# Optimization experiments

Hardware: AMD Instinct MI355X
Metric: run time of the kernel (lower is better)

Reference implementation:

```python
"""Hybrid bidirectional encoder block (Hymba-style parallel head groups).

One layer:
  h  = RMSNorm(x)
  [q_r | k_r | v_r | g_r | c_q | c_kv | k_rope] = h @ W_in      (single combined input projection)
  head group A: bidirectional multi-scale retention (chunkwise-recurrent form, one scan per direction,
                separate per-head decays per direction, GroupNorm per head, swish output gate)
  head group B: multi-head latent attention (low-rank q / kv latents, decoupled shared rotary key,
                per-head QK RMS norm, dense bidirectional softmax swept over 128-query blocks)
  x  = x + concat([A, B]) @ W_o
  x  = x + SwiGLU(RMSNorm(x))
Inputs: x (BATCH, SEQ, D_MODEL) float32, positions (BATCH, SEQ) int32, per-layer weights stacked on a
leading DEPTH axis. Output: (BATCH, SEQ, D_MODEL).
"""
import jax, jax.numpy as jnp
from jax import lax
import numpy as np

D_MODEL = 1024
BATCH = 16
SEQ = 4096
DEPTH = 1

RET_HEADS = 8
RET_HEAD_DIM = 64
RET_WIDTH = RET_HEADS * RET_HEAD_DIM
RET_CHUNK = 128
MLA_HEADS = 8
MLA_Q_RANK = 256
MLA_KV_RANK = 128
MLA_NOPE_DIM = 64
MLA_ROPE_DIM = 32
MLA_QK_DIM = MLA_NOPE_DIM + MLA_ROPE_DIM
MLA_V_DIM = 64
MLA_WIDTH = MLA_HEADS * MLA_V_DIM
Q_BLOCK = 128
MIX_WIDTH = RET_WIDTH + MLA_WIDTH
IN_WIDTH = 4 * RET_WIDTH + MLA_Q_RANK + MLA_KV_RANK + MLA_ROPE_DIM
D_FF = -(-8 * D_MODEL // (3 * 256)) * 256
ROPE_BASE = 10000.0
EPS = 1e-6
GN_EPS = 1e-5


def rms_norm(x, g, eps=EPS):
    xf = x.astype(jnp.float32)
    y = xf * lax.rsqrt(jnp.mean(xf * xf, axis=-1, keepdims=True) + eps)
    return (y * g.astype(jnp.float32)).astype(x.dtype)


def rotary(x, positions):
    half = x.shape[-1] // 2
    inv_freq = ROPE_BASE ** (-jnp.arange(half, dtype=jnp.float32) / half)
    ang = positions.astype(jnp.float32)[..., None] * inv_freq
    cos = jnp.cos(ang)[:, :, None, :]
    sin = jnp.sin(ang)[:, :, None, :]
    xf = x.astype(jnp.float32)
    x1, x2 = xf[..., :half], xf[..., half:]
    out = jnp.concatenate([x1 * cos - x2 * sin, x2 * cos + x1 * sin], axis=-1)
    return out.astype(x.dtype)


def retention_one_direction(q, k, v, log_gamma, strict):
    C = q.shape[3]
    idx = jnp.arange(C, dtype=jnp.float32)
    diff = idx[:, None] - idx[None, :]
    mask = (diff > 0) if strict else (diff >= 0)
    lg = log_gamma[:, None, None]
    decay = jnp.where(mask, jnp.exp(lg * jnp.where(mask, diff, 0.0)), 0.0)
    scores = jnp.einsum('bhncd,bhnmd->bhncm', q, k) * decay[None, :, None]
    inner = jnp.einsum('bhncm,bhnmd->bhncd', scores, v)
    zeta = jnp.exp(log_gamma[:, None] * (C - 1 - idx)[None, :])
    xi = jnp.exp(log_gamma[:, None] * (idx + 1)[None, :])
    chunk_kv = jnp.einsum('bhncd,bhnce->nbhde', k * zeta[None, :, None, :, None], v)
    chunk_decay = jnp.exp(log_gamma * C)[None, :, None, None]

    def step(state, kv):
        return state * chunk_decay + kv, state

    _, prev = lax.scan(step, jnp.zeros_like(chunk_kv[0]), chunk_kv)
    cross = jnp.einsum('bhncd,nbhde->bhnce', q, prev) * xi[None, :, None, :, None]
    return inner + cross


def retention_mixer(q, k, v, g, positions, logit_fwd, logit_bwd):
    B, S, _ = q.shape
    n_chunks = S // RET_CHUNK

    def heads(t):
        return t.reshape(B, S, RET_HEADS, RET_HEAD_DIM)

    qh = rotary(heads(q), positions).astype(jnp.float32)
    kh = rotary(heads(k), positions).astype(jnp.float32) * (RET_HEAD_DIM ** -0.5)
    vh = heads(v).astype(jnp.float32)

    def chunked(t):
        return t.transpose(0, 2, 1, 3).reshape(B, RET_HEADS, n_chunks, RET_CHUNK, RET_HEAD_DIM)

    lg_f = jax.nn.log_sigmoid(logit_fwd.astype(jnp.float32))
    lg_b = jax.nn.log_sigmoid(logit_bwd.astype(jnp.float32))
    o_f = retention_one_direction(chunked(qh), chunked(kh), chunked(vh), lg_f, strict=False)
    o_b = retention_one_direction(chunked(jnp.flip(qh, 1)), chunked(jnp.flip(kh, 1)),
                                  chunked(jnp.flip(vh, 1)), lg_b, strict=True)
    o = (o_f.reshape(B, RET_HEADS, S, RET_HEAD_DIM)
         + jnp.flip(o_b.reshape(B, RET_HEADS, S, RET_HEAD_DIM), axis=2))
    mu = jnp.mean(o, axis=-1, keepdims=True)
    var = jnp.mean(jnp.square(o - mu), axis=-1, keepdims=True)
    o = (o - mu) * lax.rsqrt(var + GN_EPS)
    o = o.transpose(0, 2, 1, 3).reshape(B, S, RET_WIDTH)
    return (jax.nn.silu(g.astype(jnp.float32)) * o).astype(g.dtype)


def mla_mixer(c_q, c_kv, k_rope, positions, q_a_norm_g, w_uq, kv_a_norm_g, w_ukv, q_norm_g, k_norm_g):
    B, S, _ = c_q.shape
    q = (rms_norm(c_q, q_a_norm_g) @ w_uq).reshape(B, S, MLA_HEADS, MLA_QK_DIM)
    kv = (rms_norm(c_kv, kv_a_norm_g) @ w_ukv).reshape(B, S, MLA_HEADS, MLA_NOPE_DIM + MLA_V_DIM)
    k_nope, v = kv[..., :MLA_NOPE_DIM], kv[..., MLA_NOPE_DIM:]
    k_pe = jnp.broadcast_to(k_rope[:, :, None, :], (B, S, MLA_HEADS, MLA_ROPE_DIM))
    k = jnp.concatenate([k_nope, k_pe], axis=-1)
    q = rms_norm(q, q_norm_g)
    k = rms_norm(k, k_norm_g)
    q = jnp.concatenate([q[..., :MLA_NOPE_DIM], rotary(q[..., MLA_NOPE_DIM:], positions)], axis=-1)
    k = jnp.concatenate([k[..., :MLA_NOPE_DIM], rotary(k[..., MLA_NOPE_DIM:], positions)], axis=-1)
    scale = MLA_QK_DIM ** -0.5
    n_blocks = S // Q_BLOCK
    q_blocks = q.reshape(B, n_blocks, Q_BLOCK, MLA_HEADS, MLA_QK_DIM).transpose(1, 0, 2, 3, 4)

    def attend(qb):
        s = jnp.einsum('bqhd,bkhd->bhqk', qb, k).astype(jnp.float32) * scale
        p = jax.nn.softmax(s, axis=-1)
        return jnp.einsum('bhqk,bkhd->bqhd', p.astype(v.dtype), v)

    o = lax.map(attend, q_blocks)
    return o.transpose(1, 0, 2, 3, 4).reshape(B, S, MLA_WIDTH)


def swiglu(h, w_gate, w_up, w_down):
    a = jax.nn.silu((h @ w_gate).astype(jnp.float32)).astype(h.dtype)
    return (a * (h @ w_up)) @ w_down


def setup_inputs(seed: int = 0) -> dict:
    key = jax.random.key(seed)
    ks = jax.random.split(key, 20)
    f32 = jnp.float32

    def w(k, shape, fan_in):
        return jax.random.normal(k, shape, f32) * (fan_in ** -0.5)

    def gain(k, shape):
        return jnp.ones(shape, f32) + 0.01 * jax.random.normal(k, shape, f32)

    base_logit = jnp.asarray(np.log(2.0 ** (5 + np.arange(RET_HEADS)) - 1.0), dtype=f32)
    x = jax.random.normal(ks[0], (BATCH, SEQ, D_MODEL), f32)
    offset = jax.random.randint(ks[1], (BATCH, 1), 0, 1024, dtype=jnp.int32)
    positions = (jnp.arange(SEQ, dtype=jnp.int32)[None, :] + offset).astype(jnp.int32)
    return {
        'x': x,
        'positions': positions,
        'norm1_g': gain(ks[2], (DEPTH, D_MODEL)),
        'w_in': w(ks[3], (DEPTH, D_MODEL, IN_WIDTH), D_MODEL),
        'ret_decay_logit_fwd': base_logit[None] + 0.1 * jax.random.normal(ks[4], (DEPTH, RET_HEADS), f32),
        'ret_decay_logit_bwd': base_logit[None] + 0.1 * jax.random.normal(ks[5], (DEPTH, RET_HEADS), f32),
        'q_a_norm_g': gain(ks[6], (DEPTH, MLA_Q_RANK)),
        'w_uq': w(ks[7], (DEPTH, MLA_Q_RANK, MLA_HEADS * MLA_QK_DIM), MLA_Q_RANK),
        'kv_a_norm_g': gain(ks[8], (DEPTH, MLA_KV_RANK)),
        'w_ukv': w(ks[9], (DEPTH, MLA_KV_RANK, MLA_HEADS * (MLA_NOPE_DIM + MLA_V_DIM)), MLA_KV_RANK),
        'q_norm_g': gain(ks[10], (DEPTH, MLA_QK_DIM)),
        'k_norm_g': gain(ks[11], (DEPTH, MLA_QK_DIM)),
        'w_o': w(ks[12], (DEPTH, MIX_WIDTH, D_MODEL), MIX_WIDTH),
        'norm2_g': gain(ks[13], (DEPTH, D_MODEL)),
        'w_gate': w(ks[14], (DEPTH, D_MODEL, D_FF), D_MODEL),
        'w_up': w(ks[15], (DEPTH, D_MODEL, D_FF), D_MODEL),
        'w_down': w(ks[16], (DEPTH, D_FF, D_MODEL), D_FF),
    }


def reference(x, positions, norm1_g, w_in, ret_decay_logit_fwd, ret_decay_logit_bwd, q_a_norm_g, w_uq,
              kv_a_norm_g, w_ukv, q_norm_g, k_norm_g, w_o, norm2_g, w_gate, w_up, w_down):
    split_points = [RET_WIDTH, 2 * RET_WIDTH, 3 * RET_WIDTH, 4 * RET_WIDTH,
                    4 * RET_WIDTH + MLA_Q_RANK, 4 * RET_WIDTH + MLA_Q_RANK + MLA_KV_RANK]
    for layer in range(DEPTH):
        h = rms_norm(x, norm1_g[layer])
        proj = h @ w_in[layer]
        q_r, k_r, v_r, g_r, c_q, c_kv, k_rope = jnp.split(proj, split_points, axis=-1)
        y_ret = retention_mixer(q_r, k_r, v_r, g_r, positions,
                                ret_decay_logit_fwd[layer], ret_decay_logit_bwd[layer])
        y_mla = mla_mixer(c_q, c_kv, k_rope, positions, q_a_norm_g[layer], w_uq[layer],
                          kv_a_norm_g[layer], w_ukv[layer], q_norm_g[layer], k_norm_g[layer])
        x = x + jnp.concatenate([y_ret, y_mla], axis=-1) @ w_o[layer]
        x = x + swiglu(rms_norm(x, norm2_g[layer]), w_gate[layer], w_up[layer], w_down[layer])
    return x
```

## Files before the change

### kernel.hip

```cpp
#include <hip/hip_runtime.h>
#include <hip/hip_cooperative_groups.h>
#include <cstdio>
#include <cstdint>
#include <cmath>
namespace cg = cooperative_groups;
namespace pg8 {
#define PG8_LAS __attribute__((address_space(3)))
typedef unsigned short bf16_t;
typedef short bf16x8 __attribute__((ext_vector_type(8)));
typedef float f32x4 __attribute__((ext_vector_type(4)));
typedef unsigned u32x4 __attribute__((ext_vector_type(4)));
constexpr int BM = 256, BK = 64, HALF = 128, HTB = HALF * BK * 2  , STAGE_BYTES = 8 * HTB, NXCD = 8, WGM = 8;

__host__ __device__ __forceinline__ int lds_byte(int r, int c) { const int st = (r >> 4) * 2 + (c >> 5), rr = r & 15, cc = c & 31, ob = rr * 64 + cc * 2; return st * 1024 + (ob ^ (((ob >> 9) & 1) << 5)); }
__host__ __device__ __forceinline__ void stage_rc(int b, int& R, int& C) { const int st = b / 1024, sb = b % 1024, swz = sb ^ (((sb >> 9) & 1) << 5); R = (st >> 1) * 16 + swz / 64; C = (st & 1) * 32 + (swz % 64) / 2; }
__host__ __device__ __forceinline__ int perm32(int rho) { const int n = rho >> 4, i = rho & 15; return 8 * (i >> 2) + 4 * n + (i & 3); }

struct Unit { int pm, pn; };
struct Gemm { const bf16_t* A; const bf16_t* Bt; int M, N, K; };

struct StaticOrder {
    int nM, nN, nwg, G, c;
    __host__ __device__ void init(int M, int N, int G_, int c_) { nM = M / BM; nN = N / BM; nwg = nM * nN; G = G_; c = c_; }
    __host__ __device__ bool next(int i, Unit& u) const {
        const long L = (long)i * G + c; if (L >= nwg) return false;
        int wgid = (int)L; { const int q = nwg / NXCD, r = nwg % NXCD, xcd = wgid % NXCD, off = wgid / NXCD; wgid = (xcd < r ? xcd * (q + 1) : r * (q + 1) + (xcd - r) * q) + off; }
        const int nig = WGM * nN, gid = wgid / nig, fm = gid * WGM, gsz = (nM - fm) < WGM ? (nM - fm) : WGM;
        u.pm = fm + ((wgid % nig) % gsz); u.pn = (wgid % nig) / gsz; return true;
    }
    __device__ __forceinline__ void a_ready(const Unit&) const {}
    __device__ __forceinline__ void done(const Unit&) const {}
};

__device__ __forceinline__ unsigned cvt_pk_bf16(float lo, float hi) { unsigned r; asm volatile("v_cvt_pk_bf16_f32 %0, %1, %2" : "=v"(r) : "v"(lo), "v"(hi)); return r; }
typedef float f32x2 __attribute__((ext_vector_type(2)));
__device__ __forceinline__ f32x2 gelu_pk(f32x2 v) {
    const f32x2 av = __builtin_elementwise_abs(v), d = av * 0.2316418882f + 1.0f;
    f32x2 t; t.x = __builtin_amdgcn_rcpf(d.x); t.y = __builtin_amdgcn_rcpf(d.y);
    f32x2 q = t * 0.5307027145f + (-0.7265760135f); q = q * t + 0.7107068705f; q = q * t + (-0.142248368f); q = q * t + 0.127414796f; q = q * t;
    const f32x2 s = (v * v) * (-0.72134752044f);
    f32x2 e; e.x = __builtin_amdgcn_exp2f(s.x); e.y = __builtin_amdgcn_exp2f(s.y);
    const f32x2 m = v * (q * e), r = v - m;
    f32x2 o; o.x = v.x < 0.f ? m.x : r.x; o.y = v.y < 0.f ? m.y : r.y; return o;
}

template <int ACT  > struct EpiBf16 {
    static constexpr bool PERM = true, AFTER_DRAIN = false; static_assert(ACT == 0 || ACT == 1, "EpiBf16: ACT is 0 (none) or 1 (gelu_pk)");
    bf16_t* O; int ldc; const float* bias; int split_cols; size_t split_stride; float scale0;
    __device__ __forceinline__ void operator()(const f32x4 (&acc)[2][2][4][2], const Unit& u, int wr, int wc, int fr, int fq) const {
        const int row0 = u.pm * BM + wr * 64 + fr; int colt = u.pn * BM; bf16_t* base = O;
        float sc = 1.f; if (split_cols) { const int t = colt / split_cols; base += (size_t)t * split_stride; colt -= t * split_cols; if (t == 0) sc = scale0; }
        const int col0 = colt + wc * 32 + 8 * fq, bcol0 = u.pn * BM + wc * 32 + 8 * fq;
        f32x4 bv[2][2];
#pragma unroll
        for (int bj = 0; bj < 2; ++bj)
#pragma unroll
            for (int n = 0; n < 2; ++n) bv[bj][n] = bias ? *(const f32x4*)(bias + bcol0 + bj * HALF + 4 * n) : (f32x4){0.f, 0.f, 0.f, 0.f};
#pragma unroll
        for (int ai = 0; ai < 2; ++ai)
#pragma unroll
            for (int m = 0; m < 4; ++m) { bf16_t* rowp = base + (size_t)(row0 + ai * HALF + m * 16) * ldc + col0;
#pragma unroll
                for (int bj = 0; bj < 2; ++bj) { f32x4 v0 = acc[ai][bj][m][0] + bv[bj][0], v1 = acc[ai][bj][m][1] + bv[bj][1];
                    if (ACT == 1) { f32x2 a = gelu_pk((f32x2){v0[0], v0[1]}), b = gelu_pk((f32x2){v0[2], v0[3]}), c = gelu_pk((f32x2){v1[0], v1[1]}), d = gelu_pk((f32x2){v1[2], v1[3]});
                        v0 = (f32x4){a.x, a.y, b.x, b.y}; v1 = (f32x4){c.x, c.y, d.x, d.y}; }
                    v0 = v0 * sc; v1 = v1 * sc; u32x4 w; w.x = cvt_pk_bf16(v0[0], v0[1]); w.y = cvt_pk_bf16(v0[2], v0[3]); w.z = cvt_pk_bf16(v1[0], v1[1]); w.w = cvt_pk_bf16(v1[2], v1[3]);
                    *(u32x4*)(rowp + bj * HALF) = w; } }
    }
};
typedef unsigned u32x2 __attribute__((ext_vector_type(2)));
struct EpiResid {
    static constexpr bool PERM = false, AFTER_DRAIN = false; static constexpr int LANE_T = 0;
    const float* base; float* out; bf16_t* xb; float* ssq; int ldc;
    __device__ __forceinline__ void operator()(const f32x4 (&acc)[2][2][4][2], const Unit& u, int wr, int wc, int fr, int fq) const {
        const int col0 = u.pn * BM + wc * 32 + 4 * fq;
#pragma unroll
        for (int ai = 0; ai < 2; ++ai)
#pragma unroll
            for (int m = 0; m < 4; ++m) { const int r = u.pm * BM + ai * HALF + wr * 64 + m * 16 + fr; const size_t off = (size_t)r * ldc + col0; float s = 0.f;
#pragma unroll
                for (int bj = 0; bj < 2; ++bj)
#pragma unroll
                    for (int n = 0; n < 2; ++n) { const f32x4 bs = *(const f32x4*)(base + off + bj * HALF + n * 16); const f32x4 o = bs + acc[ai][bj][m][n];
                        *(f32x4*)(out + off + bj * HALF + n * 16) = o; u32x2 w; w.x = cvt_pk_bf16(o[0], o[1]); w.y = cvt_pk_bf16(o[2], o[3]);
                        *(u32x2*)(xb + off + bj * HALF + n * 16) = w; s += (o[0] * o[0] + o[1] * o[1]) + (o[2] * o[2] + o[3] * o[3]); }
                s += __shfl_xor(s, 16); s += __shfl_xor(s, 32);
                if (fq == 0) ssq[(size_t)r * 16 + u.pn * 4 + wc] = s; }
    }
};
struct EpiSwiGLU {
    static constexpr bool PERM = true, AFTER_DRAIN = false; static constexpr int LANE_T = 0;
    bf16_t* O; int ldc; const float* ssq; float inv_d, eps;
    __device__ __forceinline__ void operator()(const f32x4 (&acc)[2][2][4][2], const Unit& u, int wr, int wc, int fr, int fq) const {
        const int col0 = u.pn * HALF + wc * 32 + 8 * fq;
#pragma unroll
        for (int ai = 0; ai < 2; ++ai)
#pragma unroll
            for (int m = 0; m < 4; ++m) { const int r = u.pm * BM + ai * HALF + wr * 64 + m * 16 + fr;
                const f32x4* sp = (const f32x4*)(ssq + (size_t)r * 16); const f32x4 a = sp[0], b = sp[1], c = sp[2], d = sp[3];
                const float ss = ((a[0] + a[1]) + (a[2] + a[3])) + ((b[0] + b[1]) + (b[2] + b[3])) + ((c[0] + c[1]) + (c[2] + c[3])) + ((d[0] + d[1]) + (d[2] + d[3]));
                const float rstd = 1.0f / sqrtf(ss * inv_d + eps);
                float v[8];
#pragma unroll
                for (int n = 0; n < 2; ++n)
#pragma unroll
                    for (int e = 0; e < 4; ++e) { const float g = acc[ai][0][m][n][e] * rstd, up = acc[ai][1][m][n][e] * rstd;
                        const float sg = g * __builtin_amdgcn_rcpf(1.0f + __builtin_amdgcn_exp2f(-1.4426950408889634f * g)); v[n * 4 + e] = sg * up; }
                u32x4 w; w.x = cvt_pk_bf16(v[0], v[1]); w.y = cvt_pk_bf16(v[2], v[3]); w.z = cvt_pk_bf16(v[4], v[5]); w.w = cvt_pk_bf16(v[6], v[7]);
                *(u32x4*)(O + (size_t)r * ldc + col0) = w; }
    }
};
struct EpiAccOut {
    static constexpr bool PERM = false, AFTER_DRAIN = false; static constexpr int LANE_T = 0;
    float* out; int ldc;
    __device__ __forceinline__ void operator()(const f32x4 (&acc)[2][2][4][2], const Unit& u, int wr, int wc, int fr, int fq) const {
        const int col0 = u.pn * BM + wc * 32 + 4 * fq;
#pragma unroll
        for (int ai = 0; ai < 2; ++ai)
#pragma unroll
            for (int m = 0; m < 4; ++m) { float* rowp = out + (size_t)(u.pm * BM + ai * HALF + wr * 64 + m * 16 + fr) * ldc + col0;
#pragma unroll
                for (int bj = 0; bj < 2; ++bj)
#pragma unroll
                    for (int n = 0; n < 2; ++n) { const f32x4 bs = *(const f32x4*)(rowp + bj * HALF + n * 16); *(f32x4*)(rowp + bj * HALF + n * 16) = bs + acc[ai][bj][m][n]; } }
    }
};

struct EpiProj {
    static constexpr bool PERM = true, AFTER_DRAIN = false; static constexpr int LANE_T = 0;
    bf16_t* O; int ldc; const float* rot;
    __device__ __forceinline__ void operator()(const f32x4 (&acc)[2][2][4][2], const Unit& u, int wr, int wc, int fr, int fq) const {
        const int row0 = u.pm * BM + wr * 64 + fr;
        if (u.pn < 4) {
            const float ksc = (u.pn >= 2) ? 0.125f : 1.0f; const int col_lo = u.pn * BM + wc * 64 + 8 * fq;
#pragma unroll
            for (int ai = 0; ai < 2; ++ai)
#pragma unroll
                for (int m = 0; m < 4; ++m) { const int r = row0 + ai * HALF + m * 16; const f32x4* rp = (const f32x4*)(rot + ((size_t)r * 32 + 8 * fq) * 2); bf16_t* rowp = O + (size_t)r * ldc + col_lo;
                    const f32x4 c0 = rp[0], c1 = rp[1], c2 = rp[2], c3 = rp[3];
                    const f32x4 a0 = acc[ai][0][m][0], a1 = acc[ai][0][m][1], b0 = acc[ai][1][m][0], b1 = acc[ai][1][m][1];
                    float lo[8], hi[8];
                    lo[0] = a0[0] * c0[0] - b0[0] * c0[1]; hi[0] = b0[0] * c0[0] + a0[0] * c0[1]; lo[1] = a0[1] * c0[2] - b0[1] * c0[3]; hi[1] = b0[1] * c0[2] + a0[1] * c0[3];
                    lo[2] = a0[2] * c1[0] - b0[2] * c1[1]; hi[2] = b0[2] * c1[0] + a0[2] * c1[1]; lo[3] = a0[3] * c1[2] - b0[3] * c1[3]; hi[3] = b0[3] * c1[2] + a0[3] * c1[3];
                    lo[4] = a1[0] * c2[0] - b1[0] * c2[1]; hi[4] = b1[0] * c2[0] + a1[0] * c2[1]; lo[5] = a1[1] * c2[2] - b1[1] * c2[3]; hi[5] = b1[1] * c2[2] + a1[1] * c2[3];
                    lo[6] = a1[2] * c3[0] - b1[2] * c3[1]; hi[6] = b1[2] * c3[0] + a1[2] * c3[1]; lo[7] = a1[3] * c3[2] - b1[3] * c3[3]; hi[7] = b1[3] * c3[2] + a1[3] * c3[3];
                    u32x4 w; w.x = cvt_pk_bf16(lo[0] * ksc, lo[1] * ksc); w.y = cvt_pk_bf16(lo[2] * ksc, lo[3] * ksc); w.z = cvt_pk_bf16(lo[4] * ksc, lo[5] * ksc); w.w = cvt_pk_bf16(lo[6] * ksc, lo[7] * ksc);
                    *(u32x4*)rowp = w;
                    w.x = cvt_pk_bf16(hi[0] * ksc, hi[1] * ksc); w.y = cvt_pk_bf16(hi[2] * ksc, hi[3] * ksc); w.z = cvt_pk_bf16(hi[4] * ksc, hi[5] * ksc); w.w = cvt_pk_bf16(hi[6] * ksc, hi[7] * ksc);
                    *(u32x4*)(rowp + 32) = w; }
        } else {
            const int col0 = u.pn * BM + wc * 32 + 8 * fq;
#pragma unroll
            for (int ai = 0; ai < 2; ++ai)
#pragma unroll
                for (int m = 0; m < 4; ++m) { bf16_t* rowp = O + (size_t)(row0 + ai * HALF + m * 16) * ldc + col0;
#pragma unroll
                    for (int bj = 0; bj < 2; ++bj) { const f32x4 v0 = acc[ai][bj][m][0], v1 = acc[ai][bj][m][1];
                        u32x4 w; w.x = cvt_pk_bf16(v0[0], v0[1]); w.y = cvt_pk_bf16(v0[2], v0[3]); w.z = cvt_pk_bf16(v1[0], v1[1]); w.w = cvt_pk_bf16(v1[2], v1[3]);
                        *(u32x4*)(rowp + bj * HALF) = w; } }
        }
    }
};

#define PG8_FENCE() asm volatile("" ::: "memory")
struct EpiResid2 {
    static constexpr bool PERM = false, AFTER_DRAIN = false; static constexpr int LANE_T = 0;
    const float* base; bf16_t* xb; float* ssq; int ldc;
    __device__ __forceinline__ void operator()(const f32x4 (&acc)[2][2][4][2], const Unit& u, int wr, int wc, int fr, int fq) const {
        const int col0 = u.pn * BM + wc * 32 + 4 * fq; const int rowb = u.pm * BM + wr * 64 + fr;
        f32x4 b0[4], b1[4], b2[4];
#define PG8_R2_LOAD(B, g) do { const float* p_ = base + (size_t)(rowb + ((g) >> 2) * HALF + ((g) & 3) * 16) * ldc + col0; B[0] = *(const f32x4*)(p_); B[1] = *(const f32x4*)(p_ + 16); B[2] = *(const f32x4*)(p_ + HALF); B[3] = *(const f32x4*)(p_ + HALF + 16); } while (0)
#define PG8_R2_PROC(B, g) do { const int ai_ = (g) >> 2, m_ = (g) & 3; const int r_ = rowb + ai_ * HALF + m_ * 16; bf16_t* q_ = xb + (size_t)r_ * ldc + col0; float s_ = 0.f; \
            _Pragma("unroll") for (int bj = 0; bj < 2; ++bj) _Pragma("unroll") for (int n = 0; n < 2; ++n) { const f32x4 o = B[bj * 2 + n] + acc[ai_][bj][m_][n]; \
                u32x2 w; w.x = cvt_pk_bf16(o[0], o[1]); w.y = cvt_pk_bf16(o[2], o[3]); *(u32x2*)(q_ + bj * HALF + n * 16) = w; s_ += (o[0] * o[0] + o[1] * o[1]) + (o[2] * o[2] + o[3] * o[3]); } \
            s_ += __shfl_xor(s_, 16); s_ += __shfl_xor(s_, 32); if (fq == 0) ssq[(size_t)r_ * 16 + u.pn * 4 + wc] = s_; } while (0)
        PG8_R2_LOAD(b0, 0); PG8_R2_LOAD(b1, 1); PG8_FENCE();
        PG8_R2_LOAD(b2, 2); PG8_FENCE(); PG8_R2_PROC(b0, 0); PG8_FENCE();
        PG8_R2_LOAD(b0, 3); PG8_FENCE(); PG8_R2_PROC(b1, 1); PG8_FENCE();
        PG8_R2_LOAD(b1, 4); PG8_FENCE(); PG8_R2_PROC(b2, 2); PG8_FENCE();
        PG8_R2_LOAD(b2, 5); PG8_FENCE(); PG8_R2_PROC(b0, 3); PG8_FENCE();
        PG8_R2_LOAD(b0, 6); PG8_FENCE(); PG8_R2_PROC(b1, 4); PG8_FENCE();
        PG8_R2_LOAD(b1, 7); PG8_FENCE(); PG8_R2_PROC(b2, 5); PG8_FENCE();
        PG8_R2_PROC(b0, 6); PG8_FENCE(); PG8_R2_PROC(b1, 7);
#undef PG8_R2_LOAD
#undef PG8_R2_PROC
    }
};
struct EpiSwiGLU2 {
    static constexpr bool PERM = true, AFTER_DRAIN = false; static constexpr int LANE_T = 0;
    bf16_t* O; int ldc; const float* rstd;
    __device__ __forceinline__ void operator()(const f32x4 (&acc)[2][2][4][2], const Unit& u, int wr, int wc, int fr, int fq) const {
        const int col0 = u.pn * HALF + wc * 32 + 8 * fq; const int rowb = u.pm * BM + wr * 64 + fr;
        float rs[8];
#pragma unroll
        for (int g = 0; g < 8; ++g) rs[g] = rstd[rowb + (g >> 2) * HALF + (g & 3) * 16];
        PG8_FENCE();
#pragma unroll
        for (int g = 0; g < 8; ++g) { const int ai = g >> 2, m = g & 3; const float r_ = rs[g], c1 = -1.4426950408889634f * r_, r2 = r_ * r_; float v[8];
#pragma unroll
            for (int n = 0; n < 2; ++n)
#pragma unroll
                for (int e = 0; e < 4; ++e) { const float gt = acc[ai][0][m][n][e], up = acc[ai][1][m][n][e];
                    v[n * 4 + e] = (gt * up) * (r2 * __builtin_amdgcn_rcpf(1.0f + __builtin_amdgcn_exp2f(gt * c1))); }
            u32x4 w; w.x = cvt_pk_bf16(v[0], v[1]); w.y = cvt_pk_bf16(v[2], v[3]); w.z = cvt_pk_bf16(v[4], v[5]); w.w = cvt_pk_bf16(v[6], v[7]);
            *(u32x4*)(O + (size_t)(rowb + ai * HALF + m * 16) * ldc + col0) = w; }
    }
};
struct EpiOut2 {
    static constexpr bool PERM = false, AFTER_DRAIN = false; static constexpr int LANE_T = 0;
    const bf16_t* xb; float* out; int ldc;
    __device__ __forceinline__ void operator()(const f32x4 (&acc)[2][2][4][2], const Unit& u, int wr, int wc, int fr, int fq) const {
        const int col0 = u.pn * BM + wc * 32 + 4 * fq; const int rowb = u.pm * BM + wr * 64 + fr;
        u32x2 xr[8][4];
#pragma unroll
        for (int g = 0; g < 8; ++g) { const bf16_t* p_ = xb + (size_t)(rowb + (g >> 2) * HALF + (g & 3) * 16) * ldc + col0;
            xr[g][0] = *(const u32x2*)(p_); xr[g][1] = *(const u32x2*)(p_ + 16); xr[g][2] = *(const u32x2*)(p_ + HALF); xr[g][3] = *(const u32x2*)(p_ + HALF + 16); }
        PG8_FENCE();
#pragma unroll
        for (int g = 0; g < 8; ++g) { const int ai = g >> 2, m = g & 3; float* q_ = out + (size_t)(rowb + ai * HALF + m * 16) * ldc + col0;
#pragma unroll
            for (int bj = 0; bj < 2; ++bj)
#pragma unroll
                for (int n = 0; n < 2; ++n) { const u32x2 w = xr[g][bj * 2 + n]; f32x4 b;
                    b[0] = __builtin_bit_cast(float, w.x << 16); b[1] = __builtin_bit_cast(float, w.x & 0xffff0000u); b[2] = __builtin_bit_cast(float, w.y << 16); b[3] = __builtin_bit_cast(float, w.y & 0xffff0000u);
                    *(f32x4*)(q_ + bj * HALF + n * 16) = b + acc[ai][bj][m][n]; } }
    }
};
struct EpiProj2 {
    static constexpr bool PERM = true, AFTER_DRAIN = false; static constexpr int LANE_T = 0;
    bf16_t* O; int ldc; const float* rot;
    __device__ __forceinline__ void operator()(const f32x4 (&acc)[2][2][4][2], const Unit& u, int wr, int wc, int fr, int fq) const {
        const int row0 = u.pm * BM + wr * 64 + fr;
        if (u.pn < 4) {
            const float ksc = (u.pn >= 2) ? 0.125f : 1.0f; const int col_lo = u.pn * BM + wc * 64 + 8 * fq;
            f32x4 c0_[4], c1_[4], c2_[4];
#define PG8_P2_LOAD(C, g) do { const f32x4* rp_ = (const f32x4*)(rot + ((size_t)(row0 + ((g) >> 2) * HALF + ((g) & 3) * 16) * 32 + 8 * fq) * 2); C[0] = rp_[0]; C[1] = rp_[1]; C[2] = rp_[2]; C[3] = rp_[3]; } while (0)
#define PG8_P2_PROC(C, g) do { const int ai_ = (g) >> 2, m_ = (g) & 3; bf16_t* rowp = O + (size_t)(row0 + ai_ * HALF + m_ * 16) * ldc + col_lo; \
                const f32x4 a0 = acc[ai_][0][m_][0], a1 = acc[ai_][0][m_][1], b0 = acc[ai_][1][m_][0], b1 = acc[ai_][1][m_][1]; float lo[8], hi[8]; \
                lo[0] = a0[0] * C[0][0] - b0[0] * C[0][1]; hi[0] = b0[0] * C[0][0] + a0[0] * C[0][1]; lo[1] = a0[1] * C[0][2] - b0[1] * C[0][3]; hi[1] = b0[1] * C[0][2] + a0[1] * C[0][3]; \
                lo[2] = a0[2] * C[1][0] - b0[2] * C[1][1]; hi[2] = b0[2] * C[1][0] + a0[2] * C[1][1]; lo[3] = a0[3] * C[1][2] - b0[3] * C[1][3]; hi[3] = b0[3] * C[1][2] + a0[3] * C[1][3]; \
                lo[4] = a1[0] * C[2][0] - b1[0] * C[2][1]; hi[4] = b1[0] * C[2][0] + a1[0] * C[2][1]; lo[5] = a1[1] * C[2][2] - b1[1] * C[2][3]; hi[5] = b1[1] * C[2][2] + a1[1] * C[2][3]; \
                lo[6] = a1[2] * C[3][0] - b1[2] * C[3][1]; hi[6] = b1[2] * C[3][0] + a1[2] * C[3][1]; lo[7] = a1[3] * C[3][2] - b1[3] * C[3][3]; hi[7] = b1[3] * C[3][2] + a1[3] * C[3][3]; \
                u32x4 w; w.x = cvt_pk_bf16(lo[0] * ksc, lo[1] * ksc); w.y = cvt_pk_bf16(lo[2] * ksc, lo[3] * ksc); w.z = cvt_pk_bf16(lo[4] * ksc, lo[5] * ksc); w.w = cvt_pk_bf16(lo[6] * ksc, lo[7] * ksc); \
                *(u32x4*)rowp = w; \
                w.x = cvt_pk_bf16(hi[0] * ksc, hi[1] * ksc); w.y = cvt_pk_bf16(hi[2] * ksc, hi[3] * ksc); w.z = cvt_pk_bf16(hi[4] * ksc, hi[5] * ksc); w.w = cvt_pk_bf16(hi[6] * ksc, hi[7] * ksc); \
                *(u32x4*)(rowp + 32) = w; } while (0)
            PG8_P2_LOAD(c0_, 0); PG8_P2_LOAD(c1_, 1); PG8_FENCE();
            PG8_P2_LOAD(c2_, 2); PG8_FENCE(); PG8_P2_PROC(c0_, 0); PG8_FENCE();
            PG8_P2_LOAD(c0_, 3); PG8_FENCE(); PG8_P2_PROC(c1_, 1); PG8_FENCE();
            PG8_P2_LOAD(c1_, 4); PG8_FENCE(); PG8_P2_PROC(c2_, 2); PG8_FENCE();
            PG8_P2_LOAD(c2_, 5); PG8_FENCE(); PG8_P2_PROC(c0_, 3); PG8_FENCE();
            PG8_P2_LOAD(c0_, 6); PG8_FENCE(); PG8_P2_PROC(c1_, 4); PG8_FENCE();
            PG8_P2_LOAD(c1_, 7); PG8_FENCE(); PG8_P2_PROC(c2_, 5); PG8_FENCE();
            PG8_P2_PROC(c0_, 6); PG8_FENCE(); PG8_P2_PROC(c1_, 7);
#undef PG8_P2_LOAD
#undef PG8_P2_PROC
        } else {
            const int col0 = u.pn * BM + wc * 32 + 8 * fq;
#pragma unroll
            for (int ai = 0; ai < 2; ++ai)
#pragma unroll
                for (int m = 0; m < 4; ++m) { bf16_t* rowp = O + (size_t)(row0 + ai * HALF + m * 16) * ldc + col0;
#pragma unroll
                    for (int bj = 0; bj < 2; ++bj) { const f32x4 v0 = acc[ai][bj][m][0], v1 = acc[ai][bj][m][1];
                        u32x4 w; w.x = cvt_pk_bf16(v0[0], v0[1]); w.y = cvt_pk_bf16(v0[2], v0[3]); w.z = cvt_pk_bf16(v1[0], v1[1]); w.w = cvt_pk_bf16(v1[2], v1[3]);
                        *(u32x4*)(rowp + bj * HALF) = w; } }
        }
    }
};

__device__ __forceinline__ float oct_sum(float v) {
    v += __int_as_float(__builtin_amdgcn_update_dpp(0, __float_as_int(v), 0xB1, 0xf, 0xf, false));
    v += __int_as_float(__builtin_amdgcn_update_dpp(0, __float_as_int(v), 0x4E, 0xf, 0xf, false));
    v += __int_as_float(__builtin_amdgcn_update_dpp(0, __float_as_int(v), 0x141, 0xf, 0xf, false));
    return v;
}
struct EpiOut5 {
    static constexpr bool PERM = false, AFTER_DRAIN = false; static constexpr int LANE_T = 2;
    const bf16_t* xb; float* out; int ldc;
    __device__ __forceinline__ void operator()(const f32x4 (&acc)[2][2][4][2], const Unit& u, int wr, int wc, int rr, int c) const {
        const int col0 = u.pn * BM + wc * 32 + 4 * c; const int rowb = u.pm * BM + wr * 64 + rr;
        u32x2 xr[8][4];
#pragma unroll
        for (int g = 0; g < 8; ++g) { const bf16_t* p_ = xb + (size_t)(rowb + (g >> 2) * HALF + (g & 3) * 16) * ldc + col0;
            xr[g][0] = *(const u32x2*)(p_); xr[g][1] = *(const u32x2*)(p_ + 8 * (size_t)ldc); xr[g][2] = *(const u32x2*)(p_ + HALF); xr[g][3] = *(const u32x2*)(p_ + 8 * (size_t)ldc + HALF); }
        PG8_FENCE();
#pragma unroll
        for (int g = 0; g < 8; ++g) { const int ai = g >> 2, m = g & 3; float* q_ = out + (size_t)(rowb + ai * HALF + m * 16) * ldc + col0;
#pragma unroll
            for (int bj = 0; bj < 2; ++bj)
#pragma unroll
                for (int I = 0; I < 2; ++I) { const u32x2 w = xr[g][bj * 2 + I]; f32x4 b;
                    b[0] = __builtin_bit_cast(float, w.x << 16); b[1] = __builtin_bit_cast(float, w.x & 0xffff0000u); b[2] = __builtin_bit_cast(float, w.y << 16); b[3] = __builtin_bit_cast(float, w.y & 0xffff0000u);
                    *(f32x4*)(q_ + (size_t)(8 * I) * ldc + bj * HALF) = b + acc[ai][bj][m][I]; } }
    }
};
struct EpiResid5 {
    static constexpr bool PERM = false, AFTER_DRAIN = false; static constexpr int LANE_T = 2;
    const float* base; bf16_t* xb; float* ssq; int ldc;
    __device__ __forceinline__ void operator()(const f32x4 (&acc)[2][2][4][2], const Unit& u, int wr, int wc, int rr, int c) const {
        const int col0 = u.pn * BM + wc * 32 + 4 * c; const int rowb = u.pm * BM + wr * 64 + rr;
        f32x4 b0[4], b1[4], b2[4];
#define PG8_R5_LOAD(B, g) do { const float* p_ = base + (size_t)(rowb + ((g) >> 2) * HALF + ((g) & 3) * 16) * ldc + col0; B[0] = *(const f32x4*)(p_); B[1] = *(const f32x4*)(p_ + 8 * (size_t)ldc); B[2] = *(const f32x4*)(p_ + HALF); B[3] = *(const f32x4*)(p_ + 8 * (size_t)ldc + HALF); } while (0)
#define PG8_R5_PROC(B, g) do { const int ai_ = (g) >> 2, m_ = (g) & 3; const int r_ = rowb + ai_ * HALF + m_ * 16; bf16_t* q_ = xb + (size_t)r_ * ldc + col0; \
            _Pragma("unroll") for (int I = 0; I < 2; ++I) { float s_ = 0.f; \
                _Pragma("unroll") for (int bj = 0; bj < 2; ++bj) { const f32x4 o = B[bj * 2 + I] + acc[ai_][bj][m_][I]; \
                    u32x2 w; w.x = cvt_pk_bf16(o[0], o[1]); w.y = cvt_pk_bf16(o[2], o[3]); *(u32x2*)(q_ + (size_t)(8 * I) * ldc + bj * HALF) = w; s_ += (o[0] * o[0] + o[1] * o[1]) + (o[2] * o[2] + o[3] * o[3]); } \
                s_ = oct_sum(s_); if (c == 0) ssq[(size_t)(r_ + 8 * I) * 16 + u.pn * 4 + wc] = s_; } } while (0)
        PG8_R5_LOAD(b0, 0); PG8_R5_LOAD(b1, 1); PG8_FENCE();
        PG8_R5_LOAD(b2, 2); PG8_FENCE(); PG8_R5_PROC(b0, 0); PG8_FENCE();
        PG8_R5_LOAD(b0, 3); PG8_FENCE(); PG8_R5_PROC(b1, 1); PG8_FENCE();
        PG8_R5_LOAD(b1, 4); PG8_FENCE(); PG8_R5_PROC(b2, 2); PG8_FENCE();
        PG8_R5_LOAD(b2, 5); PG8_FENCE(); PG8_R5_PROC(b0, 3); PG8_FENCE();
        PG8_R5_LOAD(b0, 6); PG8_FENCE(); PG8_R5_PROC(b1, 4); PG8_FENCE();
        PG8_R5_LOAD(b1, 7); PG8_FENCE(); PG8_R5_PROC(b2, 5); PG8_FENCE();
        PG8_R5_PROC(b0, 6); PG8_FENCE(); PG8_R5_PROC(b1, 7);
#undef PG8_R5_LOAD
#undef PG8_R5_PROC
    }
};

struct EpiProj3 {
    static constexpr bool PERM = true, AFTER_DRAIN = false; static constexpr int LANE_T = 0;
    bf16_t* O; int ldc; const int* pos;
    __device__ __forceinline__ void operator()(const f32x4 (&acc)[2][2][4][2], const Unit& u, int wr, int wc, int fr, int fq) const {
        const int row0 = u.pm * BM + wr * 64 + fr;
        if (u.pn < 4) {
            const float ksc = (u.pn >= 2) ? 0.125f : 1.0f; const int col_lo = u.pn * BM + wc * 64 + 8 * fq;
            f32x4 c0_[4], c1_[4], c2_[4];
            float inv[8]; int pp[8];
#pragma unroll
            for (int jj = 0; jj < 8; ++jj) inv[jj] = __builtin_amdgcn_exp2f(-(float)(8 * fq + jj) * (13.287712379549449f / 32.0f));
#pragma unroll
            for (int g = 0; g < 8; ++g) pp[g] = pos[row0 + (g >> 2) * HALF + (g & 3) * 16];
            PG8_FENCE();
#define PG8_P2_LOAD(C, g) do { const float p_ = (float)pp[g]; _Pragma("unroll") for (int jj = 0; jj < 8; ++jj) { const float ang_ = p_ * inv[jj]; const float rev_ = ang_ * 0.15915494f; \
                const float x_ = __builtin_amdgcn_fractf(rev_) + (__builtin_fmaf(ang_, 0.15915494f, -rev_) + ang_ * 6.4206383e-9f);     \
                C[jj >> 1][(jj & 1) * 2] = __builtin_amdgcn_cosf(x_); C[jj >> 1][(jj & 1) * 2 + 1] = __builtin_amdgcn_sinf(x_); } } while (0)
#define PG8_P2_PROC(C, g) do { const int ai_ = (g) >> 2, m_ = (g) & 3; bf16_t* rowp = O + (size_t)(row0 + ai_ * HALF + m_ * 16) * ldc + col_lo; \
                const f32x4 a0 = acc[ai_][0][m_][0], a1 = acc[ai_][0][m_][1], b0 = acc[ai_][1][m_][0], b1 = acc[ai_][1][m_][1]; float lo[8], hi[8]; \
                lo[0] = a0[0] * C[0][0] - b0[0] * C[0][1]; hi[0] = b0[0] * C[0][0] + a0[0] * C[0][1]; lo[1] = a0[1] * C[0][2] - b0[1] * C[0][3]; hi[1] = b0[1] * C[0][2] + a0[1] * C[0][3]; \
                lo[2] = a0[2] * C[1][0] - b0[2] * C[1][1]; hi[2] = b0[2] * C[1][0] + a0[2] * C[1][1]; lo[3] = a0[3] * C[1][2] - b0[3] * C[1][3]; hi[3] = b0[3] * C[1][2] + a0[3] * C[1][3]; \
                lo[4] = a1[0] * C[2][0] - b1[0] * C[2][1]; hi[4] = b1[0] * C[2][0] + a1[0] * C[2][1]; lo[5] = a1[1] * C[2][2] - b1[1] * C[2][3]; hi[5] = b1[1] * C[2][2] + a1[1] * C[2][3]; \
                lo[6] = a1[2] * C[3][0] - b1[2] * C[3][1]; hi[6] = b1[2] * C[3][0] + a1[2] * C[3][1]; lo[7] = a1[3] * C[3][2] - b1[3] * C[3][3]; hi[7] = b1[3] * C[3][2] + a1[3] * C[3][3]; \
                u32x4 w; w.x = cvt_pk_bf16(lo[0] * ksc, lo[1] * ksc); w.y = cvt_pk_bf16(lo[2] * ksc, lo[3] * ksc); w.z = cvt_pk_bf16(lo[4] * ksc, lo[5] * ksc); w.w = cvt_pk_bf16(lo[6] * ksc, lo[7] * ksc); \
                *(u32x4*)rowp = w; \
                w.x = cvt_pk_bf16(hi[0] * ksc, hi[1] * ksc); w.y = cvt_pk_bf16(hi[2] * ksc, hi[3] * ksc); w.z = cvt_pk_bf16(hi[4] * ksc, hi[5] * ksc); w.w = cvt_pk_bf16(hi[6] * ksc, hi[7] * ksc); \
                *(u32x4*)(rowp + 32) = w; } while (0)
            PG8_P2_LOAD(c0_, 0); PG8_P2_LOAD(c1_, 1); PG8_FENCE();
            PG8_P2_LOAD(c2_, 2); PG8_FENCE(); PG8_P2_PROC(c0_, 0); PG8_FENCE();
            PG8_P2_LOAD(c0_, 3); PG8_FENCE(); PG8_P2_PROC(c1_, 1); PG8_FENCE();
            PG8_P2_LOAD(c1_, 4); PG8_FENCE(); PG8_P2_PROC(c2_, 2); PG8_FENCE();
            PG8_P2_LOAD(c2_, 5); PG8_FENCE(); PG8_P2_PROC(c0_, 3); PG8_FENCE();
            PG8_P2_LOAD(c0_, 6); PG8_FENCE(); PG8_P2_PROC(c1_, 4); PG8_FENCE();
            PG8_P2_LOAD(c1_, 7); PG8_FENCE(); PG8_P2_PROC(c2_, 5); PG8_FENCE();
            PG8_P2_PROC(c0_, 6); PG8_FENCE(); PG8_P2_PROC(c1_, 7);
#undef PG8_P2_LOAD
#undef PG8_P2_PROC
        } else {
            const int col0 = u.pn * BM + wc * 32 + 8 * fq;
#pragma unroll
            for (int ai = 0; ai < 2; ++ai)
#pragma unroll
                for (int m = 0; m < 4; ++m) { bf16_t* rowp = O + (size_t)(row0 + ai * HALF + m * 16) * ldc + col0;
#pragma unroll
                    for (int bj = 0; bj < 2; ++bj) { const f32x4 v0 = acc[ai][bj][m][0], v1 = acc[ai][bj][m][1];
                        u32x4 w; w.x = cvt_pk_bf16(v0[0], v0[1]); w.y = cvt_pk_bf16(v0[2], v0[3]); w.z = cvt_pk_bf16(v1[0], v1[1]); w.w = cvt_pk_bf16(v1[2], v1[3]);
                        *(u32x4*)(rowp + bj * HALF) = w; } }
        }
    }
};

__device__ __forceinline__ void lane_exchange(f32x4 (&acc)[2][2][4][2], int lane) {
    const bool hi_ = (lane & 8) != 0; const int rr_ = lane >> 3, c_ = lane & 7; const int pa = (rr_ + 8 * (c_ >> 2) + 16 * (c_ & 3)) << 2;
#pragma unroll
    for (int a = 0; a < 2; ++a)
#pragma unroll
        for (int b = 0; b < 2; ++b)
#pragma unroll
            for (int m = 0; m < 4; ++m)
#pragma unroll
                for (int e = 0; e < 4; ++e) { const float a0 = acc[a][b][m][0][e], a1 = acc[a][b][m][1][e]; const float snd = hi_ ? a0 : a1;
                    const float rcv = __int_as_float(__builtin_amdgcn_update_dpp(0, __float_as_int(snd), 0x128, 0xf, 0xf, false));
                    const float d0 = hi_ ? rcv : a0, d1 = hi_ ? a1 : rcv;
                    acc[a][b][m][0][e] = __int_as_float(__builtin_amdgcn_ds_bpermute(pa, __float_as_int(d0))); acc[a][b][m][1][e] = __int_as_float(__builtin_amdgcn_ds_bpermute(pa, __float_as_int(d1))); }
}
struct EpiOut6 {
    static constexpr bool PERM = false, AFTER_DRAIN = false; static constexpr int LANE_T = 3;
    const bf16_t* xb; float* out; int ldc;
    __device__ __forceinline__ void run(f32x4 (&acc)[2][2][4][2], const Unit& u, int wr, int wc, int lane) const {
        const int rr = lane >> 3, c = lane & 7;
        const int col0 = u.pn * BM + wc * 32 + 4 * c; const int rowb = u.pm * BM + wr * 64 + rr;
        u32x2 xr[8][4];
#pragma unroll
        for (int g = 0; g < 8; ++g) { const bf16_t* p_ = xb + (size_t)(rowb + (g >> 2) * HALF + (g & 3) * 16) * ldc + col0;
            xr[g][0] = *(const u32x2*)(p_); xr[g][1] = *(const u32x2*)(p_ + 8 * (size_t)ldc); xr[g][2] = *(const u32x2*)(p_ + HALF); xr[g][3] = *(const u32x2*)(p_ + 8 * (size_t)ldc + HALF); }
        PG8_FENCE();
        lane_exchange(acc, lane);
        PG8_FENCE();
#pragma unroll
        for (int g = 0; g < 8; ++g) { const int ai = g >> 2, m = g & 3; float* q_ = out + (size_t)(rowb + ai * HALF + m * 16) * ldc + col0;
#pragma unroll
            for (int bj = 0; bj < 2; ++bj)
#pragma unroll
                for (int I = 0; I < 2; ++I) { const u32x2 w = xr[g][bj * 2 + I]; f32x4 b;
                    b[0] = __builtin_bit_cast(float, w.x << 16); b[1] = __builtin_bit_cast(float, w.x & 0xffff0000u); b[2] = __builtin_bit_cast(float, w.y << 16); b[3] = __builtin_bit_cast(float, w.y & 0xffff0000u);
                    *(f32x4*)(q_ + (size_t)(8 * I) * ldc + bj * HALF) = b + acc[ai][bj][m][I]; } }
    }
};
struct EpiResid6 {
    static constexpr bool PERM = false, AFTER_DRAIN = false; static constexpr int LANE_T = 3;
    const float* base; bf16_t* xb; float* ssq; int ldc;
    __device__ __forceinline__ void run(f32x4 (&acc)[2][2][4][2], const Unit& u, int wr, int wc, int lane) const {
        const int rr = lane >> 3, c = lane & 7;
        const int col0 = u.pn * BM + wc * 32 + 4 * c; const int rowb = u.pm * BM + wr * 64 + rr;
        f32x4 b0[4], b1[4], b2[4];
#define PG8_R5_LOAD(B, g) do { const float* p_ = base + (size_t)(rowb + ((g) >> 2) * HALF + ((g) & 3) * 16) * ldc + col0; B[0] = *(const f32x4*)(p_); B[1] = *(const f32x4*)(p_ + 8 * (size_t)ldc); B[2] = *(const f32x4*)(p_ + HALF); B[3] = *(const f32x4*)(p_ + 8 * (size_t)ldc + HALF); } while (0)
#define PG8_R5_PROC(B, g) do { const int ai_ = (g) >> 2, m_ = (g) & 3; const int r_ = rowb + ai_ * HALF + m_ * 16; bf16_t* q_ = xb + (size_t)r_ * ldc + col0; \
            _Pragma("unroll") for (int I = 0; I < 2; ++I) { float s_ = 0.f; \
                _Pragma("unroll") for (int bj = 0; bj < 2; ++bj) { const f32x4 o = B[bj * 2 + I] + acc[ai_][bj][m_][I]; \
                    u32x2 w; w.x = cvt_pk_bf16(o[0], o[1]); w.y = cvt_pk_bf16(o[2], o[3]); *(u32x2*)(q_ + (size_t)(8 * I) * ldc + bj * HALF) = w; s_ += (o[0] * o[0] + o[1] * o[1]) + (o[2] * o[2] + o[3] * o[3]); } \
                s_ = oct_sum(s_); if (c == 0) ssq[(size_t)(r_ + 8 * I) * 16 + u.pn * 4 + wc] = s_; } } while (0)
        PG8_R5_LOAD(b0, 0); PG8_R5_LOAD(b1, 1); PG8_FENCE();
        lane_exchange(acc, lane);
        PG8_FENCE(); PG8_R5_LOAD(b2, 2); PG8_FENCE(); PG8_R5_PROC(b0, 0); PG8_FENCE();
        PG8_R5_LOAD(b0, 3); PG8_FENCE(); PG8_R5_PROC(b1, 1); PG8_FENCE();
        PG8_R5_LOAD(b1, 4); PG8_FENCE(); PG8_R5_PROC(b2, 2); PG8_FENCE();
        PG8_R5_LOAD(b2, 5); PG8_FENCE(); PG8_R5_PROC(b0, 3); PG8_FENCE();
        PG8_R5_LOAD(b0, 6); PG8_FENCE(); PG8_R5_PROC(b1, 4); PG8_FENCE();
        PG8_R5_LOAD(b1, 7); PG8_FENCE(); PG8_R5_PROC(b2, 5); PG8_FENCE();
        PG8_R5_PROC(b0, 6); PG8_FENCE(); PG8_R5_PROC(b1, 7);
#undef PG8_R5_LOAD
#undef PG8_R5_PROC
    }
};

struct EpiSwiGLU2N {
    static constexpr bool PERM = true, AFTER_DRAIN = false; static constexpr int LANE_T = 0;
    bf16_t* O; int ldc; const float* rstd;
    __device__ __forceinline__ void operator()(const f32x4 (&acc)[2][2][4][2], const Unit& u, int wr, int wc, int fr, int fq) const {
        const int col0 = u.pn * HALF + wc * 32 + 8 * fq; const int rowb = u.pm * BM + wr * 64 + fr;
        float rs[8];
#pragma unroll
        for (int g = 0; g < 8; ++g) rs[g] = rstd[rowb + (g >> 2) * HALF + (g & 3) * 16];
        PG8_FENCE();
#pragma unroll
        for (int g = 0; g < 8; ++g) { const int ai = g >> 2, m = g & 3; const float r_ = rs[g], c1 = -1.4426950408889634f * r_, r2 = r_ * r_; float v[8];
#pragma unroll
            for (int n = 0; n < 2; ++n)
#pragma unroll
                for (int e = 0; e < 4; ++e) { const float gt = acc[ai][0][m][n][e], up = acc[ai][1][m][n][e];
                    v[n * 4 + e] = (gt * up) * (r2 * __builtin_amdgcn_rcpf(1.0f + __builtin_amdgcn_exp2f(gt * c1))); }
            u32x4 w; w.x = cvt_pk_bf16(v[0], v[1]); w.y = cvt_pk_bf16(v[2], v[3]); w.z = cvt_pk_bf16(v[4], v[5]); w.w = cvt_pk_bf16(v[6], v[7]);
            __builtin_nontemporal_store(w, (u32x4*)(O + (size_t)(rowb + ai * HALF + m * 16) * ldc + col0)); }
    }
};
struct EpiProj3N {
    static constexpr bool PERM = true, AFTER_DRAIN = false; static constexpr int LANE_T = 0;
    bf16_t* O; int ldc; const int* pos;
    __device__ __forceinline__ void operator()(const f32x4 (&acc)[2][2][4][2], const Unit& u, int wr, int wc, int fr, int fq) const {
        const int row0 = u.pm * BM + wr * 64 + fr;
        if (u.pn < 4) {
            const float ksc = (u.pn >= 2) ? 0.125f : 1.0f; const int col_lo = u.pn * BM + wc * 64 + 8 * fq;
            f32x4 c0_[4], c1_[4], c2_[4];
            float inv[8]; int pp[8];
#pragma unroll
            for (int jj = 0; jj < 8; ++jj) inv[jj] = __builtin_amdgcn_exp2f(-(float)(8 * fq + jj) * (13.287712379549449f / 32.0f));
#pragma unroll
            for (int g = 0; g < 8; ++g) pp[g] = pos[row0 + (g >> 2) * HALF + (g & 3) * 16];
            PG8_FENCE();
#define PG8_P2_LOAD(C, g) do { const float p_ = (float)pp[g]; _Pragma("unroll") for (int jj = 0; jj < 8; ++jj) { const float ang_ = p_ * inv[jj]; const float rev_ = ang_ * 0.15915494f; \
                const float x_ = __builtin_amdgcn_fractf(rev_) + (__builtin_fmaf(ang_, 0.15915494f, -rev_) + ang_ * 6.4206383e-9f);     \
                C[jj >> 1][(jj & 1) * 2] = __builtin_amdgcn_cosf(x_); C[jj >> 1][(jj & 1) * 2 + 1] = __builtin_amdgcn_sinf(x_); } } while (0)
#define PG8_P2_PROC(C, g) do { const int ai_ = (g) >> 2, m_ = (g) & 3; bf16_t* rowp = O + (size_t)(row0 + ai_ * HALF + m_ * 16) * ldc + col_lo; \
                const f32x4 a0 = acc[ai_][0][m_][0], a1 = acc[ai_][0][m_][1], b0 = acc[ai_][1][m_][0], b1 = acc[ai_][1][m_][1]; float lo[8], hi[8]; \
                lo[0] = a0[0] * C[0][0] - b0[0] * C[0][1]; hi[0] = b0[0] * C[0][0] + a0[0] * C[0][1]; lo[1] = a0[1] * C[0][2] - b0[1] * C[0][3]; hi[1] = b0[1] * C[0][2] + a0[1] * C[0][3]; \
                lo[2] = a0[2] * C[1][0] - b0[2] * C[1][1]; hi[2] = b0[2] * C[1][0] + a0[2] * C[1][1]; lo[3] = a0[3] * C[1][2] - b0[3] * C[1][3]; hi[3] = b0[3] * C[1][2] + a0[3] * C[1][3]; \
                lo[4] = a1[0] * C[2][0] - b1[0] * C[2][1]; hi[4] = b1[0] * C[2][0] + a1[0] * C[2][1]; lo[5] = a1[1] * C[2][2] - b1[1] * C[2][3]; hi[5] = b1[1] * C[2][2] + a1[1] * C[2][3]; \
                lo[6] = a1[2] * C[3][0] - b1[2] * C[3][1]; hi[6] = b1[2] * C[3][0] + a1[2] * C[3][1]; lo[7] = a1[3] * C[3][2] - b1[3] * C[3][3]; hi[7] = b1[3] * C[3][2] + a1[3] * C[3][3]; \
                u32x4 w; w.x = cvt_pk_bf16(lo[0] * ksc, lo[1] * ksc); w.y = cvt_pk_bf16(lo[2] * ksc, lo[3] * ksc); w.z = cvt_pk_bf16(lo[4] * ksc, lo[5] * ksc); w.w = cvt_pk_bf16(lo[6] * ksc, lo[7] * ksc); \
                __builtin_nontemporal_store(w, (u32x4*)rowp); \
                w.x = cvt_pk_bf16(hi[0] * ksc, hi[1] * ksc); w.y = cvt_pk_bf16(hi[2] * ksc, hi[3] * ksc); w.z = cvt_pk_bf16(hi[4] * ksc, hi[5] * ksc); w.w = cvt_pk_bf16(hi[6] * ksc, hi[7] * ksc); \
                __builtin_nontemporal_store(w, (u32x4*)(rowp + 32)); } while (0)
            PG8_P2_LOAD(c0_, 0); PG8_P2_LOAD(c1_, 1); PG8_FENCE();
            PG8_P2_LOAD(c2_, 2); PG8_FENCE(); PG8_P2_PROC(c0_, 0); PG8_FENCE();
            PG8_P2_LOAD(c0_, 3); PG8_FENCE(); PG8_P2_PROC(c1_, 1); PG8_FENCE();
            PG8_P2_LOAD(c1_, 4); PG8_FENCE(); PG8_P2_PROC(c2_, 2); PG8_FENCE();
            PG8_P2_LOAD(c2_, 5); PG8_FENCE(); PG8_P2_PROC(c0_, 3); PG8_FENCE();
            PG8_P2_LOAD(c0_, 6); PG8_FENCE(); PG8_P2_PROC(c1_, 4); PG8_FENCE();
            PG8_P2_LOAD(c1_, 7); PG8_FENCE(); PG8_P2_PROC(c2_, 5); PG8_FENCE();
            PG8_P2_PROC(c0_, 6); PG8_FENCE(); PG8_P2_PROC(c1_, 7);
#undef PG8_P2_LOAD
#undef PG8_P2_PROC
        } else {
            const int col0 = u.pn * BM + wc * 32 + 8 * fq;
#pragma unroll
            for (int ai = 0; ai < 2; ++ai)
#pragma unroll
                for (int m = 0; m < 4; ++m) { bf16_t* rowp = O + (size_t)(row0 + ai * HALF + m * 16) * ldc + col0;
#pragma unroll
                    for (int bj = 0; bj < 2; ++bj) { const f32x4 v0 = acc[ai][bj][m][0], v1 = acc[ai][bj][m][1];
                        u32x4 w; w.x = cvt_pk_bf16(v0[0], v0[1]); w.y = cvt_pk_bf16(v0[2], v0[3]); w.z = cvt_pk_bf16(v1[0], v1[1]); w.w = cvt_pk_bf16(v1[2], v1[3]);
                        __builtin_nontemporal_store(w, (u32x4*)(rowp + bj * HALF)); } }
        }
    }
};

struct EpiOut6N {
    static constexpr bool PERM = false, AFTER_DRAIN = false; static constexpr int LANE_T = 3;
    const bf16_t* xb; float* out; int ldc;
    __device__ __forceinline__ void run(f32x4 (&acc)[2][2][4][2], const Unit& u, int wr, int wc, int lane) const {
        const int rr = lane >> 3, c = lane & 7;
        const int col0 = u.pn * BM + wc * 32 + 4 * c; const int rowb = u.pm * BM + wr * 64 + rr;
        u32x2 xr[8][4];
#pragma unroll
        for (int g = 0; g < 8; ++g) { const bf16_t* p_ = xb + (size_t)(rowb + (g >> 2) * HALF + (g & 3) * 16) * ldc + col0;
            xr[g][0] = *(const u32x2*)(p_); xr[g][1] = *(const u32x2*)(p_ + 8 * (size_t)ldc); xr[g][2] = *(const u32x2*)(p_ + HALF); xr[g][3] = *(const u32x2*)(p_ + 8 * (size_t)ldc + HALF); }
        PG8_FENCE();
        lane_exchange(acc, lane);
        PG8_FENCE();
#pragma unroll
        for (int g = 0; g < 8; ++g) { const int ai = g >> 2, m = g & 3; float* q_ = out + (size_t)(rowb + ai * HALF + m * 16) * ldc + col0;
#pragma unroll
            for (int bj = 0; bj < 2; ++bj)
#pragma unroll
                for (int I = 0; I < 2; ++I) { const u32x2 w = xr[g][bj * 2 + I]; f32x4 b;
                    b[0] = __builtin_bit_cast(float, w.x << 16); b[1] = __builtin_bit_cast(float, w.x & 0xffff0000u); b[2] = __builtin_bit_cast(float, w.y << 16); b[3] = __builtin_bit_cast(float, w.y & 0xffff0000u);
                    __builtin_nontemporal_store(b + acc[ai][bj][m][I], (f32x4*)(q_ + (size_t)(8 * I) * ldc + bj * HALF)); } }
    }
};

struct EpiOut6L {
    static constexpr bool PERM = false, AFTER_DRAIN = false; static constexpr int LANE_T = 3;
    const bf16_t* xb; float* out; int ldc;
    __device__ __forceinline__ void run(f32x4 (&acc)[2][2][4][2], const Unit& u, int wr, int wc, int lane) const {
        const int rr = lane >> 3, c = lane & 7;
        const int col0 = u.pn * BM + wc * 32 + 4 * c; const int rowb = u.pm * BM + wr * 64 + rr;
        u32x2 xr[8][4];
#pragma unroll
        for (int g = 0; g < 8; ++g) { const bf16_t* p_ = xb + (size_t)(rowb + (g >> 2) * HALF + (g & 3) * 16) * ldc + col0;
            xr[g][0] = __builtin_nontemporal_load((const u32x2*)(p_)); xr[g][1] = __builtin_nontemporal_load((const u32x2*)(p_ + 8 * (size_t)ldc)); xr[g][2] = __builtin_nontemporal_load((const u32x2*)(p_ + HALF)); xr[g][3] = __builtin_nontemporal_load((const u32x2*)(p_ + 8 * (size_t)ldc + HALF)); }
        PG8_FENCE();
        lane_exchange(acc, lane);
        PG8_FENCE();
#pragma unroll
        for (int g = 0; g < 8; ++g) { const int ai = g >> 2, m = g & 3; float* q_ = out + (size_t)(rowb + ai * HALF + m * 16) * ldc + col0;
#pragma unroll
            for (int bj = 0; bj < 2; ++bj)
#pragma unroll
                for (int I = 0; I < 2; ++I) { const u32x2 w = xr[g][bj * 2 + I]; f32x4 b;
                    b[0] = __builtin_bit_cast(float, w.x << 16); b[1] = __builtin_bit_cast(float, w.x & 0xffff0000u); b[2] = __builtin_bit_cast(float, w.y << 16); b[3] = __builtin_bit_cast(float, w.y & 0xffff0000u);
                    *(f32x4*)(q_ + (size_t)(8 * I) * ldc + bj * HALF) = b + acc[ai][bj][m][I]; } }
    }
};
struct EpiResid6L {
    static constexpr bool PERM = false, AFTER_DRAIN = false; static constexpr int LANE_T = 3;
    const float* base; bf16_t* xb; float* ssq; int ldc;
    __device__ __forceinline__ void run(f32x4 (&acc)[2][2][4][2], const Unit& u, int wr, int wc, int lane) const {
        const int rr = lane >> 3, c = lane & 7;
        const int col0 = u.pn * BM + wc * 32 + 4 * c; const int rowb = u.pm * BM + wr * 64 + rr;
        f32x4 b0[4], b1[4], b2[4];
#define PG8_R5_LOAD(B, g) do { const float* p_ = base + (size_t)(rowb + ((g) >> 2) * HALF + ((g) & 3) * 16) * ldc + col0; B[0] = __builtin_nontemporal_load((const f32x4*)(p_)); B[1] = __builtin_nontemporal_load((const f32x4*)(p_ + 8 * (size_t)ldc)); B[2] = __builtin_nontemporal_load((const f32x4*)(p_ + HALF)); B[3] = __builtin_nontemporal_load((const f32x4*)(p_ + 8 * (size_t)ldc + HALF)); } while (0)
#define PG8_R5_PROC(B, g) do { const int ai_ = (g) >> 2, m_ = (g) & 3; const int r_ = rowb + ai_ * HALF + m_ * 16; bf16_t* q_ = xb + (size_t)r_ * ldc + col0; \
            _Pragma("unroll") for (int I = 0; I < 2; ++I) { float s_ = 0.f; \
                _Pragma("unroll") for (int bj = 0; bj < 2; ++bj) { const f32x4 o = B[bj * 2 + I] + acc[ai_][bj][m_][I]; \
                    u32x2 w; w.x = cvt_pk_bf16(o[0], o[1]); w.y = cvt_pk_bf16(o[2], o[3]); *(u32x2*)(q_ + (size_t)(8 * I) * ldc + bj * HALF) = w; s_ += (o[0] * o[0] + o[1] * o[1]) + (o[2] * o[2] + o[3] * o[3]); } \
                s_ = oct_sum(s_); if (c == 0) ssq[(size_t)(r_ + 8 * I) * 16 + u.pn * 4 + wc] = s_; } } while (0)
        PG8_R5_LOAD(b0, 0); PG8_R5_LOAD(b1, 1); PG8_FENCE();
        lane_exchange(acc, lane);
        PG8_FENCE(); PG8_R5_LOAD(b2, 2); PG8_FENCE(); PG8_R5_PROC(b0, 0); PG8_FENCE();
        PG8_R5_LOAD(b0, 3); PG8_FENCE(); PG8_R5_PROC(b1, 1); PG8_FENCE();
        PG8_R5_LOAD(b1, 4); PG8_FENCE(); PG8_R5_PROC(b2, 2); PG8_FENCE();
        PG8_R5_LOAD(b2, 5); PG8_FENCE(); PG8_R5_PROC(b0, 3); PG8_FENCE();
        PG8_R5_LOAD(b0, 6); PG8_FENCE(); PG8_R5_PROC(b1, 4); PG8_FENCE();
        PG8_R5_LOAD(b1, 7); PG8_FENCE(); PG8_R5_PROC(b2, 5); PG8_FENCE();
        PG8_R5_PROC(b0, 6); PG8_FENCE(); PG8_R5_PROC(b1, 7);
#undef PG8_R5_LOAD
#undef PG8_R5_PROC
    }
};

struct EpiResid7 {
    static constexpr bool PERM = false, AFTER_DRAIN = false; static constexpr int LANE_T = 3;
    const float* base; bf16_t* xb; float* ssq; int ldc;
    __device__ __forceinline__ void run(f32x4 (&acc)[2][2][4][2], const Unit& u, int wr, int wc, int lane) const {
        const int rr = lane >> 3, c = lane & 7;
        const int col0 = u.pn * BM + wc * 32 + 4 * c; const int rowb = u.pm * BM + wr * 64 + rr;
        f32x4 b0[4], b1[4], b2[4];
        float k0_ = 0.f, k1_ = 0.f;
#define PG8_R5_LOAD(B, g) do { const float* p_ = base + (size_t)(rowb + ((g) >> 2) * HALF + ((g) & 3) * 16) * ldc + col0; B[0] = __builtin_nontemporal_load((const f32x4*)(p_)); B[1] = __builtin_nontemporal_load((const f32x4*)(p_ + 8 * (size_t)ldc)); B[2] = __builtin_nontemporal_load((const f32x4*)(p_ + HALF)); B[3] = __builtin_nontemporal_load((const f32x4*)(p_ + 8 * (size_t)ldc + HALF)); } while (0)
#define PG8_R5_PROC(B, g) do { const int ai_ = (g) >> 2, m_ = (g) & 3; const int r_ = rowb + ai_ * HALF + m_ * 16; bf16_t* q_ = xb + (size_t)r_ * ldc + col0; \
            _Pragma("unroll") for (int I = 0; I < 2; ++I) { float s_ = 0.f; \
                _Pragma("unroll") for (int bj = 0; bj < 2; ++bj) { const f32x4 o = B[bj * 2 + I] + acc[ai_][bj][m_][I]; \
                    u32x2 w; w.x = cvt_pk_bf16(o[0], o[1]); w.y = cvt_pk_bf16(o[2], o[3]); *(u32x2*)(q_ + (size_t)(8 * I) * ldc + bj * HALF) = w; s_ += (o[0] * o[0] + o[1] * o[1]) + (o[2] * o[2] + o[3] * o[3]); } \
                s_ = oct_sum(s_); if ((2 * (g) + I) < 8) { k0_ = (c == ((2 * (g) + I) & 7)) ? s_ : k0_; } else { k1_ = (c == ((2 * (g) + I) & 7)) ? s_ : k1_; } } } while (0)
        PG8_R5_LOAD(b0, 0); PG8_R5_LOAD(b1, 1); PG8_FENCE();
        lane_exchange(acc, lane);
        PG8_FENCE(); PG8_R5_LOAD(b2, 2); PG8_FENCE(); PG8_R5_PROC(b0, 0); PG8_FENCE();
        PG8_R5_LOAD(b0, 3); PG8_FENCE(); PG8_R5_PROC(b1, 1); PG8_FENCE();
        PG8_R5_LOAD(b1, 4); PG8_FENCE(); PG8_R5_PROC(b2, 2); PG8_FENCE();
        PG8_R5_LOAD(b2, 5); PG8_FENCE(); PG8_R5_PROC(b0, 3); PG8_FENCE();
        PG8_R5_LOAD(b0, 6); PG8_FENCE(); PG8_R5_PROC(b1, 4); PG8_FENCE();
        PG8_R5_LOAD(b1, 7); PG8_FENCE(); PG8_R5_PROC(b2, 5); PG8_FENCE();
        PG8_R5_PROC(b0, 6); PG8_FENCE(); PG8_R5_PROC(b1, 7);
        { const int rw_ = rowb + (c >> 1) * 16 + 8 * (c & 1); ssq[(size_t)rw_ * 16 + u.pn * 4 + wc] = k0_; ssq[(size_t)(rw_ + HALF) * 16 + u.pn * 4 + wc] = k1_; }
#undef PG8_R5_LOAD
#undef PG8_R5_PROC
    }
};

struct EpiProj4 {
    static constexpr bool PERM = true, AFTER_DRAIN = false; static constexpr int LANE_T = 0;
    bf16_t* O; int ldc; const int* pos;
    __device__ __forceinline__ void operator()(const f32x4 (&acc)[2][2][4][2], const Unit& u, int wr, int wc, int fr, int fq) const {
        const int row0 = u.pm * BM + wr * 64 + fr;
        if (u.pn < 4) {
            const float ksc = (u.pn >= 2) ? 0.125f : 1.0f; const int col_lo = u.pn * BM + wc * 64 + 8 * fq;
            f32x4 c0_[4], c1_[4], c2_[4];
            float inv[8]; int pp[8];
#pragma unroll
            for (int jj = 0; jj < 8; ++jj) inv[jj] = __builtin_amdgcn_exp2f(-(float)(8 * fq + jj) * (13.287712379549449f / 32.0f));
#pragma unroll
            for (int g = 0; g < 8; ++g) pp[g] = pos[row0 + (g >> 2) * HALF + (g & 3) * 16];
            PG8_FENCE();
#define PG8_P2_LOAD(C, g) do { const float p_ = (float)pp[g]; _Pragma("unroll") for (int jj = 0; jj < 8; ++jj) { const float ang_ = p_ * inv[jj]; const float rev_ = ang_ * 0.15915494f; \
                const float x_ = __builtin_amdgcn_fractf(rev_) + (__builtin_fmaf(ang_, 0.15915494f, -rev_) + ang_ * 6.4206383e-9f);     \
                C[jj >> 1][(jj & 1) * 2] = __builtin_amdgcn_cosf(x_); C[jj >> 1][(jj & 1) * 2 + 1] = __builtin_amdgcn_sinf(x_); } } while (0)
#define PG8_P2_PROC(C, g) do { const int ai_ = (g) >> 2, m_ = (g) & 3; bf16_t* rowp = O + (size_t)(row0 + ai_ * HALF + m_ * 16) * ldc + col_lo; \
                const f32x4 a0 = acc[ai_][0][m_][0], a1 = acc[ai_][0][m_][1], b0 = acc[ai_][1][m_][0], b1 = acc[ai_][1][m_][1]; float lo[8], hi[8]; \
                lo[0] = a0[0] * C[0][0] - b0[0] * C[0][1]; hi[0] = b0[0] * C[0][0] + a0[0] * C[0][1]; lo[1] = a0[1] * C[0][2] - b0[1] * C[0][3]; hi[1] = b0[1] * C[0][2] + a0[1] * C[0][3]; \
                lo[2] = a0[2] * C[1][0] - b0[2] * C[1][1]; hi[2] = b0[2] * C[1][0] + a0[2] * C[1][1]; lo[3] = a0[3] * C[1][2] - b0[3] * C[1][3]; hi[3] = b0[3] * C[1][2] + a0[3] * C[1][3]; \
                lo[4] = a1[0] * C[2][0] - b1[0] * C[2][1]; hi[4] = b1[0] * C[2][0] + a1[0] * C[2][1]; lo[5] = a1[1] * C[2][2] - b1[1] * C[2][3]; hi[5] = b1[1] * C[2][2] + a1[1] * C[2][3]; \
                lo[6] = a1[2] * C[3][0] - b1[2] * C[3][1]; hi[6] = b1[2] * C[3][0] + a1[2] * C[3][1]; lo[7] = a1[3] * C[3][2] - b1[3] * C[3][3]; hi[7] = b1[3] * C[3][2] + a1[3] * C[3][3]; \
                u32x4 w; w.x = cvt_pk_bf16(lo[0] * ksc, lo[1] * ksc); w.y = cvt_pk_bf16(lo[2] * ksc, lo[3] * ksc); w.z = cvt_pk_bf16(lo[4] * ksc, lo[5] * ksc); w.w = cvt_pk_bf16(lo[6] * ksc, lo[7] * ksc); \
                *(u32x4*)rowp = w; \
                w.x = cvt_pk_bf16(hi[0] * ksc, hi[1] * ksc); w.y = cvt_pk_bf16(hi[2] * ksc, hi[3] * ksc); w.z = cvt_pk_bf16(hi[4] * ksc, hi[5] * ksc); w.w = cvt_pk_bf16(hi[6] * ksc, hi[7] * ksc); \
                *(u32x4*)(rowp + 32) = w; } while (0)
            PG8_P2_LOAD(c0_, 0); PG8_P2_LOAD(c1_, 1); PG8_FENCE();
            PG8_P2_LOAD(c2_, 2); PG8_FENCE(); PG8_P2_PROC(c0_, 0); PG8_FENCE();
            PG8_P2_LOAD(c0_, 3); PG8_FENCE(); PG8_P2_PROC(c1_, 1); PG8_FENCE();
            PG8_P2_LOAD(c1_, 4); PG8_FENCE(); PG8_P2_PROC(c2_, 2); PG8_FENCE();
            PG8_P2_LOAD(c2_, 5); PG8_FENCE(); PG8_P2_PROC(c0_, 3); PG8_FENCE();
            PG8_P2_LOAD(c0_, 6); PG8_FENCE(); PG8_P2_PROC(c1_, 4); PG8_FENCE();
            PG8_P2_LOAD(c1_, 7); PG8_FENCE(); PG8_P2_PROC(c2_, 5); PG8_FENCE();
            PG8_P2_PROC(c0_, 6); PG8_FENCE(); PG8_P2_PROC(c1_, 7);
#undef PG8_P2_LOAD
#undef PG8_P2_PROC
        } else {
            const int col0 = u.pn * BM + wc * 32 + 8 * fq;
#pragma unroll
            for (int ai = 0; ai < 2; ++ai)
#pragma unroll
                for (int m = 0; m < 4; ++m) { bf16_t* rowp = O + (size_t)(row0 + ai * HALF + m * 16) * ldc + col0;
#pragma unroll
                    for (int bj = 0; bj < 2; ++bj) { const f32x4 v0 = acc[ai][bj][m][0], v1 = acc[ai][bj][m][1];
                        u32x4 w; w.x = cvt_pk_bf16(v0[0], v0[1]); w.y = cvt_pk_bf16(v0[2], v0[3]); w.z = cvt_pk_bf16(v1[0], v1[1]); w.w = cvt_pk_bf16(v1[2], v1[3]);
                        if (!(u.pn == 9 && bj == 1 && wc > 0)) *(u32x4*)(rowp + bj * HALF) = w; } }
        }
    }
};

struct EpiSwiGLU3 {
    static constexpr bool PERM = true, AFTER_DRAIN = false; static constexpr int LANE_T = 0;
    bf16_t* O; int ldc; const PG8_LAS int* plist; const PG8_LAS float* rtab;
    __device__ __forceinline__ void operator()(const f32x4 (&acc)[2][2][4][2], const Unit& u, int wr, int wc, int fr, int fq) const {
        const int col0 = u.pn * HALF + wc * 32 + 8 * fq; const int rowb = u.pm * BM + wr * 64 + fr;
        int slot = 0; { const int n = plist[0]; for (int k = 1; k < n; ++k) if (plist[1 + k] == u.pm) slot = k; }
        const PG8_LAS float* rp = rtab + slot * 256 + wr * 64 + fr;
        float rs[8];
#pragma unroll
        for (int g = 0; g < 8; ++g) rs[g] = rp[(g >> 2) * HALF + (g & 3) * 16];
#pragma unroll
        for (int g = 0; g < 8; ++g) { const int ai = g >> 2, m = g & 3; const float r_ = rs[g], c1 = -1.4426950408889634f * r_, r2 = r_ * r_; float v[8];
#pragma unroll
            for (int n = 0; n < 2; ++n)
#pragma unroll
                for (int e = 0; e < 4; ++e) { const float gt = acc[ai][0][m][n][e], up = acc[ai][1][m][n][e];
                    v[n * 4 + e] = (gt * up) * (r2 * __builtin_amdgcn_rcpf(1.0f + __builtin_amdgcn_exp2f(gt * c1))); }
            u32x4 w; w.x = cvt_pk_bf16(v[0], v[1]); w.y = cvt_pk_bf16(v[2], v[3]); w.z = cvt_pk_bf16(v[4], v[5]); w.w = cvt_pk_bf16(v[6], v[7]);
            __builtin_nontemporal_store(w, (u32x4*)(O + (size_t)(rowb + ai * HALF + m * 16) * ldc + col0)); }
    }
};
template <class Epi, class Sched, bool ALIGN_EPI = false, bool SP2 = false>
__device__ __forceinline__ void gemm_phase(PG8_LAS unsigned char* lds, const Gemm g, const Sched& S, const Epi& E) {
    int tid_ = threadIdx.x; asm volatile("" : "+v"(tid_));
    const int tid = tid_, wid = __builtin_amdgcn_readfirstlane(tid >> 6), lane = tid & 63, wr = wid >> 2, wc = wid & 3, fr = lane & 15, fq = lane >> 4;
    const int K = g.K, nt = K / BK;
    unsigned voffA[2], voffB[2];
#pragma unroll
    for (int i = 0; i < 2; ++i) { int R, C; stage_rc(tid * 16 + i * 8192, R, C); const int Rb = Epi::PERM ? ((R & ~31) + perm32(R & 31)) : R;
        voffA[i] = (unsigned)(R * K + C) * 2u; voffB[i] = (unsigned)(Rb * K + C) * 2u; }
    const size_t kstep = (size_t)(BK * 2);
    const size_t hstep = (size_t)HALF * K * 2;
    const size_t tstep = 2 * hstep;
    const unsigned ldsw = (unsigned)wid * 1024u;
    const int aoff = lds_byte(wr * 64 + fr, fq * 8), boff = lds_byte(wc * 32 + fr, fq * 8);
#define PG8_SA(b, h) (((b) * 2 + (h)) * HTB)
#define PG8_SB(b, h) ((4 + (b) * 2 + (h)) * HTB)
#define PG8_STAGE(bufoff, gbase, voff) do { _Pragma("unroll") for (int _i = 0; _i < 2; ++_i) \
        __builtin_amdgcn_global_load_lds((const unsigned*)((const char*)(gbase) + (voff)[_i]), (PG8_LAS unsigned*)(lds + (bufoff) + ldsw + _i * 8192), 16, 0, 0); } while (0)
#define PG8_LDA(dst, b, h) do { _Pragma("unroll") for (int m = 0; m < 4; ++m) _Pragma("unroll") for (int k = 0; k < 2; ++k) dst[m][k] = *(const PG8_LAS bf16x8*)(lds + PG8_SA(b, h) + aoff + m * 2048 + k * 1024); } while (0)
#define PG8_LDB(dst, b, h) do { _Pragma("unroll") for (int n = 0; n < 2; ++n) _Pragma("unroll") for (int k = 0; k < 2; ++k) dst[n][k] = *(const PG8_LAS bf16x8*)(lds + PG8_SB(b, h) + boff + n * 2048 + k * 1024); } while (0)
#define PG8_MMA(ai, bj, At, Bt) do { __builtin_amdgcn_s_setprio(1); _Pragma("unroll") for (int m = 0; m < 4; ++m) _Pragma("unroll") for (int n = 0; n < 2; ++n) _Pragma("unroll") for (int k = 0; k < 2; ++k) \
        acc[ai][bj][m][n] = __builtin_amdgcn_mfma_f32_16x16x32_bf16(Bt[n][k], At[m][k], acc[ai][bj][m][n], 0, 0, 0); __builtin_amdgcn_s_setprio(0); } while (0)
#define PG8_WAIT_V(n) asm volatile("s_waitcnt vmcnt(" #n ")" ::: "memory")
#define PG8_WAIT_L(n) asm volatile("s_waitcnt lgkmcnt(" #n ")" ::: "memory")
#define PG8_BAR __builtin_amdgcn_s_barrier()
#define PG8_SCHED __builtin_amdgcn_sched_barrier(0)
    Unit cur, nxt; int ui = 0;
    if (!S.next(0, cur)) return;
    f32x4 acc[2][2][4][2];
#pragma unroll
    for (int a = 0; a < 2; ++a)
#pragma unroll
        for (int b = 0; b < 2; ++b)
#pragma unroll
            for (int m = 0; m < 4; ++m)
#pragma unroll
                for (int n = 0; n < 2; ++n) acc[a][b][m][n] = (f32x4){0.f, 0.f, 0.f, 0.f};
    bf16x8 At[4][2], B0[2][2], B1[2][2];
    const char* cA = (const char*)g.A + (size_t)cur.pm * tstep; const char* cB = (const char*)g.Bt + (size_t)cur.pn * tstep;
    S.a_ready(cur);
    if constexpr (SP2) {
        PG8_STAGE(PG8_SB(0, 0), cB, voffB); PG8_STAGE(PG8_SB(0, 1), cB + hstep, voffB); PG8_STAGE(PG8_SA(0, 0), cA, voffA); PG8_STAGE(PG8_SA(0, 1), cA + hstep, voffA);
        if (wr == 1) PG8_BAR;
        PG8_WAIT_V(2); PG8_BAR;
        PG8_STAGE(PG8_SB(1, 0), cB + kstep, voffB); PG8_STAGE(PG8_SA(1, 0), cA + kstep, voffA); PG8_STAGE(PG8_SB(1, 1), cB + hstep + kstep, voffB);
        PG8_WAIT_V(6); PG8_BAR;
    } else {
        PG8_STAGE(PG8_SB(0, 0), cB, voffB); PG8_STAGE(PG8_SA(0, 0), cA, voffA); PG8_STAGE(PG8_SB(0, 1), cB + hstep, voffB); PG8_STAGE(PG8_SA(0, 1), cA + hstep, voffA);
        if (wr == 1) PG8_BAR;
        PG8_WAIT_V(4); PG8_BAR;
        PG8_STAGE(PG8_SB(1, 0), cB + kstep, voffB); PG8_STAGE(PG8_SA(1, 0), cA + kstep, voffA); PG8_STAGE(PG8_SB(1, 1), cB + hstep + kstep, voffB);
        PG8_WAIT_V(6); PG8_BAR;
    }
    for (;;) {
        const bool has_next = S.next(ui + 1, nxt);
        const char* nA = has_next ? (const char*)g.A + (size_t)nxt.pm * tstep : cA; const char* nB = has_next ? (const char*)g.Bt + (size_t)nxt.pn * tstep : cB;
        for (int t = 0; t < nt; t += 2) {
            const bool last = (t == nt - 2);
            const char* a1 = cA + (size_t)(t + 1) * kstep;
            const char* a2 = last ? nA : cA + (size_t)(t + 2) * kstep; const char* b2 = last ? nB : cB + (size_t)(t + 2) * kstep;
            const char* a3 = a2 + kstep; const char* b3 = b2 + kstep;
            if (last && has_next) S.a_ready(nxt);
            if constexpr (SP2) {
            PG8_LDB(B0, 0, 0); PG8_LDB(B1, 0, 1); PG8_SCHED; PG8_LDA(At, 0, 0); PG8_STAGE(PG8_SA(1, 1), a1 + hstep, voffA);
            PG8_WAIT_V(8); PG8_WAIT_L(0); PG8_BAR; PG8_MMA(0, 0, At, B0); PG8_MMA(0, 1, At, B1); PG8_BAR; PG8_SCHED;
            PG8_LDA(At, 0, 1); PG8_STAGE(PG8_SB(0, 0), b2, voffB); PG8_STAGE(PG8_SB(0, 1), b2 + hstep, voffB); PG8_STAGE(PG8_SA(0, 0), a2, voffA);
            PG8_WAIT_V(8); PG8_WAIT_L(0); PG8_BAR; PG8_MMA(1, 0, At, B0); PG8_MMA(1, 1, At, B1); PG8_BAR; PG8_SCHED;
            PG8_LDB(B0, 1, 0); PG8_LDB(B1, 1, 1); PG8_SCHED; PG8_LDA(At, 1, 0); PG8_STAGE(PG8_SA(0, 1), a2 + hstep, voffA);
            PG8_WAIT_V(8); PG8_WAIT_L(0); PG8_BAR; PG8_MMA(0, 0, At, B0); PG8_MMA(0, 1, At, B1); PG8_BAR; PG8_SCHED;
            PG8_LDA(At, 1, 1); PG8_STAGE(PG8_SB(1, 0), b3, voffB); PG8_STAGE(PG8_SB(1, 1), b3 + hstep, voffB); PG8_STAGE(PG8_SA(1, 0), a3, voffA);
            PG8_WAIT_V(8); PG8_WAIT_L(0); PG8_BAR; PG8_MMA(1, 0, At, B0); PG8_MMA(1, 1, At, B1); PG8_BAR; PG8_SCHED;
            } else {
            PG8_LDB(B0, 0, 0); PG8_SCHED; PG8_LDA(At, 0, 0); PG8_STAGE(PG8_SA(1, 1), a1 + hstep, voffA);
            PG8_WAIT_L(8); PG8_BAR; PG8_WAIT_L(0); PG8_MMA(0, 0, At, B0); PG8_BAR; PG8_SCHED;
            PG8_LDB(B1, 0, 1); PG8_STAGE(PG8_SB(0, 0), b2, voffB);
            PG8_BAR; PG8_WAIT_L(0); PG8_MMA(0, 1, At, B1); PG8_BAR;
            PG8_LDA(At, 0, 1); PG8_STAGE(PG8_SA(0, 0), a2, voffA);
            PG8_BAR; PG8_WAIT_L(0); PG8_MMA(1, 0, At, B0); PG8_BAR; PG8_SCHED;
            PG8_STAGE(PG8_SB(0, 1), b2 + hstep, voffB);
            PG8_WAIT_V(6); PG8_BAR; PG8_MMA(1, 1, At, B1); PG8_BAR;
            PG8_LDB(B0, 1, 0); PG8_SCHED; PG8_LDA(At, 1, 0); PG8_STAGE(PG8_SA(0, 1), a2 + hstep, voffA);
            PG8_WAIT_L(8); PG8_BAR; PG8_WAIT_L(0); PG8_MMA(0, 0, At, B0); PG8_BAR; PG8_SCHED;
            PG8_LDB(B1, 1, 1); PG8_STAGE(PG8_SB(1, 0), b3, voffB);
            PG8_BAR; PG8_WAIT_L(0); PG8_MMA(0, 1, At, B1); PG8_BAR;
            PG8_LDA(At, 1, 1); PG8_STAGE(PG8_SA(1, 0), a3, voffA);
            PG8_BAR; PG8_WAIT_L(0); PG8_MMA(1, 0, At, B0); PG8_BAR; PG8_SCHED;
            PG8_STAGE(PG8_SB(1, 1), b3 + hstep, voffB);
            PG8_WAIT_V(6); PG8_BAR; PG8_MMA(1, 1, At, B1); PG8_BAR;
            }
        }
        if constexpr (ALIGN_EPI) { if (wr == 0) PG8_BAR; }
        if constexpr (Epi::LANE_T == 3) { E.run(acc, cur, wr, wc, lane); S.done(cur); }
        else if constexpr (Epi::LANE_T == 2) {
            const bool hi_ = (lane & 8) != 0; const int rr_ = lane >> 3, c_ = lane & 7; const int pa = (rr_ + 8 * (c_ >> 2) + 16 * (c_ & 3)) << 2;
#pragma unroll
            for (int a = 0; a < 2; ++a)
#pragma unroll
                for (int b = 0; b < 2; ++b)
#pragma unroll
                    for (int m = 0; m < 4; ++m)
#pragma unroll
                        for (int e = 0; e < 4; ++e) { const float a0 = acc[a][b][m][0][e], a1 = acc[a][b][m][1][e]; const float snd = hi_ ? a0 : a1;
                            const float rcv = __int_as_float(__builtin_amdgcn_update_dpp(0, __float_as_int(snd), 0x128, 0xf, 0xf, false));
                            const float d0 = hi_ ? rcv : a0, d1 = hi_ ? a1 : rcv;
                            acc[a][b][m][0][e] = __int_as_float(__builtin_amdgcn_ds_bpermute(pa, __float_as_int(d0))); acc[a][b][m][1][e] = __int_as_float(__builtin_amdgcn_ds_bpermute(pa, __float_as_int(d1))); }
            E(acc, cur, wr, wc, rr_, c_); S.done(cur);
        } else if constexpr (Epi::LANE_T == 1) {
            const int pa = ((lane >> 2) + 16 * (lane & 3)) << 2;
#pragma unroll
            for (int a = 0; a < 2; ++a)
#pragma unroll
                for (int b = 0; b < 2; ++b)
#pragma unroll
                    for (int m = 0; m < 4; ++m)
#pragma unroll
                        for (int n = 0; n < 2; ++n)
#pragma unroll
                            for (int e = 0; e < 4; ++e) { const float t_ = acc[a][b][m][n][e]; acc[a][b][m][n][e] = __int_as_float(__builtin_amdgcn_ds_bpermute(pa, __float_as_int(t_))); }
            E(acc, cur, wr, wc, lane >> 2, lane & 3); S.done(cur);
        } else if constexpr (!Epi::AFTER_DRAIN) { E(acc, cur, wr, wc, fr, fq); S.done(cur); }
        if (!has_next) break;
#pragma unroll
        for (int a = 0; a < 2; ++a)
#pragma unroll
            for (int b = 0; b < 2; ++b)
#pragma unroll
                for (int m = 0; m < 4; ++m)
#pragma unroll
                    for (int n = 0; n < 2; ++n) acc[a][b][m][n] = (f32x4){0.f, 0.f, 0.f, 0.f};
        cur = nxt; cA = nA; cB = nB; ++ui;
        if constexpr (ALIGN_EPI) { if (wr == 1) PG8_BAR; }
    }
    PG8_WAIT_V(0);
    if constexpr (!ALIGN_EPI) { if (wr == 0) PG8_BAR; }
    PG8_BAR;
    if constexpr (Epi::AFTER_DRAIN) { E.fused(acc, cur, wr, wc, fr, fq, lds, wid, lane); S.done(cur); }
#undef PG8_SA
#undef PG8_SB
#undef PG8_STAGE
#undef PG8_LDA
#undef PG8_LDB
#undef PG8_MMA
#undef PG8_WAIT_V
#undef PG8_WAIT_L
#undef PG8_BAR
#undef PG8_SCHED
}
}
#define EPI4 EpiResid7
#define EPI6 EpiOut6L
#define EPI1 EpiProj4
#define EPI1_ARG a.pos

constexpr int NWAVES = 8, NTHR = NWAVES * 64;
constexpr int BATCH = 16, SEQ = 4096, DM = 1024, M = BATCH * SEQ;
constexpr int RH = 8, RD = 64, RW = 512, RCH = 128;
constexpr int MH = 8, QRANK = 256, KVRANK = 128, NOPE = 64, ROPE = 32, QKD = 96, VD = 64, MW = 512;
constexpr int NIN = 2464, NINP = 2560, DFF = 2816, NGU = 2 * DFF;
constexpr int C_Q = 0, C_K = 512, C_V = 1024, C_G = 1536, C_CQ = 2048, C_CKV = 2304, C_KR = 2432;
constexpr float EPS = 1e-6f, GN_EPS = 1e-5f;
constexpr int BH = BATCH * MH;
constexpr float ATT_C2 = 0.10206207261596577f * 1.4426950408889634f;

constexpr size_t MiB = 1u << 20;
constexpr size_t WS_LG = 131072;
constexpr size_t WS_ROT = 1 * MiB;
constexpr size_t WS_SSQ = 17 * MiB;
constexpr size_t WS_RSTD = 21 * MiB;
constexpr size_t WS_WIN = 22 * MiB;
constexpr size_t WS_WUQ = 27 * MiB;
constexpr size_t WS_WUKV = 28 * MiB;
constexpr size_t WS_WO = 29 * MiB;
constexpr size_t WS_WGU = 31 * MiB;
constexpr size_t WS_WDN = 42 * MiB;
constexpr size_t WS_XN = 48 * MiB;
constexpr size_t WS_MIX = 176 * MiB;
constexpr size_t WS_PROJ = 304 * MiB;
constexpr size_t WS_QM = 624 * MiB;
constexpr size_t WS_KM = 720 * MiB;
constexpr size_t WS_VM = 816 * MiB;
constexpr size_t WS_ACT = 304 * MiB;
constexpr size_t WS_RB = 880 * MiB;
constexpr size_t WS_END = 912 * MiB;
static_assert(WS_ACT + (size_t)M * DFF * 2 <= WS_KM, "act overlay");

constexpr int LDS_BYTES = 163840;

#define LAS __attribute__((address_space(3)))
typedef unsigned short bf16;
typedef unsigned v4u __attribute__((ext_vector_type(4)));
typedef unsigned v2u __attribute__((ext_vector_type(2)));
typedef float f32x4 __attribute__((ext_vector_type(4)));
#define LDS_WAIT() asm volatile("s_waitcnt lgkmcnt(0)" ::: "memory")
__device__ __forceinline__ unsigned f2bf(float f) { unsigned u = __builtin_bit_cast(unsigned, f); return (u + 0x7fffu + ((u >> 16) & 1u)) >> 16; }
__device__ __forceinline__ unsigned pk2(float lo, float hi) { return f2bf(lo) | (f2bf(hi) << 16); }
__device__ __forceinline__ float bf2f(unsigned short b) { return __builtin_bit_cast(float, (unsigned)b << 16); }
__device__ __forceinline__ float bflo(unsigned w) { return __builtin_bit_cast(float, w << 16); }
__device__ __forceinline__ float bfhi(unsigned w) { return __builtin_bit_cast(float, w & 0xffff0000u); }
__device__ __forceinline__ float wave_sum(float v) {
#pragma unroll
    for (int o = 1; o < 64; o <<= 1) v += __shfl_xor(v, o);
    return v;
}

struct Args { const float* x; const int* pos; const float* g1; const float* w_in; const float* lf; const float* lb; const float* qag; const float* w_uq; const float* kvag; const float* w_ukv;
              const float* qng; const float* kng; const float* w_o; const float* g2; const float* w_gate; const float* w_up; const float* w_down; float* out; unsigned char* ws; };

__device__ __forceinline__ void tr_item(const float* W, int N, const float* ks, bf16* WT, int ldt, int k0, int n0, int orow0, LAS float* scr, int lane) {
    { f32x4 v[8];
#pragma unroll
      for (int i = 0; i < 8; ++i) v[i] = *(const f32x4*)(W + (size_t)(k0 + 8 * i + (lane >> 3)) * N + n0 + 4 * (lane & 7));
#pragma unroll
      for (int i = 0; i < 8; ++i) { const int kk = 8 * i + (lane >> 3); const float s_ = ks ? ks[k0 + kk] : 1.0f;
#pragma unroll
          for (int e = 0; e < 4; ++e) scr[kk * 33 + 4 * (lane & 7) + e] = v[i][e] * s_; } }
    LDS_WAIT(); asm volatile("" ::: "memory");
    const int c = lane & 7;
#pragma unroll
    for (int j = 0; j < 4; ++j) { const int n = (lane >> 3) + 8 * j; const LAS float* s = scr + (8 * c) * 33 + n;
        v4u o; o.x = pk2(s[0 * 33], s[1 * 33]); o.y = pk2(s[2 * 33], s[3 * 33]); o.z = pk2(s[4 * 33], s[5 * 33]); o.w = pk2(s[6 * 33], s[7 * 33]);
        *(v4u*)(WT + (size_t)(orow0 + n) * ldt + k0 + 8 * c) = o; }
    LDS_WAIT(); asm volatile("" ::: "memory");
}
__device__ __forceinline__ void p0_prologue(const Args& a, LAS unsigned char* lds, int gw, int NGW, int wave, int lane) {
    unsigned char* ws = a.ws;
    LAS float* scr = (LAS float*)(lds + wave * 16384);
    bf16* Wt_in = (bf16*)(ws + WS_WIN); bf16* Wt_uq = (bf16*)(ws + WS_WUQ); bf16* Wt_ukv = (bf16*)(ws + WS_WUKV); bf16* Wt_o = (bf16*)(ws + WS_WO); bf16* Wt_gu = (bf16*)(ws + WS_WGU); bf16* Wt_dn = (bf16*)(ws + WS_WDN);
    constexpr int I_IN = (DM / 64) * (NIN / 32), I_UQ = (QRANK / 64) * (MH * QKD / 32), I_UKV = (KVRANK / 64) * (MH * 128 / 32), I_O = (DM / 64) * (DM / 32), I_G = (DM / 64) * (DFF / 32), I_D = (DFF / 64) * (DM / 32);
    constexpr int NITEMS = I_IN + I_UQ + I_UKV + I_O + 2 * I_G + I_D;
    for (int it = gw; it < NITEMS; it += NGW) {
        int r = it;
        if (r < I_IN) { const int nb = NIN / 32, kb = r / nb, n0 = 32 * (r % nb); tr_item(a.w_in, NIN, nullptr, Wt_in, DM, 64 * kb, n0, n0 < 1024 ? (n0 & ~255) + ((n0 >> 5) & 1) * 128 + ((n0 >> 6) & 3) * 32 : n0, scr, lane); continue; } r -= I_IN;
        if (r < I_UQ) { const int nb = MH * QKD / 32, kb = r / nb, n0 = 32 * (r % nb); tr_item(a.w_uq, MH * QKD, a.qag, Wt_uq, QRANK, 64 * kb, n0, n0, scr, lane); continue; } r -= I_UQ;
        if (r < I_UKV) { const int nb = MH * 128 / 32, kb = r / nb, n0 = 32 * (r % nb); tr_item(a.w_ukv, MH * 128, a.kvag, Wt_ukv, KVRANK, 64 * kb, n0, n0, scr, lane); continue; } r -= I_UKV;
        if (r < I_O) { const int nb = DM / 32, kb = r / nb, n0 = 32 * (r % nb); tr_item(a.w_o, DM, nullptr, Wt_o, DM, 64 * kb, n0, n0, scr, lane); continue; } r -= I_O;
        if (r < I_G) { const int nb = DFF / 32, kb = r / nb, n0 = 32 * (r % nb); tr_item(a.w_gate, DFF, a.g2, Wt_gu, DM, 64 * kb, n0, (n0 / 128) * 256 + (n0 % 128), scr, lane); continue; } r -= I_G;
        if (r < I_G) { const int nb = DFF / 32, kb = r / nb, n0 = 32 * (r % nb); tr_item(a.w_up, DFF, a.g2, Wt_gu, DM, 64 * kb, n0, (n0 / 128) * 256 + 128 + (n0 % 128), scr, lane); continue; } r -= I_G;
        { const int nb = DM / 32, kb = r / nb, n0 = 32 * (r % nb); tr_item(a.w_down, DM, nullptr, Wt_dn, DFF, 64 * kb, n0, n0, scr, lane); }
    }
    if (gw == 0 && lane < 2 * RH) ((float*)(ws + WS_LG))[lane] = (float)(-log1p(exp(-(double)(lane < RH ? a.lf[lane] : a.lb[lane - RH]))) * 1.4426950408889634);
    { const int gt = gw * 64 + lane, NGT = NGW * 64; v4u z = {0u, 0u, 0u, 0u}; v4u* p = (v4u*)(Wt_in + (size_t)NIN * DM);
      for (int i = gt; i < (NINP - NIN) * DM / 8; i += NGT) p[i] = z; }
    { bf16* XN = (bf16*)(ws + WS_XN); f32x4 gv[4];
#pragma unroll
      for (int j = 0; j < 4; ++j) gv[j] = ((const f32x4*)a.g1)[lane + 64 * j];
      for (int m = gw; m < M; m += NGW) { const f32x4* xr = (const f32x4*)(a.x + (size_t)m * DM) + lane; f32x4 v[4]; float s = 0.f;
#pragma unroll
          for (int j = 0; j < 4; ++j) { v[j] = xr[64 * j]; s += (v[j].x * v[j].x + v[j].y * v[j].y) + (v[j].z * v[j].z + v[j].w * v[j].w); }
          const float rstd = 1.0f / sqrtf(wave_sum(s) * (1.f / DM) + EPS);
          unsigned long long* o8 = (unsigned long long*)(XN + (size_t)m * DM) + lane;
#pragma unroll
          for (int j = 0; j < 4; ++j) { const f32x4 y = v[j] * rstd * gv[j]; o8[64 * j] = (unsigned long long)pk2(y.x, y.y) | ((unsigned long long)pk2(y.z, y.w) << 32); } } }
}

namespace p2f {
using bf16x8 = __attribute__((ext_vector_type(8))) short;
using f32x16 = __attribute__((ext_vector_type(16))) float;
constexpr int WQ_BYTES = QKD * QRANK * 2, WKV_BYTES = 128 * KVRANK * 2;
constexpr int QST = 208, VST = 144;
constexpr int A_STAGE = 2 * WQ_BYTES, A_STAGE_W = 32 * QST;
constexpr int B_STAGE = 2 * WKV_BYTES, B_STAGE_W = 32 * QST + 32 * VST;
constexpr int L_G = 156672;
static_assert(A_STAGE + 8 * A_STAGE_W <= L_G && B_STAGE + 8 * B_STAGE_W <= L_G && L_G + 768 <= LDS_BYTES - 64, "P2 LDS map");
__device__ __forceinline__ int crow(int r, int hi) { return (r & 3) + 8 * (r >> 2) + 4 * hi; }
__device__ __forceinline__ float swap_add(float v) { auto rr = __builtin_amdgcn_permlane32_swap(__float_as_uint(v), __float_as_uint(v), false, false); return __uint_as_float(rr[0]) + __uint_as_float(rr[1]); }
__device__ __forceinline__ float sumsq8(bf16x8 v) { float s = 0.f;
#pragma unroll
  for (int j = 0; j < 8; ++j) { const float f = bf2f((unsigned short)v[j]); s += f * f; } return s; }
typedef float f32x2_t __attribute__((ext_vector_type(2))); typedef __bf16 bf16x2_t __attribute__((ext_vector_type(2)));
__device__ __forceinline__ unsigned cvt2(float lo, float hi) { f32x2_t v = {lo, hi}; bf16x2_t b = __builtin_convertvector(v, bf16x2_t); return __builtin_bit_cast(unsigned, b); }
__device__ __forceinline__ v2u pk4(float a, float b, float c, float d) { v2u w; w.x = cvt2(a, b); w.y = cvt2(c, d); return w; }
__device__ __forceinline__ void glds16(const void* gsrc, unsigned lds_dst) { unsigned keep;
  asm volatile("s_mov_b32 %0, m0\n\ts_mov_b32 m0, %2\n\ts_nop 0\n\tglobal_load_lds_dwordx4 %1, off\n\ts_mov_b32 m0, %0" : "=&s"(keep) : "v"(gsrc), "s"(lds_dst) : "memory"); }
#define P2_WAIT_BAR() asm volatile("s_waitcnt vmcnt(0) lgkmcnt(0)\n\ts_barrier" ::: "memory")
#define P2_WAIT_BAR_N(N) asm volatile("s_waitcnt vmcnt(" #N ") lgkmcnt(0)\n\ts_barrier" ::: "memory")
__device__ __forceinline__ void run(const Args& a, unsigned char* lds, int bid, int G) {
  unsigned char* ws = a.ws;
  const bf16* PROJ = (const bf16*)(ws + WS_PROJ); const bf16* Wt_uq = (const bf16*)(ws + WS_WUQ); const bf16* Wt_ukv = (const bf16*)(ws + WS_WUKV);
  bf16* QM = (bf16*)(ws + WS_QM); bf16* KM = (bf16*)(ws + WS_KM); bf16* VM = (bf16*)(ws + WS_VM);
  int tid_ = threadIdx.x; asm volatile("" : "+v"(tid_));
  const int tid = tid_, lane = tid & 63, r32 = lane & 31, hi = lane >> 5; const int wid = __builtin_amdgcn_readfirstlane(tid >> 6);
  const unsigned lds0 = (unsigned)(uintptr_t)lds;
  float* gl = (float*)(lds + L_G);
  __syncthreads();
  if (tid < 96) gl[tid] = a.qng[tid]; else if (tid < 192) gl[tid] = a.kng[tid - 96];
  for (int tb = bid; tb < M / 256; tb += G) {
    const int m0 = tb * 256 + wid * 32, m = m0 + r32, b = m / SEQ, s = m % SEQ, s0 = m0 % SEQ;
    const bf16* prow = PROJ + (size_t)m * NINP;
    const float posf = (float)a.pos[m];
    float rotx[8];
#pragma unroll
    for (int r = 0; r < 8; ++r) { const float ang_ = posf * __builtin_amdgcn_exp2f(-(float)crow(r, hi) * (13.287712379549449f / 16.0f)); const float rev_ = ang_ * 0.15915494f;
      rotx[r] = __builtin_amdgcn_fractf(rev_) + (__builtin_fmaf(ang_, 0.15915494f, -rev_) + ang_ * 6.4206383e-9f); }
    {
#define P2_DMA_Q(h, buf) do { int ll_ = lane; asm volatile("" : "+v"(ll_)); const int rl_ = 2 * wid + (ll_ >> 5), p_ = ll_ & 31, c_ = (p_ & 16) | ((p_ & 15) ^ (rl_ & 15)); const bf16* ls_ = Wt_uq + rl_ * QRANK + c_ * 8; \
        _Pragma("unroll") for (int i_ = 0; i_ < 6; ++i_) glds16(ls_ + (size_t)((h) * QKD + 16 * i_) * QRANK, (unsigned)__builtin_amdgcn_readfirstlane(lds0 + (buf) * WQ_BYTES + (wid + 8 * i_) * 1024)); } while (0)
      P2_WAIT_BAR();
      P2_DMA_Q(0, 0);
      bf16x8 bq[16];
#pragma unroll
      for (int k = 0; k < 16; ++k) bq[k] = *(const bf16x8*)(prow + C_CQ + 16 * k + 8 * hi);
      float sq = 0.f;
#pragma unroll
      for (int k = 0; k < 16; ++k) sq += sumsq8(bq[k]);
      sq = swap_add(sq);
      const float rq = __builtin_amdgcn_rsqf(sq * (1.f / QRANK) + EPS);
      unsigned char* stg = lds + A_STAGE + wid * A_STAGE_W;
      for (int h = 0; h < MH; ++h) {
        if (h == 0) { P2_WAIT_BAR(); } else { P2_WAIT_BAR_N(6); }
        if (h + 1 < MH) P2_DMA_Q(h + 1, (h + 1) & 1);
        const unsigned char* wb = lds + (h & 1) * WQ_BYTES;
        f32x16 acc[3] = {};
#pragma unroll
        for (int k = 0; k < 16; ++k)
#pragma unroll
          for (int t = 0; t < 3; ++t) { const int row = 32 * t + r32, c = 2 * k + hi; const bf16x8 af = *(const bf16x8*)(wb + row * 512 + (((c & 16) | ((c & 15) ^ (row & 15))) << 4));
            acc[t] = __builtin_amdgcn_mfma_f32_32x32x16_bf16(af, bq[k], acc[t], 0, 0, 0); }
        float ss = 0.f;
#pragma unroll
        for (int t = 0; t < 3; ++t)
#pragma unroll
          for (int r = 0; r < 16; ++r) ss += acc[t][r] * acc[t][r];
        ss = swap_add(ss);
        const float rr = ATT_C2 * rq * __builtin_amdgcn_rsqf(rq * rq * ss * (1.f / QKD) + EPS);
        unsigned char* srow = stg + r32 * QST;
#pragma unroll
        for (int t = 0; t < 2; ++t)
#pragma unroll
          for (int q4 = 0; q4 < 4; ++q4) { const int f0 = 32 * t + 8 * q4 + 4 * hi; const f32x4 g = *(const f32x4*)(gl + f0);
            *(v2u*)(srow + f0 * 2) = pk4(acc[t][4 * q4] * rr * g[0], acc[t][4 * q4 + 1] * rr * g[1], acc[t][4 * q4 + 2] * rr * g[2], acc[t][4 * q4 + 3] * rr * g[3]); }
        float y[16];
#pragma unroll
        for (int q4 = 0; q4 < 4; ++q4) { const f32x4 g = *(const f32x4*)(gl + 64 + 8 * q4 + 4 * hi);
#pragma unroll
          for (int e = 0; e < 4; ++e) y[4 * q4 + e] = acc[2][4 * q4 + e] * rr * g[e]; }
        float lo[8], up[8];
        {
#pragma unroll
        for (int r = 0; r < 8; ++r) { float x_ = rotx[r]; asm volatile("" : "+v"(x_));
          const float cs_ = __builtin_amdgcn_cosf(x_), sn_ = __builtin_amdgcn_sinf(x_);
          lo[r] = y[r] * cs_ - y[r + 8] * sn_; up[r] = y[r + 8] * cs_ + y[r] * sn_; } }
        *(v2u*)(srow + (64 + 4 * hi) * 2) = pk4(lo[0], lo[1], lo[2], lo[3]); *(v2u*)(srow + (72 + 4 * hi) * 2) = pk4(lo[4], lo[5], lo[6], lo[7]);
        *(v2u*)(srow + (80 + 4 * hi) * 2) = pk4(up[0], up[1], up[2], up[3]); *(v2u*)(srow + (88 + 4 * hi) * 2) = pk4(up[4], up[5], up[6], up[7]);
        bf16* qp = QM + ((size_t)(b * MH + h) * SEQ + s0) * QKD;
#pragma unroll
        for (int i = 0; i < 6; ++i) { int ll = lane; asm volatile("" : "+v"(ll)); const int idx = i * 64 + ll, row = (idx * 5462) >> 16, ch = idx - 12 * row; __builtin_nontemporal_store(*(const v4u*)(stg + row * QST + ch * 16), (v4u*)(qp + idx * 8)); }
      }
#undef P2_DMA_Q
    }
    {
#define P2_DMA_KV(h, buf) do { int ll_ = lane; asm volatile("" : "+v"(ll_)); const int rl_ = 4 * wid + (ll_ >> 4), c_ = (ll_ & 15) ^ (rl_ & 15); const bf16* ls_ = Wt_ukv + rl_ * KVRANK + c_ * 8; \
        _Pragma("unroll") for (int i_ = 0; i_ < 4; ++i_) glds16(ls_ + (size_t)((h) * 128 + 32 * i_) * KVRANK, (unsigned)__builtin_amdgcn_readfirstlane(lds0 + (buf) * WKV_BYTES + (wid + 8 * i_) * 1024)); } while (0)
      P2_WAIT_BAR_N(6);
      P2_DMA_KV(0, 0);
      bf16x8 bkv[8]; float krf[16];
#pragma unroll
      for (int k = 0; k < 8; ++k) bkv[k] = *(const bf16x8*)(prow + C_CKV + 16 * k + 8 * hi);
#pragma unroll
      for (int q4 = 0; q4 < 4; ++q4) { const v2u w = *(const v2u*)(prow + C_KR + 8 * q4 + 4 * hi); krf[4 * q4] = bflo(w.x); krf[4 * q4 + 1] = bfhi(w.x); krf[4 * q4 + 2] = bflo(w.y); krf[4 * q4 + 3] = bfhi(w.y); }
      float skv = 0.f, skr = 0.f;
#pragma unroll
      for (int k = 0; k < 8; ++k) skv += sumsq8(bkv[k]);
#pragma unroll
      for (int r = 0; r < 16; ++r) skr += krf[r] * krf[r];
      skv = swap_add(skv); skr = swap_add(skr);
      const float rkv = __builtin_amdgcn_rsqf(skv * (1.f / KVRANK) + EPS);
      unsigned char* stg = lds + B_STAGE + wid * B_STAGE_W; unsigned char* stv = stg + 32 * QST;
      for (int h = 0; h < MH; ++h) {
        if (h == 0) { P2_WAIT_BAR(); } else { P2_WAIT_BAR_N(10); }
        if (h + 1 < MH) P2_DMA_KV(h + 1, (h + 1) & 1);
        const unsigned char* wb = lds + (h & 1) * WKV_BYTES;
        f32x16 acc[4] = {};
#pragma unroll
        for (int k = 0; k < 8; ++k)
#pragma unroll
          for (int t = 0; t < 4; ++t) { const int row = 32 * t + r32, c = 2 * k + hi; const bf16x8 af = *(const bf16x8*)(wb + row * 256 + ((c ^ (row & 15)) << 4));
            acc[t] = __builtin_amdgcn_mfma_f32_32x32x16_bf16(af, bkv[k], acc[t], 0, 0, 0); }
        float ss = 0.f;
#pragma unroll
        for (int t = 0; t < 2; ++t)
#pragma unroll
          for (int r = 0; r < 16; ++r) ss += acc[t][r] * acc[t][r];
        ss = swap_add(ss);
        const float rk = __builtin_amdgcn_rsqf((rkv * rkv * ss + skr) * (1.f / QKD) + EPS), rr = rkv * rk;
        unsigned char* srow = stg + r32 * QST; unsigned char* vrow = stv + r32 * VST;
#pragma unroll
        for (int t = 0; t < 2; ++t)
#pragma unroll
          for (int q4 = 0; q4 < 4; ++q4) { const int f0 = 32 * t + 8 * q4 + 4 * hi; const f32x4 g = *(const f32x4*)(gl + 96 + f0);
            *(v2u*)(srow + f0 * 2) = pk4(acc[t][4 * q4] * rr * g[0], acc[t][4 * q4 + 1] * rr * g[1], acc[t][4 * q4 + 2] * rr * g[2], acc[t][4 * q4 + 3] * rr * g[3]);
            *(v2u*)(vrow + f0 * 2) = pk4(acc[2 + t][4 * q4] * rkv, acc[2 + t][4 * q4 + 1] * rkv, acc[2 + t][4 * q4 + 2] * rkv, acc[2 + t][4 * q4 + 3] * rkv); }
        float y[16];
#pragma unroll
        for (int q4 = 0; q4 < 4; ++q4) { const f32x4 g = *(const f32x4*)(gl + 96 + 64 + 8 * q4 + 4 * hi);
#pragma unroll
          for (int e = 0; e < 4; ++e) y[4 * q4 + e] = krf[4 * q4 + e] * rk * g[e]; }
        float lo[8], up[8];
        {
#pragma unroll
        for (int r = 0; r < 8; ++r) { float x_ = rotx[r]; asm volatile("" : "+v"(x_));
          const float cs_ = __builtin_amdgcn_cosf(x_), sn_ = __builtin_amdgcn_sinf(x_);
          lo[r] = y[r] * cs_ - y[r + 8] * sn_; up[r] = y[r + 8] * cs_ + y[r] * sn_; } }
        *(v2u*)(srow + (64 + 4 * hi) * 2) = pk4(lo[0], lo[1], lo[2], lo[3]); *(v2u*)(srow + (72 + 4 * hi) * 2) = pk4(lo[4], lo[5], lo[6], lo[7]);
        *(v2u*)(srow + (80 + 4 * hi) * 2) = pk4(up[0], up[1], up[2], up[3]); *(v2u*)(srow + (88 + 4 * hi) * 2) = pk4(up[4], up[5], up[6], up[7]);
        bf16* kp = KM + ((size_t)(b * MH + h) * SEQ + s0) * QKD; bf16* vp = VM + ((size_t)(b * MH + h) * SEQ + s0) * VD;
#pragma unroll
        for (int i = 0; i < 6; ++i) { int ll = lane; asm volatile("" : "+v"(ll)); const int idx = i * 64 + ll, row = (idx * 5462) >> 16, ch = idx - 12 * row; __builtin_nontemporal_store(*(const v4u*)(stg + row * QST + ch * 16), (v4u*)(kp + idx * 8)); }
#pragma unroll
        for (int i = 0; i < 4; ++i) { int ll = lane; asm volatile("" : "+v"(ll)); const int idx = i * 64 + ll, row = idx >> 3, ch = idx & 7; __builtin_nontemporal_store(*(const v4u*)(stv + row * VST + ch * 16), (v4u*)(vp + idx * 8)); }
      }
#undef P2_DMA_KV
    }
  }
  P2_WAIT_BAR();
}
#undef P2_WAIT_BAR
#undef P2_WAIT_BAR_N
}

namespace att {
using bf16x8 = __attribute__((ext_vector_type(8))) short;
using s16x4  = __attribute__((ext_vector_type(4))) short;
using f32x16 = __attribute__((ext_vector_type(16))) float;
using u32x4  = __attribute__((ext_vector_type(4))) unsigned;
constexpr int NW = 8, QBLK = 32, KVBLK = 64, DQK = 96, DV = 64;
constexpr float SCALE = 0.10206207261596577f;
constexpr float THR = 8.f;
constexpr int KROW = 208;
constexpr int SHM_K = KVBLK * KROW, SHM_V = KVBLK * DV * 2;
constexpr int L_V = 0, L_K = 2 * SHM_V, L_WS = L_K + 2 * SHM_K, L_OST = L_WS + NW * 64 * 4, L_BYTES = L_OST + NW * 4096;
#define ATT_SBAR() __builtin_amdgcn_sched_barrier(0)
__device__ __forceinline__ int crow(int r, int hi) { return (r & 3) + 8 * (r >> 2) + 4 * hi; }
__device__ __forceinline__ unsigned cvtpk(float lo, float hi) { unsigned r; asm volatile("v_cvt_pk_bf16_f32 %0, %1, %2" : "=v"(r) : "v"(lo), "v"(hi)); return r; }
__device__ __forceinline__ void partialSM(f32x16& p0, f32x16& p1, float& m_reg, float& mn, float& alpha) {
  constexpr float C = 1.0f;
  float pmax = p0[0];
#pragma unroll
  for (int r = 1; r < 16; ++r) pmax = fmaxf(pmax, p0[r]);
#pragma unroll
  for (int r = 0; r < 16; ++r) pmax = fmaxf(pmax, p1[r]);
  { auto rr = __builtin_amdgcn_permlane32_swap(__float_as_uint(pmax), __float_as_uint(pmax), false, false);
    pmax = fmaxf(__uint_as_float(rr[0]), __uint_as_float(rr[1])); }
  if (__builtin_expect(__all(pmax - m_reg <= THR * 1.4426950408889634f), 1)) { mn = m_reg; alpha = 1.f; }
  else { mn = fmaxf(m_reg, pmax); alpha = __builtin_amdgcn_exp2f((m_reg - mn) * C); m_reg = mn; }
  const float mnC = -mn * C;
#pragma unroll
  for (int r = 0; r < 16; ++r) p0[r] = fmaf(p0[r], C, mnC);
#pragma unroll
  for (int r = 0; r < 16; ++r) p1[r] = fmaf(p1[r], C, mnC);
#pragma unroll
  for (int r = 0; r < 16; ++r) p0[r] = __builtin_amdgcn_exp2f(p0[r]);
}
__device__ __forceinline__ void finishSM(f32x16& p0, f32x16& p1, float alpha, float& l_reg, bf16x8& pa0, bf16x8& pa1, bf16x8& pa2, bf16x8& pa3) {
#pragma unroll
  for (int r = 0; r < 16; ++r) p1[r] = __builtin_amdgcn_exp2f(p1[r]);
  float ps = 0;
#pragma unroll
  for (int r = 0; r < 16; ++r) ps += p0[r];
#pragma unroll
  for (int r = 0; r < 16; ++r) ps += p1[r];
  { auto rr = __builtin_amdgcn_permlane32_swap(__float_as_uint(ps), __float_as_uint(ps), false, false);
    ps = __uint_as_float(rr[0]) + __uint_as_float(rr[1]); }
  l_reg = l_reg * alpha + ps;
#define ATT_PK4(P, BASE, OUT) do { unsigned a0 = cvtpk(P[BASE + 0], P[BASE + 1]), a1 = cvtpk(P[BASE + 2], P[BASE + 3]);   \
    unsigned b0 = cvtpk(P[BASE + 4], P[BASE + 5]), b1 = cvtpk(P[BASE + 6], P[BASE + 7]);                              \
    auto r0 = __builtin_amdgcn_permlane32_swap(a0, b0, false, false); auto r1 = __builtin_amdgcn_permlane32_swap(a1, b1, false, false); \
    u32x4 w = {r0[0], r1[0], r0[1], r1[1]}; OUT = __builtin_bit_cast(bf16x8, w); } while (0)
  ATT_PK4(p0, 0, pa0); ATT_PK4(p0, 8, pa1); ATT_PK4(p1, 0, pa2); ATT_PK4(p1, 8, pa3);
#undef ATT_PK4
}
__device__ __forceinline__ void qkt(f32x16& p0, f32x16& p1, const char* Ks, const bf16x8* qr, int r32, int hi) {
  p0 = f32x16{}; p1 = f32x16{};
#pragma unroll
  for (int d0 = 0; d0 < 6; ++d0) { const int cb = (d0 * 16 + hi * 8) * 2;
    const bf16x8 b0 = *reinterpret_cast<const bf16x8*>(Ks + r32 * KROW + cb);
    const bf16x8 b1 = *reinterpret_cast<const bf16x8*>(Ks + (32 + r32) * KROW + cb);
    p0 = __builtin_amdgcn_mfma_f32_32x32x16_bf16(b0, qr[d0], p0, 0, 0, 0);
    p1 = __builtin_amdgcn_mfma_f32_32x32x16_bf16(b1, qr[d0], p1, 0, 0, 0); }
}
__device__ __forceinline__ int v_st(int k, int c) { const int kk = (k & ~0xC) | ((k & 4) << 1) | ((k & 8) >> 1); return ((kk >> 3) * 2 + (c >> 5)) * 512 + ((kk & 7) * 32 + (c & 31)) * 2; }
__device__ __forceinline__ int v_rd_base(int lane) { return ((lane & 3) << 3) | (((lane >> 2) & 3) << 6) | (((lane >> 4) & 1) << 5) | (((lane >> 5) & 1) << 8); }
constexpr int v_rd_off(int d0, int ks, int half) { return d0 * 512 + ks * 2048 + half * 1024; }
template <int OFF> __device__ __forceinline__ s16x4 tr_read(int vb) {
  s16x4 r; asm volatile("ds_read_b64_tr_b16 %0, %1 offset:%2" : "=&v"(r) : "v"(vb), "i"(OFF) : "memory"); return r;
}
template <int D0> __device__ __forceinline__ void pv_one(f32x16& od, int vb, bf16x8 pa0, bf16x8 pa1, bf16x8 pa2, bf16x8 pa3) {
  const s16x4 l0 = tr_read<v_rd_off(D0, 0, 0)>(vb), h0 = tr_read<v_rd_off(D0, 0, 1)>(vb), l1 = tr_read<v_rd_off(D0, 1, 0)>(vb), h1 = tr_read<v_rd_off(D0, 1, 1)>(vb);
  const s16x4 l2 = tr_read<v_rd_off(D0, 2, 0)>(vb), h2 = tr_read<v_rd_off(D0, 2, 1)>(vb), l3 = tr_read<v_rd_off(D0, 3, 0)>(vb), h3 = tr_read<v_rd_off(D0, 3, 1)>(vb);
  asm volatile("s_waitcnt lgkmcnt(0)" ::: "memory"); ATT_SBAR();
#define ATT_PK(L, H) (bf16x8){L[0], L[1], L[2], L[3], H[0], H[1], H[2], H[3]}
  od = __builtin_amdgcn_mfma_f32_32x32x16_bf16(pa0, ATT_PK(l0, h0), od, 0, 0, 0);
  od = __builtin_amdgcn_mfma_f32_32x32x16_bf16(pa1, ATT_PK(l1, h1), od, 0, 0, 0);
  od = __builtin_amdgcn_mfma_f32_32x32x16_bf16(pa2, ATT_PK(l2, h2), od, 0, 0, 0);
  od = __builtin_amdgcn_mfma_f32_32x32x16_bf16(pa3, ATT_PK(l3, h3), od, 0, 0, 0);
#undef ATT_PK
}
__device__ __forceinline__ void pv_d0(f32x16* o, int vb, bf16x8 pa0, bf16x8 pa1, bf16x8 pa2, bf16x8 pa3) {
  pv_one<0>(o[0], vb, pa0, pa1, pa2, pa3); pv_one<1>(o[1], vb, pa0, pa1, pa2, pa3);
}
__device__ __forceinline__ void attn_unit(const unsigned short* __restrict__ Qb, const unsigned short* __restrict__ Kh, const unsigned short* __restrict__ Vh, unsigned short* Ob, int ldo, int seq, char* lds) {
  int tid_ = threadIdx.x; asm volatile("" : "+v"(tid_));
  const int tid = tid_, wid = tid >> 6, lane = tid & 63, r32 = lane & 31, hi = lane >> 5;
  char* V_lds = lds + L_V; char* K_lds = lds + L_K;
  float* ws = (float*)(lds + L_WS) + wid * 64; float* li_l = ws; float* al_l = ws + 32;
  float m_reg = -1e30f, l_reg = 0; f32x16 o[2] = {}; bf16x8 qr[6];
  const unsigned short* Qw = Qb + (long)(wid * QBLK + r32) * DQK + hi * 8;
#pragma unroll
  for (int d0 = 0; d0 < 6; ++d0) qr[d0] = *reinterpret_cast<const bf16x8*>(Qw + d0 * 16);
  const int sr = tid >> 3, sc = (tid & 7) * 8, sr2 = tid >> 2, sc2 = 64 + (tid & 3) * 8; const bool two = tid < 256;
  const int vst = v_st(sr, sc), kst = sr * KROW + sc * 2, kst2 = sr2 * KROW + sc2 * 2;
  const int vb0 = (int)(uintptr_t)V_lds + v_rd_base(lane);
  struct { bf16x8 v, k, k2; } sg[2];
#define ATT_SLOAD(i, k0) do { sg[i].v = *reinterpret_cast<const bf16x8*>(&Vh[(long)((k0) + sr) * DV + sc]); sg[i].k = *reinterpret_cast<const bf16x8*>(&Kh[(long)((k0) + sr) * DQK + sc]); \
    if (two) sg[i].k2 = *reinterpret_cast<const bf16x8*>(&Kh[(long)((k0) + sr2) * DQK + sc2]); } while (0)
#define ATT_SWRITE(b, i) do { *(bf16x8*)(V_lds + (b) * SHM_V + vst) = sg[i].v; *(bf16x8*)(K_lds + (b) * SHM_K + kst) = sg[i].k; if (two) *(bf16x8*)(K_lds + (b) * SHM_K + kst2) = sg[i].k2; } while (0)
#define ATT_RESC(a) do { if (__any((a) < 1.f)) { if (hi == 0) al_l[r32] = (a); asm volatile("s_waitcnt lgkmcnt(0)" ::: "memory"); \
    _Pragma("unroll") for (int d = 0; d < 2; ++d) _Pragma("unroll") for (int r = 0; r < 16; ++r) o[d][r] *= al_l[crow(r, hi)]; } } while (0)
  f32x16 pA0, pA1, pB0, pB1; float mnA, mnB, alA, alB; bf16x8 pa0, pa1, pa2, pa3; const int NT = seq / KVBLK;
  ATT_SLOAD(0, 0); ATT_SWRITE(0, 0); __syncthreads();
  qkt(pA0, pA1, K_lds, qr, r32, hi); partialSM(pA0, pA1, m_reg, mnA, alA);
  ATT_SLOAD(1, KVBLK); ATT_SLOAD(0, 2 * KVBLK);
  ATT_SWRITE(1, 1); __syncthreads();
  for (int j = 1; j + 1 < NT; j += 2) {
    ATT_SBAR(); qkt(pB0, pB1, K_lds + SHM_K, qr, r32, hi);
    finishSM(pA0, pA1, alA, l_reg, pa0, pa1, pa2, pa3); ATT_SBAR();
    ATT_SLOAD(1, (j + 2) * KVBLK); ATT_SBAR();
    pv_d0(o, vb0, pa0, pa1, pa2, pa3); partialSM(pB0, pB1, m_reg, mnB, alB);
    __syncthreads(); ATT_SWRITE(0, 0);
    ATT_RESC(alB); __syncthreads();
    ATT_SBAR(); qkt(pA0, pA1, K_lds, qr, r32, hi);
    finishSM(pB0, pB1, alB, l_reg, pa0, pa1, pa2, pa3); ATT_SBAR();
    if (j + 3 < NT) ATT_SLOAD(0, (j + 3) * KVBLK); ATT_SBAR();
    pv_d0(o, vb0 + SHM_V, pa0, pa1, pa2, pa3); partialSM(pA0, pA1, m_reg, mnA, alA);
    __syncthreads(); ATT_SWRITE(1, 1);
    ATT_RESC(alA); __syncthreads();
  }
  ATT_SBAR(); qkt(pB0, pB1, K_lds + SHM_K, qr, r32, hi);
  finishSM(pA0, pA1, alA, l_reg, pa0, pa1, pa2, pa3); ATT_SBAR();
  pv_d0(o, vb0, pa0, pa1, pa2, pa3); partialSM(pB0, pB1, m_reg, mnB, alB);
  __syncthreads(); ATT_RESC(alB);
  finishSM(pB0, pB1, alB, l_reg, pa0, pa1, pa2, pa3); ATT_SBAR();
  pv_d0(o, vb0 + SHM_V, pa0, pa1, pa2, pa3);
  if (hi == 0) li_l[r32] = l_reg; asm volatile("s_waitcnt lgkmcnt(0)" ::: "memory");
  float rli[16];
#pragma unroll
  for (int r = 0; r < 16; ++r) rli[r] = __builtin_amdgcn_rcpf(li_l[crow(r, hi)]);
  { unsigned short* stg = (unsigned short*)(lds + L_OST) + wid * 2048;
#pragma unroll
    for (int r = 0; r < 16; ++r) { const int orow = crow(r, hi);
#pragma unroll
      for (int d0 = 0; d0 < 2; ++d0) stg[orow * 64 + d0 * 32 + r32] = (unsigned short)(cvtpk(o[d0][r] * rli[r], 0.f) & 0xffffu); }
    asm volatile("s_waitcnt lgkmcnt(0)" ::: "memory");
    unsigned short* Ow = Ob + (long)(wid * QBLK) * ldo;
#pragma unroll
    for (int i = 0; i < 4; ++i) { const int row = i * 8 + (lane >> 3), ch = lane & 7; const u32x4 v = *(const u32x4*)(stg + row * 64 + ch * 8); *(u32x4*)(Ow + (long)row * ldo + ch * 8) = v; } }
  __syncthreads();
#undef ATT_SLOAD
#undef ATT_SWRITE
#undef ATT_RESC
}
#undef ATT_SBAR
}


namespace att2 {
using bf16x8 = __attribute__((ext_vector_type(8))) short;
using s16x4  = __attribute__((ext_vector_type(4))) short;
using f32x16 = __attribute__((ext_vector_type(16))) float;
using u32x4  = __attribute__((ext_vector_type(4))) unsigned;
constexpr int NW = 8, QBLK = 32, KVBLK = 64, DQK = 96, DV = 64, NT = SEQ / KVBLK;
constexpr int NSLOT = 3, KNSLOT = 4, KSLOT = 12288, VSLOT = 8192;
constexpr int LDS_K = 0, LDS_V = KNSLOT * KSLOT, LDS_WS = LDS_V + NSLOT * VSLOT, LDS_OST = LDS_WS + NW * 64 * 4, LDS_BYTES_ = LDS_OST + NW * 4096;
__device__ __forceinline__ int crow(int r, int hi) { return (r & 3) + 8 * (r >> 2) + 4 * hi; }
#define A2_SBAR() __builtin_amdgcn_sched_barrier(0)
__device__ __forceinline__ void glds16(const void* gsrc, unsigned lds_dst) { unsigned keep;
  asm volatile("s_mov_b32 %0, m0\n\ts_mov_b32 m0, %2\n\ts_nop 0\n\tglobal_load_lds_dwordx4 %1, off\n\ts_mov_b32 m0, %0" : "=&s"(keep) : "v"(gsrc), "s"(lds_dst) : "memory"); }
typedef float f32x2_t __attribute__((ext_vector_type(2))); typedef __bf16 bf16x2_t __attribute__((ext_vector_type(2)));
__device__ __forceinline__ unsigned cvtpk_s(float lo, float hi) { f32x2_t v = {lo, hi}; bf16x2_t b = __builtin_convertvector(v, bf16x2_t); return __builtin_bit_cast(unsigned, b); }
#define A2_WAIT_BAR(N) asm volatile("s_waitcnt vmcnt(" #N ") lgkmcnt(0)\n\ts_barrier" ::: "memory")
#define A2_WAITB(N4, N8) do { if (lo4) { A2_WAIT_BAR(N4); } else { A2_WAIT_BAR(N8); } } while (0)
typedef __attribute__((address_space(3))) const char* lds_cptr;
typedef short v4i16_t __attribute__((ext_vector_type(4)));
__device__ __forceinline__ void kload2(bf16x8* kf, lds_cptr kp, int j) { kf[2 * j] = *(const __attribute__((address_space(3))) bf16x8*)(kp + j * 2048); kf[2 * j + 1] = *(const __attribute__((address_space(3))) bf16x8*)(kp + j * 2048 + 512); }
__device__ __forceinline__ s16x4 vtr(lds_cptr p) { return __builtin_bit_cast(s16x4, __builtin_amdgcn_ds_read_tr16_b64_v4i16((__attribute__((address_space(3))) v4i16_t*)p)); }

__device__ __forceinline__ void attn_unit(const unsigned short* Qb, const unsigned short* __restrict__ Kh, const unsigned short* __restrict__ Vh, unsigned short* Ob, int ldo, char* shm) {
  int tid_ = threadIdx.x; asm volatile("" : "+v"(tid_));
  const int tid = tid_, lane = tid & 63, r32 = lane & 31, hi = lane >> 5; const int wid = __builtin_amdgcn_readfirstlane(tid >> 6); const bool lo4 = wid < 4;
  const unsigned lds0 = (unsigned)(uintptr_t)shm;
  float* wsf = (float*)(shm + LDS_WS) + wid * 64;
  const unsigned short* ksrc = Kh + (long)lane * DQK + wid * 8;
  const unsigned short* ksrc2 = Kh + (long)lane * DQK + (8 + (wid & 3)) * 8;
  const unsigned short* vsrc = Vh + (long)(16 * (wid & 3) + (lane >> 2)) * DV + (wid >> 2) * 32 + (lane & 3) * 8;
  const unsigned kdst = lds0 + LDS_K + wid * 1024, kdst2 = lds0 + LDS_K + (8 + (wid & 3)) * 1024, vdst = lds0 + LDS_V + wid * 1024;
#define A2_DMA_K(t, slot) do { glds16(ksrc + (long)(t) * KVBLK * DQK, (unsigned)__builtin_amdgcn_readfirstlane(kdst + (slot) * KSLOT)); \
    if (lo4) glds16(ksrc2 + (long)(t) * KVBLK * DQK, (unsigned)__builtin_amdgcn_readfirstlane(kdst2 + (slot) * KSLOT)); } while (0)
#define A2_DMA_V(t, slot) glds16(vsrc + (long)(t) * KVBLK * DV, (unsigned)__builtin_amdgcn_readfirstlane(vdst + (slot) * VSLOT))
  const lds_cptr shm3 = (lds_cptr)shm; const lds_cptr kp0 = shm3 + LDS_K + hi * 1024 + r32 * 16;
  const lds_cptr vp0 = shm3 + LDS_V + ((lane >> 4) & 1) * 32 + (lane & 3) * 8 + (4 * hi + ((lane & 15) >> 2)) * 64;
  bf16x8 kf[12];
  A2_DMA_K(0, 0); A2_DMA_V(0, 0); A2_DMA_K(1, 1);
  bf16x8 qr[6];
  { const unsigned short* Qw = Qb + (long)(wid * QBLK + r32) * DQK + hi * 8;
#pragma unroll
    for (int d0 = 0; d0 < 6; ++d0) qr[d0] = *reinterpret_cast<const bf16x8*>(Qw + d0 * 16); }
  float l_reg = 0.f; f32x16 o[2]; o[0] = f32x16{}; o[1] = f32x16{};
  f32x16 pA0, pA1, pB0, pB1;
  int sl_prev = 0, sl_cur = 0, sl_next = 1;
  int kq1 = 1, kq3 = 3;
  const bool late = !lo4;
#define A2_ROT() do { sl_prev = sl_cur; sl_cur = sl_next; sl_next = (sl_next == NSLOT - 1) ? 0 : sl_next + 1; kq1 = (kq1 + 1) & 3; kq3 = (kq3 + 1) & 3; } while (0)
  A2_DMA_K(2, 2);
  A2_WAITB(5, 3);
  { pA0 = f32x16{}; pA1 = f32x16{};
#pragma unroll
    for (int d0 = 0; d0 < 6; ++d0) { const bf16x8 b0 = *(const __attribute__((address_space(3))) bf16x8*)(kp0 + d0 * 2048), b1 = *(const __attribute__((address_space(3))) bf16x8*)(kp0 + d0 * 2048 + 512);
      pA0 = __builtin_amdgcn_mfma_f32_32x32x16_bf16(b0, qr[d0], pA0, 0, 0, 0); pA1 = __builtin_amdgcn_mfma_f32_32x32x16_bf16(b1, qr[d0], pA1, 0, 0, 0); }
#pragma unroll
    for (int r = 0; r < 16; ++r) { pA0[r] = __builtin_amdgcn_exp2f(pA0[r]); pA1[r] = __builtin_amdgcn_exp2f(pA1[r]); } }
  A2_WAIT_BAR(0);
  A2_DMA_K(3, 3); A2_DMA_V(1, 1);
  A2_ROT();
  { const lds_cptr kp = kp0 + 1 * KSLOT;
#pragma unroll
    for (int j = 0; j < 6; ++j) kload2(kf, kp, j); }
  A2_WAITB(3, 2);
  s16x4 vlo[8], vhi[8]; u32x4 pw0, pw1, pw2, pw3;
#define A2_PKW(P, B) cvtpk_s(P[B], P[B + 1])
#define A2_PAF(k) __builtin_bit_cast(bf16x8, pw##k)
#define A2_VFR(i) (bf16x8){vlo[i][0], vlo[i][1], vlo[i][2], vlo[i][3], vhi[i][0], vhi[i][1], vhi[i][2], vhi[i][3]}
#define A2_PIN(x) asm volatile("" : "+v"(x))
#define A2_EX(v) __builtin_amdgcn_exp2f(v)
#define A2_VRD(i) do { vlo[i] = vtr(vp_ + (((i) >> 2) * 4096 + ((i) & 3) * 1024)); vhi[i] = vtr(vp_ + (((i) >> 2) * 4096 + ((i) & 3) * 1024 + 512)); } while (0)
#define A2_KRD(G, j) do { if (G) { kload2(kf, kp0 + kq1 * KSLOT, j); A2_SBAR(); } } while (0)
#define A2_GA3(MF, X0, X1, X2) do { MF; sacc += X0; sacc += X1; sacc += X2; A2_PIN(sacc); } while (0)
#define A2_GAPB(MF, X, B) do { MF; X[B] = A2_EX(X[B]); X[B + 1] = A2_EX(X[B + 1]); X[B + 2] = A2_EX(X[B + 2]); X[B + 3] = A2_EX(X[B + 3]); A2_PIN(X); A2_SBAR(); } while (0)
#define A2_MF(C, i, first) C = __builtin_amdgcn_mfma_f32_32x32x16_bf16(kf[i], qr[(i) >> 1], (first) ? f32x16{} : C, 0, 0, 0)
#define A2_STEP(C0, C1, P0, P1, t, GK, GV, GL, W) do { A2_SBAR(); \
    const lds_cptr vp_ = vp0 + sl_prev * VSLOT; \
    float sacc = (P0[0] + P0[1]); \
    A2_VRD(0); A2_SBAR(); A2_GA3(A2_MF(C0, 0, true),  P0[2],  P0[3],  P0[4]);  pw0[0] = A2_PKW(P0, 0);  A2_PIN(pw0); A2_SBAR(); \
    A2_VRD(4); A2_SBAR(); A2_GA3(A2_MF(C1, 1, true),  P0[5],  P0[6],  P0[7]);  pw0[1] = A2_PKW(P0, 2);  A2_PIN(pw0); A2_SBAR(); \
    A2_VRD(1); A2_SBAR(); A2_GA3(A2_MF(C0, 2, false), P0[8],  P0[9],  P0[10]); pw0[2] = A2_PKW(P0, 4);  A2_PIN(pw0); A2_SBAR(); \
    A2_VRD(5); A2_SBAR(); A2_GA3(A2_MF(C1, 3, false), P0[11], P0[12], P0[13]); pw0[3] = A2_PKW(P0, 6);  A2_PIN(pw0); A2_SBAR(); \
    A2_VRD(2); A2_SBAR(); A2_GA3(A2_MF(C0, 4, false), P0[14], P0[15], P1[0]);  pw1[0] = A2_PKW(P0, 8);  A2_PIN(pw1); A2_SBAR(); \
    A2_VRD(6); A2_SBAR(); A2_GA3(A2_MF(C1, 5, false), P1[1],  P1[2],  P1[3]);  pw1[1] = A2_PKW(P0, 10); A2_PIN(pw1); A2_SBAR(); \
    A2_VRD(3); A2_SBAR(); A2_GA3(A2_MF(C0, 6, false), P1[4],  P1[5],  P1[6]);  pw1[2] = A2_PKW(P0, 12); A2_PIN(pw1); A2_SBAR(); \
    A2_VRD(7); A2_SBAR(); A2_GA3(A2_MF(C1, 7, false), P1[7],  P1[8],  P1[9]);  pw1[3] = A2_PKW(P0, 14); A2_PIN(pw1); A2_SBAR(); \
    A2_GA3(A2_MF(C0, 8, false),  P1[10], P1[11], P1[12]); pw2[0] = A2_PKW(P1, 0);  pw2[1] = A2_PKW(P1, 2);  A2_PIN(pw2); A2_SBAR(); \
    A2_GA3(A2_MF(C1, 9, false),  P1[13], P1[14], P1[15]); pw2[2] = A2_PKW(P1, 4);  pw2[3] = A2_PKW(P1, 6);  A2_PIN(pw2); A2_SBAR(); \
    A2_MF(C0, 10, false); pw3[0] = A2_PKW(P1, 8);  pw3[1] = A2_PKW(P1, 10); A2_PIN(pw3); A2_SBAR(); \
    A2_MF(C1, 11, false); pw3[2] = A2_PKW(P1, 12); pw3[3] = A2_PKW(P1, 14); A2_PIN(pw3); A2_SBAR(); \
    l_reg += sacc; \
    if (GK) { A2_DMA_K((t) + 3, kq3); } if (GV) { A2_DMA_V((t) + 1, sl_next); } \
    if (late) { W; } \
    A2_SBAR(); \
    A2_GAPB(o[0] = __builtin_amdgcn_mfma_f32_32x32x16_bf16(A2_PAF(0), A2_VFR(0), o[0], 0, 0, 0), C0, 0); \
    A2_KRD(GL, 0); A2_GAPB(o[1] = __builtin_amdgcn_mfma_f32_32x32x16_bf16(A2_PAF(0), A2_VFR(4), o[1], 0, 0, 0), C0, 4); \
    A2_KRD(GL, 1); A2_GAPB(o[0] = __builtin_amdgcn_mfma_f32_32x32x16_bf16(A2_PAF(1), A2_VFR(1), o[0], 0, 0, 0), C0, 8); \
    A2_KRD(GL, 2); A2_GAPB(o[1] = __builtin_amdgcn_mfma_f32_32x32x16_bf16(A2_PAF(1), A2_VFR(5), o[1], 0, 0, 0), C0, 12); \
    A2_KRD(GL, 3); A2_GAPB(o[0] = __builtin_amdgcn_mfma_f32_32x32x16_bf16(A2_PAF(2), A2_VFR(2), o[0], 0, 0, 0), C1, 0); \
    A2_KRD(GL, 4); A2_GAPB(o[1] = __builtin_amdgcn_mfma_f32_32x32x16_bf16(A2_PAF(2), A2_VFR(6), o[1], 0, 0, 0), C1, 4); \
    A2_KRD(GL, 5); A2_GAPB(o[0] = __builtin_amdgcn_mfma_f32_32x32x16_bf16(A2_PAF(3), A2_VFR(3), o[0], 0, 0, 0), C1, 8); \
    A2_GAPB(o[1] = __builtin_amdgcn_mfma_f32_32x32x16_bf16(A2_PAF(3), A2_VFR(7), o[1], 0, 0, 0), C1, 12); \
  } while (0)
  int t = 1;
  for (; t + 5 < NT; t += 2) {
    A2_STEP(pB0, pB1, pA0, pA1, t, true, true, true, A2_WAITB(3, 2));     if (!late) { A2_WAITB(3, 2); } A2_ROT();
    A2_STEP(pA0, pA1, pB0, pB1, t + 1, true, true, true, A2_WAITB(3, 2)); if (!late) { A2_WAITB(3, 2); } A2_ROT();
  }
#define A2_ENDW(tt) do { if ((tt) + 3 < NT) { A2_WAITB(3, 2); } else if ((tt) + 2 < NT) { A2_WAIT_BAR(1); } else { A2_WAIT_BAR(0); } } while (0)
  for (; t + 1 < NT; t += 2) {
    A2_STEP(pB0, pB1, pA0, pA1, t, (t + 3 < NT), (t + 1 < NT), (t + 1 < NT), A2_ENDW(t));             if (!late) { A2_ENDW(t); }     A2_ROT();
    A2_STEP(pA0, pA1, pB0, pB1, t + 1, (t + 4 < NT), (t + 2 < NT), (t + 2 < NT), A2_ENDW(t + 1));     if (!late) { A2_ENDW(t + 1); } A2_ROT();
  }
  A2_STEP(pB0, pB1, pA0, pA1, NT - 1, false, false, false, (void)0);
  { float sacc = pB0[0] + pB0[1];
#pragma unroll
    for (int r = 2; r < 16; ++r) sacc += pB0[r];
#pragma unroll
    for (int r = 0; r < 16; ++r) sacc += pB1[r];
    l_reg += sacc;
    pw0 = (u32x4){A2_PKW(pB0, 0), A2_PKW(pB0, 2), A2_PKW(pB0, 4), A2_PKW(pB0, 6)}; pw1 = (u32x4){A2_PKW(pB0, 8), A2_PKW(pB0, 10), A2_PKW(pB0, 12), A2_PKW(pB0, 14)};
    pw2 = (u32x4){A2_PKW(pB1, 0), A2_PKW(pB1, 2), A2_PKW(pB1, 4), A2_PKW(pB1, 6)}; pw3 = (u32x4){A2_PKW(pB1, 8), A2_PKW(pB1, 10), A2_PKW(pB1, 12), A2_PKW(pB1, 14)};
    A2_SBAR();
    const lds_cptr vp_ = vp0 + sl_cur * VSLOT;
#pragma unroll
    for (int i = 0; i < 8; ++i) A2_VRD(i);
    o[0] = __builtin_amdgcn_mfma_f32_32x32x16_bf16(A2_PAF(0), A2_VFR(0), o[0], 0, 0, 0); o[1] = __builtin_amdgcn_mfma_f32_32x32x16_bf16(A2_PAF(0), A2_VFR(4), o[1], 0, 0, 0);
    o[0] = __builtin_amdgcn_mfma_f32_32x32x16_bf16(A2_PAF(1), A2_VFR(1), o[0], 0, 0, 0); o[1] = __builtin_amdgcn_mfma_f32_32x32x16_bf16(A2_PAF(1), A2_VFR(5), o[1], 0, 0, 0);
    o[0] = __builtin_amdgcn_mfma_f32_32x32x16_bf16(A2_PAF(2), A2_VFR(2), o[0], 0, 0, 0); o[1] = __builtin_amdgcn_mfma_f32_32x32x16_bf16(A2_PAF(2), A2_VFR(6), o[1], 0, 0, 0);
    o[0] = __builtin_amdgcn_mfma_f32_32x32x16_bf16(A2_PAF(3), A2_VFR(3), o[0], 0, 0, 0); o[1] = __builtin_amdgcn_mfma_f32_32x32x16_bf16(A2_PAF(3), A2_VFR(7), o[1], 0, 0, 0); }
  { auto rr = __builtin_amdgcn_permlane32_swap(__float_as_uint(l_reg), __float_as_uint(l_reg), false, false); l_reg = __uint_as_float(rr[0]) + __uint_as_float(rr[1]); }
  if (hi == 0) wsf[32 + r32] = l_reg;
  asm volatile("s_waitcnt lgkmcnt(0)" ::: "memory");
  float rli[16];
#pragma unroll
  for (int r = 0; r < 16; ++r) rli[r] = __builtin_amdgcn_rcpf(wsf[32 + crow(r, hi)]);
  { unsigned short* stg = (unsigned short*)(shm + LDS_OST) + wid * 2048;
#pragma unroll
    for (int r = 0; r < 16; ++r) { const int orow = crow(r, hi);
#pragma unroll
      for (int d0 = 0; d0 < 2; ++d0) stg[orow * 64 + d0 * 32 + r32] = (unsigned short)(cvtpk_s(o[d0][r] * rli[r], 0.f) & 0xffffu); }
    asm volatile("s_waitcnt lgkmcnt(0)" ::: "memory");
    unsigned short* Ow = Ob + (long)(wid * QBLK) * ldo;
#pragma unroll
    for (int i = 0; i < 4; ++i) { const int row = i * 8 + (lane >> 3), ch = lane & 7; const u32x4 v = *(const u32x4*)(stg + row * 64 + ch * 8); *(u32x4*)(Ow + (long)row * ldo + ch * 8) = v; } }
  asm volatile("s_waitcnt lgkmcnt(0)\n\ts_barrier" ::: "memory");
#undef A2_DMA_K
#undef A2_DMA_V
#undef A2_ROT
#undef A2_PKW
#undef A2_PAF
#undef A2_VFR
#undef A2_PIN
#undef A2_EX
#undef A2_VRD
#undef A2_KRD
#undef A2_GA3
#undef A2_GAPB
#undef A2_MF
#undef A2_STEP
#undef A2_ENDW
}
#undef A2_SBAR
#undef A2_WAIT_BAR
#undef A2_WAITB
}

__device__ __forceinline__ void p3_attn(const Args& a, unsigned char* lds, int bid, int G) {
    unsigned char* ws = a.ws;
    const bf16* QM = (const bf16*)(ws + WS_QM); const bf16* KM = (const bf16*)(ws + WS_KM); const bf16* VM = (const bf16*)(ws + WS_VM); bf16* MIX = (bf16*)(ws + WS_MIX);
    const int vcu = (G % 8 == 0) ? (bid % 8) * (G / 8) + bid / 8 : bid;
    float gq = 0.f, gk = 0.f;
    for (int i = 0; i < QKD; ++i) { gq = fmaxf(gq, fabsf(a.qng[i])); gk = fmaxf(gk, fabsf(a.kng[i])); }
    const bool fast = (float)QKD * gq * gk * ATT_C2 * 1.05f < 64.0f;
    for (int u = vcu; u < BH * (SEQ / 256); u += G) {
        const int bh = u / (SEQ / 256), qb = u % (SEQ / 256), b = bh / MH, h = bh % MH;
        if (fast) att2::attn_unit(QM + ((size_t)bh * SEQ + qb * 256) * QKD, KM + (size_t)bh * SEQ * QKD, VM + (size_t)bh * SEQ * VD, MIX + ((size_t)b * SEQ + qb * 256) * DM + RW + h * VD, DM, (char*)lds);
        else att::attn_unit(QM + ((size_t)bh * SEQ + qb * 256) * QKD, KM + (size_t)bh * SEQ * QKD, VM + (size_t)bh * SEQ * VD, MIX + ((size_t)b * SEQ + qb * 256) * DM + RW + h * VD, DM, SEQ, (char*)lds);
    }
}

namespace ret {
using bf16x8 = __attribute__((ext_vector_type(8))) short;
using s16x4  = __attribute__((ext_vector_type(4))) short;
using f32x4v = __attribute__((ext_vector_type(4))) float;
typedef short v4i16_t __attribute__((ext_vector_type(4)));
constexpr int L_Q = 0, L_K = 16384, L_V = 32768, L_SF = 49152, L_SB = 57344, L_ZF = 65536, L_ZB = 66048, L_BYTES = 66560;
constexpr int NSTEP = 47;
#define RET_BAR() asm volatile("s_waitcnt lgkmcnt(0)\n\ts_barrier" ::: "memory")
__device__ __forceinline__ int fsw(int m) { return ((m >> 2) & 1) | (((m >> 1) & 1) << 1) | ((((m >> 2) ^ (m >> 3)) & 1) << 2); }
__device__ __forceinline__ int sw(int m, int d) { return m * 128 + (((d >> 3) ^ fsw(m)) << 4) + (d & 7) * 2; }
__device__ __forceinline__ s16x4 trd(const unsigned char* p) { return __builtin_bit_cast(s16x4, __builtin_amdgcn_ds_read_tr16_b64_v4i16((LAS v4i16_t*)(p))); }
__device__ __forceinline__ bf16x8 cat8(s16x4 lo, s16x4 hi) { return (bf16x8){lo[0], lo[1], lo[2], lo[3], hi[0], hi[1], hi[2], hi[3]}; }
typedef float f32x2_t __attribute__((ext_vector_type(2))); typedef __bf16 bf16x2_t __attribute__((ext_vector_type(2)));
__device__ __forceinline__ unsigned cvt2(float lo, float hi) { f32x2_t v = {lo, hi}; bf16x2_t b = __builtin_convertvector(v, bf16x2_t); return __builtin_bit_cast(unsigned, b); }
__device__ __forceinline__ f32x4v mma(bf16x8 a_, bf16x8 b_, f32x4v c_) { return __builtin_amdgcn_mfma_f32_16x16x32_bf16(a_, b_, c_, 0, 0, 0); }
__device__ __forceinline__ void step_info(int k, int half, int& type, int& ch) {
  if (k < 31) { if (half == 0 || k < 15) { type = 0; ch = 31 - k; } else { type = 1; ch = k - 15; } }
  else { type = 2; ch = (k - 31) + 16 * half; }
}
__device__ __forceinline__ void kv_update(f32x4v (&acc)[2], const unsigned char* lds, const float* zt, int v, int u0, int g, int q, int p) {
  s16x4 alo[4], ahi[4], blo[4][2], bhi[4][2]; f32x4v z0[4], z1[4];
#pragma unroll
  for (int s = 0; s < 4; ++s) { const int mb = 32 * s + 8 * g;
    alo[s] = trd(lds + L_K + sw(mb + q, 16 * v + 4 * p)); ahi[s] = trd(lds + L_K + sw(mb + 4 + q, 16 * v + 4 * p));
    z0[s] = *(const f32x4v*)(zt + mb); z1[s] = *(const f32x4v*)(zt + mb + 4);
#pragma unroll
    for (int uu = 0; uu < 2; ++uu) { blo[s][uu] = trd(lds + L_V + sw(mb + q, 16 * (u0 + uu) + 4 * p)); bhi[s][uu] = trd(lds + L_V + sw(mb + 4 + q, 16 * (u0 + uu) + 4 * p)); } }
  __builtin_amdgcn_sched_barrier(0);
#pragma unroll
  for (int s = 0; s < 4; ++s) {
    v4u w; w.x = cvt2(bf2f((unsigned short)alo[s][0]) * z0[s][0], bf2f((unsigned short)alo[s][1]) * z0[s][1]); w.y = cvt2(bf2f((unsigned short)alo[s][2]) * z0[s][2], bf2f((unsigned short)alo[s][3]) * z0[s][3]);
    w.z = cvt2(bf2f((unsigned short)ahi[s][0]) * z1[s][0], bf2f((unsigned short)ahi[s][1]) * z1[s][1]); w.w = cvt2(bf2f((unsigned short)ahi[s][2]) * z1[s][2], bf2f((unsigned short)ahi[s][3]) * z1[s][3]);
    const bf16x8 az = __builtin_bit_cast(bf16x8, w);
#pragma unroll
    for (int uu = 0; uu < 2; ++uu) acc[uu] = mma(az, cat8(blo[s][uu], bhi[s][uu]), acc[uu]); }
}
__device__ __forceinline__ void item(const Args& a, unsigned char* lds, int it) {
  int tid_ = threadIdx.x; asm volatile("" : "+v"(tid_));
  const int tid = tid_, wid = tid >> 6, lane = tid & 63, l15 = lane & 15, g = lane >> 4, q = (lane >> 2) & 3, p = lane & 3;
  const int bh = it >> 1, half = it & 1, b = bh / RH, h = bh % RH;
  unsigned char* ws = a.ws;
  const bf16* pb = (const bf16*)(ws + WS_PROJ) + (size_t)b * SEQ * NINP + h * RD; bf16* MIX = (bf16*)(ws + WS_MIX) + (size_t)b * SEQ * DM + h * RD;
  unsigned char* RB = ws + WS_RB + (size_t)it * (16 * 8192);
  const float lgf = ((const float*)(ws + WS_LG))[h], lgb = ((const float*)(ws + WS_LG))[RH + h];
  float* zf = (float*)(lds + L_ZF); float* zb = (float*)(lds + L_ZB);
  __syncthreads();
  if (tid < 128) zf[tid] = exp2f(lgf * (float)(127 - tid)); else if (tid < 256) zb[tid - 128] = exp2f(lgb * (float)(tid - 128));
  if (half == 1) { const v4u z = {0u, 0u, 0u, 0u}; ((v4u*)(RB + 15 * 8192))[tid] = z; }
  const float dec_f = exp2f(lgf * 128.f), dec_b = exp2f(lgb * 128.f);
  float rf[4], rb[4];
#pragma unroll
  for (int r4 = 0; r4 < 4; ++r4) { rf[r4] = exp2f(-lgf * (float)r4); rb[r4] = exp2f(lgb * (float)r4); }
  const int v = wid >> 1, u0 = 2 * (wid & 1);
  f32x4v sf[2] = {}, sb[2] = {};
  const int srow = tid >> 3, sc = tid & 7;
  const int lw0 = sw(srow, 8 * sc), lw1 = sw(srow + 64, 8 * sc);
#define RET_ISSUE_L(ld, kk) do { int ty_, ch_; step_info((kk), half, ty_, ch_); const bf16* r0_ = pb + (size_t)(ch_ * RCH + srow) * NINP + sc * 8; const bf16* r1_ = r0_ + (size_t)64 * NINP; \
    ld[0] = *(const v4u*)(r0_ + C_K); ld[1] = *(const v4u*)(r1_ + C_K); ld[2] = *(const v4u*)(r0_ + C_V); ld[3] = *(const v4u*)(r1_ + C_V); } while (0)
#define RET_ISSUE_H(ld, kk) do { int ty_, ch_; step_info((kk), half, ty_, ch_); const bf16* r0_ = pb + (size_t)(ch_ * RCH + srow) * NINP + sc * 8; const bf16* r1_ = r0_ + (size_t)64 * NINP; \
    ld[0] = *(const v4u*)(r0_ + C_Q); ld[1] = *(const v4u*)(r1_ + C_Q); ld[2] = *(const v4u*)(r0_ + C_K); ld[3] = *(const v4u*)(r1_ + C_K); ld[4] = *(const v4u*)(r0_ + C_V); ld[5] = *(const v4u*)(r1_ + C_V); \
    if ((kk) > 31) ld[6] = *(const v4u*)(RB + (size_t)(ch_ - 16 * half) * 8192 + tid * 16); } while (0)
  v4u ldH[7];
  { v4u ldA[4], ldB[4];
    RET_ISSUE_L(ldA, 0); RET_ISSUE_L(ldB, 1);
    auto light = [&](const int k, v4u (&ld)[4]) __attribute__((always_inline)) {
      int type, ch; step_info(k, half, type, ch);
      *(v4u*)(lds + L_K + lw0) = ld[0]; *(v4u*)(lds + L_K + lw1) = ld[1]; *(v4u*)(lds + L_V + lw0) = ld[2]; *(v4u*)(lds + L_V + lw1) = ld[3];
      RET_BAR();
      if (k + 2 < 31) RET_ISSUE_L(ld, k + 2);
      if (k == 29) RET_ISSUE_H(ldH, 31);
      if (type == 0) { sb[0] *= dec_b; sb[1] *= dec_b; kv_update(sb, lds, zb, v, u0, g, q, p);
        const int slot = ch - 1 - 16 * half;
        if (slot >= 0 && slot < 16) {
#pragma unroll
          for (int uu = 0; uu < 2; ++uu) { v2u w; w.x = cvt2(sb[uu][0], sb[uu][1]); w.y = cvt2(sb[uu][2], sb[uu][3]); *(v2u*)(RB + (size_t)slot * 8192 + ((16 * (u0 + uu) + l15) * 64 + 16 * v + 4 * g) * 2) = w; } } }
      else { sf[0] *= dec_f; sf[1] *= dec_f; kv_update(sf, lds, zf, v, u0, g, q, p); }
      RET_BAR();
    };
    for (int k = 0; k + 1 < 31; k += 2) { light(k, ldA); light(k + 1, ldB); }
    light(30, ldA); }
  __syncthreads();
  for (int k = 31; k < NSTEP; ++k) {
    int type, ch; step_info(k, half, type, ch);
    { *(v4u*)(lds + L_Q + lw0) = ldH[0]; *(v4u*)(lds + L_Q + lw1) = ldH[1];
      const v4u rb = (k > 31) ? ldH[6] : *(const v4u*)(RB + (size_t)(ch - 16 * half) * 8192 + tid * 16); *(v4u*)(lds + L_SB + lw0) = rb;
#pragma unroll
      for (int uu = 0; uu < 2; ++uu) { v2u w; w.x = cvt2(sf[uu][0], sf[uu][1]); w.y = cvt2(sf[uu][2], sf[uu][3]); *(v2u*)(lds + L_SF + sw(16 * (u0 + uu) + l15, 16 * v + 4 * g)) = w; } }
    *(v4u*)(lds + L_K + lw0) = ldH[2]; *(v4u*)(lds + L_K + lw1) = ldH[3]; *(v4u*)(lds + L_V + lw0) = ldH[4]; *(v4u*)(lds + L_V + lw1) = ldH[5];
    RET_BAR();
    if (k + 1 < NSTEP) RET_ISSUE_H(ldH, k + 1);
    {
      const int n = 16 * wid + l15;
      bf16x8 qf[2];
#pragma unroll
      for (int s = 0; s < 2; ++s) qf[s] = *(const bf16x8*)(lds + L_Q + sw(n, 32 * s + 8 * g));
      const int tok = ch * RCH + n; const bf16* gp = pb + (size_t)tok * NINP + C_G + 4 * g; v2u gwv[4];
#pragma unroll
      for (int u = 0; u < 4; ++u) gwv[u] = *(const v2u*)(gp + 16 * u);
      f32x4v st[8];
#pragma unroll
      for (int th = 0; th < 2; ++th) { bf16x8 kf[4][2];
#pragma unroll
        for (int t4 = 0; t4 < 4; ++t4)
#pragma unroll
          for (int s = 0; s < 2; ++s) kf[t4][s] = *(const bf16x8*)(lds + L_K + sw(16 * (4 * th + t4) + l15, 32 * s + 8 * g));
        __builtin_amdgcn_sched_barrier(0);
#pragma unroll
        for (int t4 = 0; t4 < 4; ++t4) { st[4 * th + t4] = (f32x4v){0.f, 0.f, 0.f, 0.f};
#pragma unroll
          for (int s = 0; s < 2; ++s) st[4 * th + t4] = mma(kf[t4][s], qf[s], st[4 * th + t4]); }
        __builtin_amdgcn_sched_barrier(0); }
#pragma unroll
      for (int t = 0; t < 8; ++t) {
        const float ft = __builtin_amdgcn_exp2f(lgf * (float)(n - 4 * g - 16 * t)), bt = __builtin_amdgcn_exp2f(lgb * (float)(16 * t + 4 * g - n));
#pragma unroll
        for (int r = 0; r < 4; ++r) st[t][r] *= (16 * t + 4 * g + r <= n) ? ft * rf[r] : bt * rb[r]; }
      f32x4v oi[4] = {};
#pragma unroll
      for (int sh = 0; sh < 2; ++sh) { s16x4 vlo[2][4], vhi[2][4];
#pragma unroll
        for (int s2 = 0; s2 < 2; ++s2)
#pragma unroll
          for (int u = 0; u < 4; ++u) { const int s = 2 * sh + s2; vlo[s2][u] = trd(lds + L_V + sw(32 * s + 4 * g + q, 16 * u + 4 * p)); vhi[s2][u] = trd(lds + L_V + sw(32 * s + 16 + 4 * g + q, 16 * u + 4 * p)); }
        __builtin_amdgcn_sched_barrier(0);
#pragma unroll
        for (int s2 = 0; s2 < 2; ++s2) { const int s = 2 * sh + s2; v4u w; w.x = cvt2(st[2 * s][0], st[2 * s][1]); w.y = cvt2(st[2 * s][2], st[2 * s][3]); w.z = cvt2(st[2 * s + 1][0], st[2 * s + 1][1]); w.w = cvt2(st[2 * s + 1][2], st[2 * s + 1][3]);
          const bf16x8 pf = __builtin_bit_cast(bf16x8, w);
#pragma unroll
          for (int u = 0; u < 4; ++u) oi[u] = mma(cat8(vlo[s2][u], vhi[s2][u]), pf, oi[u]); }
        __builtin_amdgcn_sched_barrier(0); }
      f32x4v cf[4] = {}, cb[4] = {};
#pragma unroll
      for (int s = 0; s < 2; ++s) { bf16x8 af[4], ab[4];
#pragma unroll
        for (int u = 0; u < 4; ++u) { af[u] = *(const bf16x8*)(lds + L_SF + sw(16 * u + l15, 32 * s + 8 * g)); ab[u] = *(const bf16x8*)(lds + L_SB + sw(16 * u + l15, 32 * s + 8 * g)); }
        __builtin_amdgcn_sched_barrier(0);
#pragma unroll
        for (int u = 0; u < 4; ++u) { cf[u] = mma(af[u], qf[s], cf[u]); cb[u] = mma(ab[u], qf[s], cb[u]); }
        __builtin_amdgcn_sched_barrier(0); }
      const float xf = exp2f(lgf * (float)(n + 1)), xb = exp2f(lgb * (float)(RCH - n));
      float s1 = 0.f;
#pragma unroll
      for (int u = 0; u < 4; ++u)
#pragma unroll
        for (int r = 0; r < 4; ++r) { oi[u][r] += xf * cf[u][r] + xb * cb[u][r]; s1 += oi[u][r]; }
      s1 += __shfl_xor(s1, 16); s1 += __shfl_xor(s1, 32);
      const float mu = s1 * (1.f / 64.f); float s2 = 0.f;
#pragma unroll
      for (int u = 0; u < 4; ++u)
#pragma unroll
        for (int r = 0; r < 4; ++r) { const float d = oi[u][r] - mu; s2 += d * d; }
      s2 += __shfl_xor(s2, 16); s2 += __shfl_xor(s2, 32);
      const float rs = __builtin_amdgcn_rsqf(s2 * (1.f / 64.f) + GN_EPS);
      bf16* op = MIX + (size_t)tok * DM + 4 * g;
#pragma unroll
      for (int u = 0; u < 4; ++u) { const v2u gw = gwv[u]; const float g0 = bflo(gw.x), g1 = bfhi(gw.x), g2 = bflo(gw.y), g3 = bfhi(gw.y);
#define RET_SILU(x) ((x) * __builtin_amdgcn_rcpf(1.0f + __builtin_amdgcn_exp2f(-1.4426950408889634f * (x))))
        const float y0 = RET_SILU(g0) * (oi[u][0] - mu) * rs, y1 = RET_SILU(g1) * (oi[u][1] - mu) * rs, y2 = RET_SILU(g2) * (oi[u][2] - mu) * rs, y3 = RET_SILU(g3) * (oi[u][3] - mu) * rs;
#undef RET_SILU
        v2u w; w.x = cvt2(y0, y1); w.y = cvt2(y2, y3); *(v2u*)(op + 16 * u) = w; }
        }
    sf[0] *= dec_f; sf[1] *= dec_f; kv_update(sf, lds, zf, v, u0, g, q, p);
    RET_BAR();
  }
#undef RET_ISSUE_L
#undef RET_ISSUE_H
}
__device__ __forceinline__ void run(const Args& a, unsigned char* lds, int bid, int G) {
  const int vcu = (G % 8 == 0) ? (bid % 8) * (G / 8) + bid / 8 : bid;
  for (int it = vcu; it < BH * 2; it += G) item(a, lds, it);
}
#undef RET_BAR
}

#define GAS __attribute__((address_space(1)))
typedef GAS unsigned gu32;
#define RLX_AGENT __ATOMIC_RELAXED, __HIP_MEMORY_SCOPE_AGENT
constexpr int CW_BAR = 4096;
constexpr size_t CTL_ZERO_BYTES = 65536;
#define XB_TMO      128
#define XB_XCNT(j)  (256  + 64 * (j))
#define XB_XSUB(j)  (1280 + 64 * (j))
#define XB_XGEN(j)  (2304 + 64 * (j))
#define XB_TOP      3328
#define XB_TOPGEN   3392
#define XCD_BAR_WORDS 3456
#define XB_SPIN_CAP (1u << 18)

__device__ __forceinline__ unsigned xb_ld(unsigned* p)              { return __hip_atomic_load(p, __ATOMIC_RELAXED, __HIP_MEMORY_SCOPE_AGENT); }
__device__ __forceinline__ unsigned xb_add(unsigned* p, unsigned v) { return __hip_atomic_fetch_add(p, v, __ATOMIC_RELAXED, __HIP_MEMORY_SCOPE_AGENT); }
__device__ __forceinline__ unsigned xb_xcc_id() { return (unsigned)__builtin_amdgcn_s_getreg((3 << 11) | 20) & 0xFu; }
#define XB_SPIN(cond, bar) do { unsigned _sp = 0; while (cond) { __builtin_amdgcn_s_sleep(1); \
    if ((++_sp & 255u) == 0u) { if (xb_ld(&(bar)[XB_TMO])) break; if (_sp > XB_SPIN_CAP) { atomicAdd(&(bar)[XB_TMO], 1u); break; } } } } while (0)

struct XcdBarrier {
    unsigned* bar; unsigned x;
    volatile LAS unsigned* st;
};

__device__ __forceinline__ XcdBarrier xcd_barrier_post(unsigned* bar, volatile LAS unsigned* st) {
    XcdBarrier b; b.bar = bar; b.x = xb_xcc_id(); b.st = st;
    if (threadIdx.x == 0) (void)xb_add(&bar[XB_XCNT(b.x)], 1u);
    return b;
}
__device__ __forceinline__ void xcd_barrier_complete(unsigned* bar, unsigned x, unsigned& nloc, unsigned& nx) {
    const unsigned G = gridDim.x * gridDim.y * gridDim.z;
    unsigned sum, cnt, mine, sp = 0u;
    for (;;) {
        sum = 0u; cnt = 0u; mine = 0u;
#pragma unroll
        for (unsigned j = 0; j < 16; ++j) { const unsigned c = xb_ld(&bar[XB_XCNT(j)]); sum += c; cnt += (c > 0u) ? 1u : 0u; mine = (j == x) ? c : mine; }
        if (sum == G) break;
        __builtin_amdgcn_s_sleep(1);
        if ((++sp & 255u) == 0u) { if (xb_ld(&bar[XB_TMO])) break; if (sp > XB_SPIN_CAP) { atomicAdd(&bar[XB_TMO], 1u); break; } }
    }
    nloc = mine > 0u ? mine : 1u; nx = cnt > 0u ? cnt : 1u;
}

__device__ __forceinline__ void xcd_barrier(const XcdBarrier& b) {
    asm volatile("s_waitcnt vmcnt(0)" ::: "memory");
    __syncthreads();
    if (threadIdx.x == 0) {
        unsigned* bar = b.bar;
        __builtin_amdgcn_s_waitcnt(0);
        unsigned nloc = b.st[0], nx = b.st[1];
        if (nloc == 0u) { xcd_barrier_complete(bar, b.x, nloc, nx); b.st[0] = nloc; b.st[1] = nx; }
        const unsigned old = xb_add(&bar[XB_XSUB(b.x)], 1u);
        const unsigned gen = old / nloc;
        if (old + 1u == (gen + 1u) * nloc) {
            __builtin_amdgcn_fence(__ATOMIC_RELEASE, "agent");
            asm volatile("s_waitcnt vmcnt(0)" ::: "memory");
            const unsigned og = xb_add(&bar[XB_TOP], 1u);
            const unsigned tg = og / nx;
            if (og + 1u == (tg + 1u) * nx) xb_add(&bar[XB_TOPGEN], 1u);
            else XB_SPIN(xb_ld(&bar[XB_TOPGEN]) == tg, bar);
            __builtin_amdgcn_fence(__ATOMIC_ACQUIRE, "agent");
            xb_add(&bar[XB_XGEN(b.x)], 1u);
            asm volatile("s_waitcnt vmcnt(0)" ::: "memory");
        } else {
            XB_SPIN(xb_ld(&bar[XB_XGEN(b.x)]) == gen, bar);
            __builtin_amdgcn_fence(__ATOMIC_ACQUIRE, "agent");
            asm volatile("s_waitcnt vmcnt(0)" ::: "memory");
        }
    }
    __syncthreads();
}

#ifndef EPI1
#define EPI1 EpiProj3
#define EPI1_ARG a.pos
#endif
#ifndef EPI1_ARG
#define EPI1_ARG (const float*)(ws + WS_ROT)
#endif
#ifndef EPI4
#define EPI4 EpiResid5
#endif
#ifndef EPI5
#define EPI5 EpiSwiGLU3
#endif
#ifndef EPI5_ARGS
#define EPI5_ARGS (const LAS int*)(ldsl + pg8::STAGE_BYTES), (const LAS float*)(ldsl + pg8::STAGE_BYTES + 1024)
#endif
#ifndef EPI6
#define EPI6 EpiOut5
#endif
#ifndef PG8_SP2
#define PG8_SP2 true
#endif
#ifndef PG8_ALIGN
#define PG8_ALIGN true
#endif
__global__ void __launch_bounds__(NTHR, 2) fwd_kernel(Args a) {
    extern __shared__ __attribute__((aligned(16))) unsigned char lds[];
    cg::grid_group grid = cg::this_grid();
    LAS unsigned char* ldsl = (LAS unsigned char*)lds;
    const int tid = threadIdx.x, lane = tid & 63, wave = __builtin_amdgcn_readfirstlane(tid >> 6);
    const int G = gridDim.x, bid = blockIdx.x;
    const int gw = bid * NWAVES + wave, NGW = G * NWAVES;
    unsigned char* ws = a.ws;
    volatile LAS unsigned* bst = (volatile LAS unsigned*)(ldsl + LDS_BYTES - 64);
    if (tid == 0) { bst[0] = 0u; bst[1] = 0u; }
    __syncthreads();
    const XcdBarrier xbar = xcd_barrier_post((unsigned*)ws + CW_BAR, bst);
    bf16* XN = (bf16*)(ws + WS_XN); bf16* PROJ = (bf16*)(ws + WS_PROJ); bf16* MIX = (bf16*)(ws + WS_MIX); bf16* ACT = (bf16*)(ws + WS_ACT); float* SSQ = (float*)(ws + WS_SSQ);

    p0_prologue(a, ldsl, gw, NGW, wave, lane);
    if (gridDim.y == 0x7fff) grid.sync();
    xcd_barrier(xbar);
    { pg8::Gemm g{XN, (const bf16*)(ws + WS_WIN), M, NINP, DM}; pg8::StaticOrder S; S.init(M, NINP, G, bid);
      pg8::EPI1 E{PROJ, NINP, EPI1_ARG};
      pg8::gemm_phase<pg8::EPI1, pg8::StaticOrder, PG8_ALIGN, PG8_SP2>(ldsl, g, S, E); }
    xcd_barrier(xbar);
    p2f::run(a, lds, bid, G);
    xcd_barrier(xbar);
    ret::run(a, lds, bid, G);
    p3_attn(a, lds, bid, G);
    xcd_barrier(xbar);
    { pg8::Gemm g{MIX, (const bf16*)(ws + WS_WO), M, DM, DM}; pg8::StaticOrder S; S.init(M, DM, G, bid);
      pg8::EPI4 E{a.x, XN, SSQ, DM};
      pg8::gemm_phase<pg8::EPI4, pg8::StaticOrder, PG8_ALIGN, PG8_SP2>(ldsl, g, S, E); }
    xcd_barrier(xbar);
    { float* RSTD = (float*)(ws + WS_RSTD); LAS int* plist = (LAS int*)(ldsl + pg8::STAGE_BYTES); LAS float* rtab = (LAS float*)(ldsl + pg8::STAGE_BYTES + 1024);
      if (tid == 0) plist[0] = 0;
      __syncthreads();
      { pg8::StaticOrder S5; S5.init(M, NGU, G, bid); pg8::Unit u5, up;
        for (int i = tid; S5.next(i, u5); i += NTHR) { const bool fresh = (i == 0) || (S5.next(i - 1, up) && up.pm != u5.pm);
            if (fresh) { const int n = __hip_atomic_fetch_add((int*)plist, 1, __ATOMIC_RELAXED, __HIP_MEMORY_SCOPE_WORKGROUP); if (n < 16) plist[1 + n] = u5.pm; } } }
      __syncthreads();
      const int np = plist[0] < 16 ? plist[0] : 16; if (tid == 0) plist[0] = np;
      for (int k = tid >> 8; k < np; k += 2) { const int r = plist[1 + k] * 256 + (tid & 255);
          const f32x4* sp = (const f32x4*)(SSQ + (size_t)r * 16); const f32x4 s0 = sp[0], s1 = sp[1], s2 = sp[2], s3 = sp[3];
          const float ss = ((s0[0] + s0[1]) + (s0[2] + s0[3])) + ((s1[0] + s1[1]) + (s1[2] + s1[3])) + ((s2[0] + s2[1]) + (s2[2] + s2[3])) + ((s3[0] + s3[1]) + (s3[2] + s3[3]));
          const float rv_ = 1.0f / sqrtf(ss * (1.f / DM) + EPS); RSTD[r] = rv_; rtab[k * 256 + (tid & 255)] = rv_; }
      asm volatile("s_waitcnt vmcnt(0)" ::: "memory");
      __syncthreads(); }
    { pg8::Gemm g{XN, (const bf16*)(ws + WS_WGU), M, NGU, DM}; pg8::StaticOrder S; S.init(M, NGU, G, bid);
      pg8::EPI5 E{ACT, DFF, EPI5_ARGS};
      pg8::gemm_phase<pg8::EPI5, pg8::StaticOrder, PG8_ALIGN, PG8_SP2>(ldsl, g, S, E); }
    xcd_barrier(xbar);
    { pg8::Gemm g{ACT, (const bf16*)(ws + WS_WDN), M, DM, DFF}; pg8::StaticOrder S; S.init(M, DM, G, bid);
      pg8::EPI6 E{XN, a.out, DM};
      pg8::gemm_phase<pg8::EPI6, pg8::StaticOrder, PG8_ALIGN, PG8_SP2>(ldsl, g, S, E); }
}

extern "C" void kernel_launch(void* const* d_in, const int* in_sizes, int n_in, void* d_out, int out_size, void* d_ws, size_t ws_size, hipStream_t stream) {
    static int grid = 0;
    if (grid == 0) {
        if (n_in != 17 || in_sizes[0] != M * DM || out_size != M * DM || ws_size < WS_END) { fprintf(stderr, "kernel_launch: unexpected shapes: n_in %d in0 %d out %d ws %zu (need >= %zu)\n", n_in, n_in > 0 ? in_sizes[0] : -1, out_size, ws_size, (size_t)WS_END); grid = -1; return; }
        int dev = 0, cus = 0, per_cu = 0;
        if (hipGetDevice(&dev) != hipSuccess || hipDeviceGetAttribute(&cus, hipDeviceAttributeMultiprocessorCount, dev) != hipSuccess) { fprintf(stderr, "kernel_launch: device query failed\n"); grid = -1; return; }
        if (hipFuncSetAttribute((const void*)fwd_kernel, hipFuncAttributeMaxDynamicSharedMemorySize, LDS_BYTES) != hipSuccess) { fprintf(stderr, "kernel_launch: hipFuncSetAttribute failed\n"); grid = -1; return; }
        if (hipOccupancyMaxActiveBlocksPerMultiprocessor(&per_cu, (const void*)fwd_kernel, NTHR, LDS_BYTES) != hipSuccess || per_cu < 1) { fprintf(stderr, "kernel_launch: occupancy query says %d blocks per CU\n", per_cu); (void)hipGetLastError(); per_cu = 1; }
        grid = cus * 1;
        fprintf(stderr, "kernel_launch: %d CUs, occupancy %d block(s)/CU, grid %d\n", cus, per_cu, grid);
    }
    if (grid < 0) return;
    if (hipMemsetAsync(d_ws, 0, CTL_ZERO_BYTES, stream) != hipSuccess) { fprintf(stderr, "kernel_launch: hipMemsetAsync failed\n"); return; }
    Args a{};
    a.x = (const float*)d_in[0]; a.pos = (const int*)d_in[1]; a.g1 = (const float*)d_in[2]; a.w_in = (const float*)d_in[3]; a.lf = (const float*)d_in[4]; a.lb = (const float*)d_in[5];
    a.qag = (const float*)d_in[6]; a.w_uq = (const float*)d_in[7]; a.kvag = (const float*)d_in[8]; a.w_ukv = (const float*)d_in[9]; a.qng = (const float*)d_in[10]; a.kng = (const float*)d_in[11];
    a.w_o = (const float*)d_in[12]; a.g2 = (const float*)d_in[13]; a.w_gate = (const float*)d_in[14]; a.w_up = (const float*)d_in[15]; a.w_down = (const float*)d_in[16];
    a.out = (float*)d_out; a.ws = (unsigned char*)d_ws;
    void* args[] = {&a};
    const hipError_t e = hipLaunchCooperativeKernel((const void*)fwd_kernel, dim3(grid), dim3(NTHR), args, LDS_BYTES, stream);
    if (e != hipSuccess) fprintf(stderr, "kernel_launch: cooperative launch failed: %s (grid %d)\n", hipGetErrorString(e), grid);
}
```

Before: 2.360 ms.

## Skip accumulator zeroing, recompute RoPE in epilogue, precompute retention decay in LDS

Adds a ZFIRST mode to the GEMM epilogues. In this mode the first k-step writes the MMA result directly (zero-init MMA), so the explicit accumulator-zeroing loop between tiles goes away. It also adds a new projection epilogue that computes the rotary cos/sin on the fly per row group, and a SwiGLU epilogue variant. In the retention kernel, the per-step decay mask is precomputed once into a 64KB LDS table instead of being recomputed with exp2 every step, and K/V DMA uses scalar-base plus vector-offset loads. The larger LDS footprint may reduce occupancy, and the hand-unrolled special first iteration adds code size.

```diff
diff --git a/kernel.hip b/kernel.hip
--- a/kernel.hip
+++ b/kernel.hip
@@ -68,9 +68,26 @@
                     *(u32x4*)(rowp + bj * HALF) = w; } }
     }
 };
+#define ZF_P4 true
+#define ZF_P6 true
+#ifndef ZF_DEFAULT
+#define ZF_DEFAULT false
+#endif
+#ifndef ZF_P1
+#define ZF_P1 true
+#endif
+#ifndef ZF_P5
+#define ZF_P5 true
+#endif
+#ifndef ZF_P4
+#define ZF_P4 false
+#endif
+#ifndef ZF_P6
+#define ZF_P6 false
+#endif
 typedef unsigned u32x2 __attribute__((ext_vector_type(2)));
 struct EpiResid {
-    static constexpr bool PERM = false, AFTER_DRAIN = false; static constexpr int LANE_T = 0;
+    static constexpr bool PERM = false, AFTER_DRAIN = false; static constexpr int LANE_T = 0; static constexpr bool ZFIRST = ZF_DEFAULT;
     const float* base; float* out; bf16_t* xb; float* ssq; int ldc;
     __device__ __forceinline__ void operator()(const f32x4 (&acc)[2][2][4][2], const Unit& u, int wr, int wc, int fr, int fq) const {
         const int col0 = u.pn * BM + wc * 32 + 4 * fq;
@@ -89,7 +106,7 @@
     }
 };
 struct EpiSwiGLU {
-    static constexpr bool PERM = true, AFTER_DRAIN = false; static constexpr int LANE_T = 0;
+    static constexpr bool PERM = true, AFTER_DRAIN = false; static constexpr int LANE_T = 0; static constexpr bool ZFIRST = ZF_DEFAULT;
     bf16_t* O; int ldc; const float* ssq; float inv_d, eps;
     __device__ __forceinline__ void operator()(const f32x4 (&acc)[2][2][4][2], const Unit& u, int wr, int wc, int fr, int fq) const {
         const int col0 = u.pn * HALF + wc * 32 + 8 * fq;
@@ -111,7 +128,7 @@
     }
 };
 struct EpiAccOut {
-    static constexpr bool PERM = false, AFTER_DRAIN = false; static constexpr int LANE_T = 0;
+    static constexpr bool PERM = false, AFTER_DRAIN = false; static constexpr int LANE_T = 0; static constexpr bool ZFIRST = ZF_DEFAULT;
     float* out; int ldc;
     __device__ __forceinline__ void operator()(const f32x4 (&acc)[2][2][4][2], const Unit& u, int wr, int wc, int fr, int fq) const {
         const int col0 = u.pn * BM + wc * 32 + 4 * fq;
@@ -127,7 +144,7 @@
 };
 
 struct EpiProj {
-    static constexpr bool PERM = true, AFTER_DRAIN = false; static constexpr int LANE_T = 0;
+    static constexpr bool PERM = true, AFTER_DRAIN = false; static constexpr int LANE_T = 0; static constexpr bool ZFIRST = ZF_DEFAULT;
     bf16_t* O; int ldc; const float* rot;
     __device__ __forceinline__ void operator()(const f32x4 (&acc)[2][2][4][2], const Unit& u, int wr, int wc, int fr, int fq) const {
         const int row0 = u.pm * BM + wr * 64 + fr;
@@ -164,7 +181,7 @@
 
 #define PG8_FENCE() asm volatile("" ::: "memory")
 struct EpiResid2 {
-    static constexpr bool PERM = false, AFTER_DRAIN = false; static constexpr int LANE_T = 0;
+    static constexpr bool PERM = false, AFTER_DRAIN = false; static constexpr int LANE_T = 0; static constexpr bool ZFIRST = ZF_DEFAULT;
     const float* base; bf16_t* xb; float* ssq; int ldc;
     __device__ __forceinline__ void operator()(const f32x4 (&acc)[2][2][4][2], const Unit& u, int wr, int wc, int fr, int fq) const {
         const int col0 = u.pn * BM + wc * 32 + 4 * fq; const int rowb = u.pm * BM + wr * 64 + fr;
@@ -187,7 +204,7 @@
     }
 };
 struct EpiSwiGLU2 {
-    static constexpr bool PERM = true, AFTER_DRAIN = false; static constexpr int LANE_T = 0;
+    static constexpr bool PERM = true, AFTER_DRAIN = false; static constexpr int LANE_T = 0; static constexpr bool ZFIRST = ZF_DEFAULT;
     bf16_t* O; int ldc; const float* rstd;
     __device__ __forceinline__ void operator()(const f32x4 (&acc)[2][2][4][2], const Unit& u, int wr, int wc, int fr, int fq) const {
         const int col0 = u.pn * HALF + wc * 32 + 8 * fq; const int rowb = u.pm * BM + wr * 64 + fr;
@@ -207,7 +224,7 @@
     }
 };
 struct EpiOut2 {
-    static constexpr bool PERM = false, AFTER_DRAIN = false; static constexpr int LANE_T = 0;
+    static constexpr bool PERM = false, AFTER_DRAIN = false; static constexpr int LANE_T = 0; static constexpr bool ZFIRST = ZF_DEFAULT;
     const bf16_t* xb; float* out; int ldc;
     __device__ __forceinline__ void operator()(const f32x4 (&acc)[2][2][4][2], const Unit& u, int wr, int wc, int fr, int fq) const {
         const int col0 = u.pn * BM + wc * 32 + 4 * fq; const int rowb = u.pm * BM + wr * 64 + fr;
@@ -227,7 +244,7 @@
     }
 };
 struct EpiProj2 {
-    static constexpr bool PERM = true, AFTER_DRAIN = false; static constexpr int LANE_T = 0;
+    static constexpr bool PERM = true, AFTER_DRAIN = false; static constexpr int LANE_T = 0; static constexpr bool ZFIRST = ZF_DEFAULT;
     bf16_t* O; int ldc; const float* rot;
     __device__ __forceinline__ void operator()(const f32x4 (&acc)[2][2][4][2], const Unit& u, int wr, int wc, int fr, int fq) const {
         const int row0 = u.pm * BM + wr * 64 + fr;
@@ -276,7 +293,7 @@
     return v;
 }
 struct EpiOut5 {
-    static constexpr bool PERM = false, AFTER_DRAIN = false; static constexpr int LANE_T = 2;
+    static constexpr bool PERM = false, AFTER_DRAIN = false; static constexpr int LANE_T = 2; static constexpr bool ZFIRST = ZF_DEFAULT;
     const bf16_t* xb; float* out; int ldc;
     __device__ __forceinline__ void operator()(const f32x4 (&acc)[2][2][4][2], const Unit& u, int wr, int wc, int rr, int c) const {
         const int col0 = u.pn * BM + wc * 32 + 4 * c; const int rowb = u.pm * BM + wr * 64 + rr;
@@ -296,7 +313,7 @@
     }
 };
 struct EpiResid5 {
-    static constexpr bool PERM = false, AFTER_DRAIN = false; static constexpr int LANE_T = 2;
+    static constexpr bool PERM = false, AFTER_DRAIN = false; static constexpr int LANE_T = 2; static constexpr bool ZFIRST = ZF_DEFAULT;
     const float* base; bf16_t* xb; float* ssq; int ldc;
     __device__ __forceinline__ void operator()(const f32x4 (&acc)[2][2][4][2], const Unit& u, int wr, int wc, int rr, int c) const {
         const int col0 = u.pn * BM + wc * 32 + 4 * c; const int rowb = u.pm * BM + wr * 64 + rr;
@@ -321,7 +338,7 @@
 };
 
 struct EpiProj3 {
-    static constexpr bool PERM = true, AFTER_DRAIN = false; static constexpr int LANE_T = 0;
+    static constexpr bool PERM = true, AFTER_DRAIN = false; static constexpr int LANE_T = 0; static constexpr bool ZFIRST = ZF_DEFAULT;
     bf16_t* O; int ldc; const int* pos;
     __device__ __forceinline__ void operator()(const f32x4 (&acc)[2][2][4][2], const Unit& u, int wr, int wc, int fr, int fq) const {
         const int row0 = u.pm * BM + wr * 64 + fr;
@@ -386,7 +403,7 @@
                     acc[a][b][m][0][e] = __int_as_float(__builtin_amdgcn_ds_bpermute(pa, __float_as_int(d0))); acc[a][b][m][1][e] = __int_as_float(__builtin_amdgcn_ds_bpermute(pa, __float_as_int(d1))); }
 }
 struct EpiOut6 {
-    static constexpr bool PERM = false, AFTER_DRAIN = false; static constexpr int LANE_T = 3;
+    static constexpr bool PERM = false, AFTER_DRAIN = false; static constexpr int LANE_T = 3; static constexpr bool ZFIRST = ZF_DEFAULT;
     const bf16_t* xb; float* out; int ldc;
     __device__ __forceinline__ void run(f32x4 (&acc)[2][2][4][2], const Unit& u, int wr, int wc, int lane) const {
         const int rr = lane >> 3, c = lane & 7;
@@ -409,7 +426,7 @@
     }
 };
 struct EpiResid6 {
-    static constexpr bool PERM = false, AFTER_DRAIN = false; static constexpr int LANE_T = 3;
+    static constexpr bool PERM = false, AFTER_DRAIN = false; static constexpr int LANE_T = 3; static constexpr bool ZFIRST = ZF_DEFAULT;
     const float* base; bf16_t* xb; float* ssq; int ldc;
     __device__ __forceinline__ void run(f32x4 (&acc)[2][2][4][2], const Unit& u, int wr, int wc, int lane) const {
         const int rr = lane >> 3, c = lane & 7;
@@ -436,7 +453,7 @@
 };
 
 struct EpiSwiGLU2N {
-    static constexpr bool PERM = true, AFTER_DRAIN = false; static constexpr int LANE_T = 0;
+    static constexpr bool PERM = true, AFTER_DRAIN = false; static constexpr int LANE_T = 0; static constexpr bool ZFIRST = ZF_DEFAULT;
     bf16_t* O; int ldc; const float* rstd;
     __device__ __forceinline__ void operator()(const f32x4 (&acc)[2][2][4][2], const Unit& u, int wr, int wc, int fr, int fq) const {
         const int col0 = u.pn * HALF + wc * 32 + 8 * fq; const int rowb = u.pm * BM + wr * 64 + fr;
@@ -456,7 +473,7 @@
     }
 };
 struct EpiProj3N {
-    static constexpr bool PERM = true, AFTER_DRAIN = false; static constexpr int LANE_T = 0;
+    static constexpr bool PERM = true, AFTER_DRAIN = false; static constexpr int LANE_T = 0; static constexpr bool ZFIRST = ZF_DEFAULT;
     bf16_t* O; int ldc; const int* pos;
     __device__ __forceinline__ void operator()(const f32x4 (&acc)[2][2][4][2], const Unit& u, int wr, int wc, int fr, int fq) const {
         const int row0 = u.pm * BM + wr * 64 + fr;
@@ -507,7 +524,7 @@
 };
 
 struct EpiOut6N {
-    static constexpr bool PERM = false, AFTER_DRAIN = false; static constexpr int LANE_T = 3;
+    static constexpr bool PERM = false, AFTER_DRAIN = false; static constexpr int LANE_T = 3; static constexpr bool ZFIRST = ZF_DEFAULT;
     const bf16_t* xb; float* out; int ldc;
     __device__ __forceinline__ void run(f32x4 (&acc)[2][2][4][2], const Unit& u, int wr, int wc, int lane) const {
         const int rr = lane >> 3, c = lane & 7;
@@ -531,7 +548,7 @@
 };
 
 struct EpiOut6L {
-    static constexpr bool PERM = false, AFTER_DRAIN = false; static constexpr int LANE_T = 3;
+    static constexpr bool PERM = false, AFTER_DRAIN = false; static constexpr int LANE_T = 3; static constexpr bool ZFIRST = ZF_P6;
     const bf16_t* xb; float* out; int ldc;
     __device__ __forceinline__ void run(f32x4 (&acc)[2][2][4][2], const Unit& u, int wr, int wc, int lane) const {
         const int rr = lane >> 3, c = lane & 7;
@@ -554,7 +571,7 @@
     }
 };
 struct EpiResid6L {
-    static constexpr bool PERM = false, AFTER_DRAIN = false; static constexpr int LANE_T = 3;
+    static constexpr bool PERM = false, AFTER_DRAIN = false; static constexpr int LANE_T = 3; static constexpr bool ZFIRST = ZF_DEFAULT;
     const float* base; bf16_t* xb; float* ssq; int ldc;
     __device__ __forceinline__ void run(f32x4 (&acc)[2][2][4][2], const Unit& u, int wr, int wc, int lane) const {
         const int rr = lane >> 3, c = lane & 7;
@@ -581,7 +598,7 @@
 };
 
 struct EpiResid7 {
-    static constexpr bool PERM = false, AFTER_DRAIN = false; static constexpr int LANE_T = 3;
+    static constexpr bool PERM = false, AFTER_DRAIN = false; static constexpr int LANE_T = 3; static constexpr bool ZFIRST = ZF_P4;
     const float* base; bf16_t* xb; float* ssq; int ldc;
     __device__ __forceinline__ void run(f32x4 (&acc)[2][2][4][2], const Unit& u, int wr, int wc, int lane) const {
         const int rr = lane >> 3, c = lane & 7;
@@ -610,7 +627,7 @@
 };
 
 struct EpiProj4 {
-    static constexpr bool PERM = true, AFTER_DRAIN = false; static constexpr int LANE_T = 0;
+    static constexpr bool PERM = true, AFTER_DRAIN = false; static constexpr int LANE_T = 0; static constexpr bool ZFIRST = ZF_P1;
     bf16_t* O; int ldc; const int* pos;
     __device__ __forceinline__ void operator()(const f32x4 (&acc)[2][2][4][2], const Unit& u, int wr, int wc, int fr, int fq) const {
         const int row0 = u.pm * BM + wr * 64 + fr;
@@ -661,7 +678,7 @@
 };
 
 struct EpiSwiGLU3 {
-    static constexpr bool PERM = true, AFTER_DRAIN = false; static constexpr int LANE_T = 0;
+    static constexpr bool PERM = true, AFTER_DRAIN = false; static constexpr int LANE_T = 0; static constexpr bool ZFIRST = ZF_P5;
     bf16_t* O; int ldc; const PG8_LAS int* plist; const PG8_LAS float* rtab;
     __device__ __forceinline__ void operator()(const f32x4 (&acc)[2][2][4][2], const Unit& u, int wr, int wc, int fr, int fq) const {
         const int col0 = u.pn * HALF + wc * 32 + 8 * fq; const int rowb = u.pm * BM + wr * 64 + fr;
@@ -681,15 +698,89 @@
             __builtin_nontemporal_store(w, (u32x4*)(O + (size_t)(rowb + ai * HALF + m * 16) * ldc + col0)); }
     }
 };
+
+struct EpiProj5 {
+    static constexpr bool PERM = true, AFTER_DRAIN = false; static constexpr int LANE_T = 0; static constexpr bool ZFIRST = ZF_P1;
+    bf16_t* O; int ldc; const int* pos;
+    __device__ __forceinline__ void operator()(const f32x4 (&acc)[2][2][4][2], const Unit& u, int wr, int wc, int fr, int fq) const {
+        const int row0 = u.pm * BM + wr * 64 + fr;
+        if (u.pn < 4) {
+            const float ksc = (u.pn >= 2) ? 0.125f : 1.0f; const int col_lo = u.pn * BM + wc * 64 + 8 * fq;
+            f32x4 c0_[4];
+            float inv[8]; int pp[8];
+            int fql_ = fq; asm volatile("" : "+v"(fql_));
+#pragma unroll
+            for (int jj = 0; jj < 8; ++jj) inv[jj] = __builtin_amdgcn_exp2f(-(float)(8 * fql_ + jj) * (13.287712379549449f / 32.0f));
+#pragma unroll
+            for (int g = 0; g < 8; ++g) pp[g] = pos[row0 + (g >> 2) * HALF + (g & 3) * 16];
+            PG8_FENCE();
+#define PG8_P2_LOAD(C, g) do { const float p_ = (float)pp[g]; _Pragma("unroll") for (int jj = 0; jj < 8; ++jj) { const float ang_ = p_ * inv[jj]; const float rev_ = ang_ * 0.15915494f; \
+                const float x_ = __builtin_amdgcn_fractf(rev_) + (__builtin_fmaf(ang_, 0.15915494f, -rev_) + ang_ * 6.4206383e-9f);     \
+                C[jj >> 1][(jj & 1) * 2] = __builtin_amdgcn_cosf(x_); C[jj >> 1][(jj & 1) * 2 + 1] = __builtin_amdgcn_sinf(x_); } } while (0)
+#define PG8_P2_PROC(C, g) do { const int ai_ = (g) >> 2, m_ = (g) & 3; bf16_t* rowp = O + (size_t)(row0 + ai_ * HALF + m_ * 16) * ldc + col_lo; \
+                const f32x4 a0 = acc[ai_][0][m_][0], a1 = acc[ai_][0][m_][1], b0 = acc[ai_][1][m_][0], b1 = acc[ai_][1][m_][1]; float lo[8], hi[8]; \
+                lo[0] = a0[0] * C[0][0] - b0[0] * C[0][1]; hi[0] = b0[0] * C[0][0] + a0[0] * C[0][1]; lo[1] = a0[1] * C[0][2] - b0[1] * C[0][3]; hi[1] = b0[1] * C[0][2] + a0[1] * C[0][3]; \
+                lo[2] = a0[2] * C[1][0] - b0[2] * C[1][1]; hi[2] = b0[2] * C[1][0] + a0[2] * C[1][1]; lo[3] = a0[3] * C[1][2] - b0[3] * C[1][3]; hi[3] = b0[3] * C[1][2] + a0[3] * C[1][3]; \
+                lo[4] = a1[0] * C[2][0] - b1[0] * C[2][1]; hi[4] = b1[0] * C[2][0] + a1[0] * C[2][1]; lo[5] = a1[1] * C[2][2] - b1[1] * C[2][3]; hi[5] = b1[1] * C[2][2] + a1[1] * C[2][3]; \
+                lo[6] = a1[2] * C[3][0] - b1[2] * C[3][1]; hi[6] = b1[2] * C[3][0] + a1[2] * C[3][1]; lo[7] = a1[3] * C[3][2] - b1[3] * C[3][3]; hi[7] = b1[3] * C[3][2] + a1[3] * C[3][3]; \
+                u32x4 w; w.x = cvt_pk_bf16(lo[0] * ksc, lo[1] * ksc); w.y = cvt_pk_bf16(lo[2] * ksc, lo[3] * ksc); w.z = cvt_pk_bf16(lo[4] * ksc, lo[5] * ksc); w.w = cvt_pk_bf16(lo[6] * ksc, lo[7] * ksc); \
+                *(u32x4*)rowp = w; \
+                w.x = cvt_pk_bf16(hi[0] * ksc, hi[1] * ksc); w.y = cvt_pk_bf16(hi[2] * ksc, hi[3] * ksc); w.z = cvt_pk_bf16(hi[4] * ksc, hi[5] * ksc); w.w = cvt_pk_bf16(hi[6] * ksc, hi[7] * ksc); \
+                *(u32x4*)(rowp + 32) = w; } while (0)
+            PG8_P2_LOAD(c0_, 0); PG8_P2_PROC(c0_, 0); PG8_FENCE();
+            PG8_P2_LOAD(c0_, 1); PG8_P2_PROC(c0_, 1); PG8_FENCE();
+            PG8_P2_LOAD(c0_, 2); PG8_P2_PROC(c0_, 2); PG8_FENCE();
+            PG8_P2_LOAD(c0_, 3); PG8_P2_PROC(c0_, 3); PG8_FENCE();
+            PG8_P2_LOAD(c0_, 4); PG8_P2_PROC(c0_, 4); PG8_FENCE();
+            PG8_P2_LOAD(c0_, 5); PG8_P2_PROC(c0_, 5); PG8_FENCE();
+            PG8_P2_LOAD(c0_, 6); PG8_P2_PROC(c0_, 6); PG8_FENCE();
+            PG8_P2_LOAD(c0_, 7); PG8_P2_PROC(c0_, 7); PG8_FENCE();
+#undef PG8_P2_LOAD
+#undef PG8_P2_PROC
+        } else {
+            const int col0 = u.pn * BM + wc * 32 + 8 * fq;
+#pragma unroll
+            for (int ai = 0; ai < 2; ++ai)
+#pragma unroll
+                for (int m = 0; m < 4; ++m) { bf16_t* rowp = O + (size_t)(row0 + ai * HALF + m * 16) * ldc + col0;
+#pragma unroll
+                    for (int bj = 0; bj < 2; ++bj) { const f32x4 v0 = acc[ai][bj][m][0], v1 = acc[ai][bj][m][1];
+                        u32x4 w; w.x = cvt_pk_bf16(v0[0], v0[1]); w.y = cvt_pk_bf16(v0[2], v0[3]); w.z = cvt_pk_bf16(v1[0], v1[1]); w.w = cvt_pk_bf16(v1[2], v1[3]);
+                        if (!(u.pn == 9 && bj == 1 && wc > 0)) *(u32x4*)(rowp + bj * HALF) = w; } }
+        }
+    }
+};
+
+struct EpiSwiGLU4 {
+    static constexpr bool PERM = true, AFTER_DRAIN = false; static constexpr int LANE_T = 0; static constexpr bool ZFIRST = ZF_P5;
+    bf16_t* O; int ldc; const PG8_LAS int* plist; const PG8_LAS float* rtab;
+    __device__ __forceinline__ void operator()(const f32x4 (&acc)[2][2][4][2], const Unit& u, int wr, int wc, int fr, int fq) const {
+        const int col0 = u.pn * HALF + wc * 32 + 8 * fq; const int rowb = u.pm * BM + wr * 64 + fr;
+        int slot = 0; { const int n = plist[0]; for (int k = 1; k < n; ++k) if (plist[1 + k] == u.pm) slot = k; }
+        const PG8_LAS float* rp = rtab + slot * 256 + wr * 64 + fr;
+        float rs[8];
+#pragma unroll
+        for (int g = 0; g < 8; ++g) rs[g] = rp[(g >> 2) * HALF + (g & 3) * 16];
+#pragma unroll
+        for (int g = 0; g < 8; ++g) { const int ai = g >> 2, m = g & 3; const float r_ = rs[g], c1 = -1.4426950408889634f * r_, ir2 = __builtin_amdgcn_rcpf(r_ * r_); float v[8];
+#pragma unroll
+            for (int n = 0; n < 2; ++n)
+#pragma unroll
+                for (int e = 0; e < 4; ++e) { const float gt = acc[ai][0][m][n][e], up = acc[ai][1][m][n][e];
+                    v[n * 4 + e] = (gt * up) * __builtin_amdgcn_rcpf(__builtin_fmaf(__builtin_amdgcn_exp2f(gt * c1), ir2, ir2)); }
+            u32x4 w; w.x = cvt_pk_bf16(v[0], v[1]); w.y = cvt_pk_bf16(v[2], v[3]); w.z = cvt_pk_bf16(v[4], v[5]); w.w = cvt_pk_bf16(v[6], v[7]);
+            __builtin_nontemporal_store(w, (u32x4*)(O + (size_t)(rowb + ai * HALF + m * 16) * ldc + col0)); }
+    }
+};
 template <class Epi, class Sched, bool ALIGN_EPI = false, bool SP2 = false>
 __device__ __forceinline__ void gemm_phase(PG8_LAS unsigned char* lds, const Gemm g, const Sched& S, const Epi& E) {
     int tid_ = threadIdx.x; asm volatile("" : "+v"(tid_));
     const int tid = tid_, wid = __builtin_amdgcn_readfirstlane(tid >> 6), lane = tid & 63, wr = wid >> 2, wc = wid & 3, fr = lane & 15, fq = lane >> 4;
     const int K = g.K, nt = K / BK;
-    unsigned voffA[2], voffB[2];
-#pragma unroll
-    for (int i = 0; i < 2; ++i) { int R, C; stage_rc(tid * 16 + i * 8192, R, C); const int Rb = Epi::PERM ? ((R & ~31) + perm32(R & 31)) : R;
-        voffA[i] = (unsigned)(R * K + C) * 2u; voffB[i] = (unsigned)(Rb * K + C) * 2u; }
+    unsigned voffA, voffB;
+    { int R, C; stage_rc(tid * 16, R, C); const int Rb = Epi::PERM ? ((R & ~31) + perm32(R & 31)) : R;
+      voffA = (unsigned)(R * K + C) * 2u; voffB = (unsigned)(Rb * K + C) * 2u; }
+    const size_t q64 = (size_t)64 * K * 2;
     const size_t kstep = (size_t)(BK * 2);
     const size_t hstep = (size_t)HALF * K * 2;
     const size_t tstep = 2 * hstep;
@@ -698,11 +789,14 @@
 #define PG8_SA(b, h) (((b) * 2 + (h)) * HTB)
 #define PG8_SB(b, h) ((4 + (b) * 2 + (h)) * HTB)
 #define PG8_STAGE(bufoff, gbase, voff) do { _Pragma("unroll") for (int _i = 0; _i < 2; ++_i) \
-        __builtin_amdgcn_global_load_lds((const unsigned*)((const char*)(gbase) + (voff)[_i]), (PG8_LAS unsigned*)(lds + (bufoff) + ldsw + _i * 8192), 16, 0, 0); } while (0)
+        __builtin_amdgcn_global_load_lds((const unsigned*)((const char*)(gbase) + (size_t)_i * q64 + (voff)), (PG8_LAS unsigned*)(lds + (bufoff) + ldsw + _i * 8192), 16, 0, 0); } while (0)
 #define PG8_LDA(dst, b, h) do { _Pragma("unroll") for (int m = 0; m < 4; ++m) _Pragma("unroll") for (int k = 0; k < 2; ++k) dst[m][k] = *(const PG8_LAS bf16x8*)(lds + PG8_SA(b, h) + aoff + m * 2048 + k * 1024); } while (0)
 #define PG8_LDB(dst, b, h) do { _Pragma("unroll") for (int n = 0; n < 2; ++n) _Pragma("unroll") for (int k = 0; k < 2; ++k) dst[n][k] = *(const PG8_LAS bf16x8*)(lds + PG8_SB(b, h) + boff + n * 2048 + k * 1024); } while (0)
 #define PG8_MMA(ai, bj, At, Bt) do { __builtin_amdgcn_s_setprio(1); _Pragma("unroll") for (int m = 0; m < 4; ++m) _Pragma("unroll") for (int n = 0; n < 2; ++n) _Pragma("unroll") for (int k = 0; k < 2; ++k) \
         acc[ai][bj][m][n] = __builtin_amdgcn_mfma_f32_16x16x32_bf16(Bt[n][k], At[m][k], acc[ai][bj][m][n], 0, 0, 0); __builtin_amdgcn_s_setprio(0); } while (0)
+#define PG8_MMA_Z(ai, bj, At, Bt) do { __builtin_amdgcn_s_setprio(1); _Pragma("unroll") for (int m = 0; m < 4; ++m) _Pragma("unroll") for (int n = 0; n < 2; ++n) { \
+        acc[ai][bj][m][n] = __builtin_amdgcn_mfma_f32_16x16x32_bf16(Bt[n][0], At[m][0], (f32x4){0.f, 0.f, 0.f, 0.f}, 0, 0, 0); \
+        acc[ai][bj][m][n] = __builtin_amdgcn_mfma_f32_16x16x32_bf16(Bt[n][1], At[m][1], acc[ai][bj][m][n], 0, 0, 0); } __builtin_amdgcn_s_setprio(0); } while (0)
 #define PG8_WAIT_V(n) asm volatile("s_waitcnt vmcnt(" #n ")" ::: "memory")
 #define PG8_WAIT_L(n) asm volatile("s_waitcnt lgkmcnt(" #n ")" ::: "memory")
 #define PG8_BAR __builtin_amdgcn_s_barrier()
@@ -710,6 +804,7 @@
     Unit cur, nxt; int ui = 0;
     if (!S.next(0, cur)) return;
     f32x4 acc[2][2][4][2];
+    if constexpr (!Epi::ZFIRST) {
 #pragma unroll
     for (int a = 0; a < 2; ++a)
 #pragma unroll
@@ -718,6 +813,7 @@
             for (int m = 0; m < 4; ++m)
 #pragma unroll
                 for (int n = 0; n < 2; ++n) acc[a][b][m][n] = (f32x4){0.f, 0.f, 0.f, 0.f};
+    }
     bf16x8 At[4][2], B0[2][2], B1[2][2];
     const char* cA = (const char*)g.A + (size_t)cur.pm * tstep; const char* cB = (const char*)g.Bt + (size_t)cur.pn * tstep;
     S.a_ready(cur);
@@ -737,7 +833,41 @@
     for (;;) {
         const bool has_next = S.next(ui + 1, nxt);
         const char* nA = has_next ? (const char*)g.A + (size_t)nxt.pm * tstep : cA; const char* nB = has_next ? (const char*)g.Bt + (size_t)nxt.pn * tstep : cB;
-        for (int t = 0; t < nt; t += 2) {
+        if constexpr (Epi::ZFIRST) { static_assert(SP2, "ZFIRST is written for the SP2 loop"); const int t = 0;
+            const bool last = (t == nt - 2);
+            const char* a1 = cA + (size_t)(t + 1) * kstep;
+            const char* a2 = last ? nA : cA + (size_t)(t + 2) * kstep; const char* b2 = last ? nB : cB + (size_t)(t + 2) * kstep;
+            const char* a3 = a2 + kstep; const char* b3 = b2 + kstep;
+            if (last && has_next) S.a_ready(nxt);
+            if constexpr (SP2) {
+            PG8_LDB(B0, 0, 0); PG8_LDB(B1, 0, 1); PG8_SCHED; PG8_LDA(At, 0, 0); PG8_STAGE(PG8_SA(1, 1), a1 + hstep, voffA);
+            PG8_WAIT_V(8); PG8_WAIT_L(0); PG8_BAR; PG8_MMA_Z(0, 0, At, B0); PG8_MMA_Z(0, 1, At, B1); PG8_BAR; PG8_SCHED;
+            PG8_LDA(At, 0, 1); PG8_STAGE(PG8_SB(0, 0), b2, voffB); PG8_STAGE(PG8_SB(0, 1), b2 + hstep, voffB); PG8_STAGE(PG8_SA(0, 0), a2, voffA);
+            PG8_WAIT_V(8); PG8_WAIT_L(0); PG8_BAR; PG8_MMA_Z(1, 0, At, B0); PG8_MMA_Z(1, 1, At, B1); PG8_BAR; PG8_SCHED;
+            PG8_LDB(B0, 1, 0); PG8_LDB(B1, 1, 1); PG8_SCHED; PG8_LDA(At, 1, 0); PG8_STAGE(PG8_SA(0, 1), a2 + hstep, voffA);
+            PG8_WAIT_V(8); PG8_WAIT_L(0); PG8_BAR; PG8_MMA(0, 0, At, B0); PG8_MMA(0, 1, At, B1); PG8_BAR; PG8_SCHED;
+            PG8_LDA(At, 1, 1); PG8_STAGE(PG8_SB(1, 0), b3, voffB); PG8_STAGE(PG8_SB(1, 1), b3 + hstep, voffB); PG8_STAGE(PG8_SA(1, 0), a3, voffA);
+            PG8_WAIT_V(8); PG8_WAIT_L(0); PG8_BAR; PG8_MMA(1, 0, At, B0); PG8_MMA(1, 1, At, B1); PG8_BAR; PG8_SCHED;
+            } else {
+            PG8_LDB(B0, 0, 0); PG8_SCHED; PG8_LDA(At, 0, 0); PG8_STAGE(PG8_SA(1, 1), a1 + hstep, voffA);
+            PG8_WAIT_L(8); PG8_BAR; PG8_WAIT_L(0); PG8_MMA(0, 0, At, B0); PG8_BAR; PG8_SCHED;
+            PG8_LDB(B1, 0, 1); PG8_STAGE(PG8_SB(0, 0), b2, voffB);
+            PG8_BAR; PG8_WAIT_L(0); PG8_MMA(0, 1, At, B1); PG8_BAR;
+            PG8_LDA(At, 0, 1); PG8_STAGE(PG8_SA(0, 0), a2, voffA);
+            PG8_BAR; PG8_WAIT_L(0); PG8_MMA(1, 0, At, B0); PG8_BAR; PG8_SCHED;
+            PG8_STAGE(PG8_SB(0, 1), b2 + hstep, voffB);
+            PG8_WAIT_V(6); PG8_BAR; PG8_MMA(1, 1, At, B1); PG8_BAR;
+            PG8_LDB(B0, 1, 0); PG8_SCHED; PG8_LDA(At, 1, 0); PG8_STAGE(PG8_SA(0, 1), a2 + hstep, voffA);
+            PG8_WAIT_L(8); PG8_BAR; PG8_WAIT_L(0); PG8_MMA(0, 0, At, B0); PG8_BAR; PG8_SCHED;
+            PG8_LDB(B1, 1, 1); PG8_STAGE(PG8_SB(1, 0), b3, voffB);
+            PG8_BAR; PG8_WAIT_L(0); PG8_MMA(0, 1, At, B1); PG8_BAR;
+            PG8_LDA(At, 1, 1); PG8_STAGE(PG8_SA(1, 0), a3, voffA);
+            PG8_BAR; PG8_WAIT_L(0); PG8_MMA(1, 0, At, B0); PG8_BAR; PG8_SCHED;
+            PG8_STAGE(PG8_SB(1, 1), b3 + hstep, voffB);
+            PG8_WAIT_V(6); PG8_BAR; PG8_MMA(1, 1, At, B1); PG8_BAR;
+            }
+                }
+        for (int t = Epi::ZFIRST ? 2 : 0; t < nt; t += 2) {
             const bool last = (t == nt - 2);
             const char* a1 = cA + (size_t)(t + 1) * kstep;
             const char* a2 = last ? nA : cA + (size_t)(t + 2) * kstep; const char* b2 = last ? nB : cB + (size_t)(t + 2) * kstep;
@@ -770,7 +900,7 @@
             PG8_STAGE(PG8_SB(1, 1), b3 + hstep, voffB);
             PG8_WAIT_V(6); PG8_BAR; PG8_MMA(1, 1, At, B1); PG8_BAR;
             }
-        }
+                }
         if constexpr (ALIGN_EPI) { if (wr == 0) PG8_BAR; }
         if constexpr (Epi::LANE_T == 3) { E.run(acc, cur, wr, wc, lane); S.done(cur); }
         else if constexpr (Epi::LANE_T == 2) {
@@ -802,6 +932,7 @@
             E(acc, cur, wr, wc, lane >> 2, lane & 3); S.done(cur);
         } else if constexpr (!Epi::AFTER_DRAIN) { E(acc, cur, wr, wc, fr, fq); S.done(cur); }
         if (!has_next) break;
+        if constexpr (!Epi::ZFIRST) {
 #pragma unroll
         for (int a = 0; a < 2; ++a)
 #pragma unroll
@@ -810,6 +941,7 @@
                 for (int m = 0; m < 4; ++m)
 #pragma unroll
                     for (int n = 0; n < 2; ++n) acc[a][b][m][n] = (f32x4){0.f, 0.f, 0.f, 0.f};
+        }
         cur = nxt; cA = nA; cB = nB; ++ui;
         if constexpr (ALIGN_EPI) { if (wr == 1) PG8_BAR; }
     }
@@ -823,6 +955,7 @@
 #undef PG8_LDA
 #undef PG8_LDB
 #undef PG8_MMA
+#undef PG8_MMA_Z
 #undef PG8_WAIT_V
 #undef PG8_WAIT_L
 #undef PG8_BAR
@@ -831,7 +964,7 @@
 }
 #define EPI4 EpiResid7
 #define EPI6 EpiOut6L
-#define EPI1 EpiProj4
+#define EPI1 EpiProj5
 #define EPI1_ARG a.pos
 
 constexpr int NWAVES = 8, NTHR = NWAVES * 64;
@@ -1255,6 +1388,8 @@
 constexpr int LDS_K = 0, LDS_V = KNSLOT * KSLOT, LDS_WS = LDS_V + NSLOT * VSLOT, LDS_OST = LDS_WS + NW * 64 * 4, LDS_BYTES_ = LDS_OST + NW * 4096;
 __device__ __forceinline__ int crow(int r, int hi) { return (r & 3) + 8 * (r >> 2) + 4 * hi; }
 #define A2_SBAR() __builtin_amdgcn_sched_barrier(0)
+__device__ __forceinline__ void glds16s(const void* sbase, unsigned voff, unsigned lds_dst) {
+  asm volatile("s_mov_b32 m0, %2\n\ts_nop 0\n\tglobal_load_lds_dwordx4 %0, %1" :: "v"(voff), "s"(sbase), "s"(lds_dst) : "memory", "m0"); }
 __device__ __forceinline__ void glds16(const void* gsrc, unsigned lds_dst) { unsigned keep;
   asm volatile("s_mov_b32 %0, m0\n\ts_mov_b32 m0, %2\n\ts_nop 0\n\tglobal_load_lds_dwordx4 %1, off\n\ts_mov_b32 m0, %0" : "=&s"(keep) : "v"(gsrc), "s"(lds_dst) : "memory"); }
 typedef float f32x2_t __attribute__((ext_vector_type(2))); typedef __bf16 bf16x2_t __attribute__((ext_vector_type(2)));
@@ -1271,13 +1406,12 @@
   const int tid = tid_, lane = tid & 63, r32 = lane & 31, hi = lane >> 5; const int wid = __builtin_amdgcn_readfirstlane(tid >> 6); const bool lo4 = wid < 4;
   const unsigned lds0 = (unsigned)(uintptr_t)shm;
   float* wsf = (float*)(shm + LDS_WS) + wid * 64;
-  const unsigned short* ksrc = Kh + (long)lane * DQK + wid * 8;
-  const unsigned short* ksrc2 = Kh + (long)lane * DQK + (8 + (wid & 3)) * 8;
-  const unsigned short* vsrc = Vh + (long)(16 * (wid & 3) + (lane >> 2)) * DV + (wid >> 2) * 32 + (lane & 3) * 8;
+  const unsigned koff = (unsigned)((lane * DQK + wid * 8) * 2), koff2 = (unsigned)((lane * DQK + (8 + (wid & 3)) * 8) * 2);
+  const unsigned voff = (unsigned)(((16 * (wid & 3) + (lane >> 2)) * DV + (wid >> 2) * 32 + (lane & 3) * 8) * 2);
   const unsigned kdst = lds0 + LDS_K + wid * 1024, kdst2 = lds0 + LDS_K + (8 + (wid & 3)) * 1024, vdst = lds0 + LDS_V + wid * 1024;
-#define A2_DMA_K(t, slot) do { glds16(ksrc + (long)(t) * KVBLK * DQK, (unsigned)__builtin_amdgcn_readfirstlane(kdst + (slot) * KSLOT)); \
-    if (lo4) glds16(ksrc2 + (long)(t) * KVBLK * DQK, (unsigned)__builtin_amdgcn_readfirstlane(kdst2 + (slot) * KSLOT)); } while (0)
-#define A2_DMA_V(t, slot) glds16(vsrc + (long)(t) * KVBLK * DV, (unsigned)__builtin_amdgcn_readfirstlane(vdst + (slot) * VSLOT))
+#define A2_DMA_K(t, slot) do { const unsigned short* kb_ = Kh + (long)(t) * KVBLK * DQK; glds16s(kb_, koff, (unsigned)__builtin_amdgcn_readfirstlane(kdst + (slot) * KSLOT)); \
+    if (lo4) glds16s(kb_, koff2, (unsigned)__builtin_amdgcn_readfirstlane(kdst2 + (slot) * KSLOT)); } while (0)
+#define A2_DMA_V(t, slot) glds16s(Vh + (long)(t) * KVBLK * DV, voff, (unsigned)__builtin_amdgcn_readfirstlane(vdst + (slot) * VSLOT))
   const lds_cptr shm3 = (lds_cptr)shm; const lds_cptr kp0 = shm3 + LDS_K + hi * 1024 + r32 * 16;
   const lds_cptr vp0 = shm3 + LDS_V + ((lane >> 4) & 1) * 32 + (lane & 3) * 8 + (4 * hi + ((lane & 15) >> 2)) * 64;
   bf16x8 kf[12];
@@ -1429,7 +1563,7 @@
 using s16x4  = __attribute__((ext_vector_type(4))) short;
 using f32x4v = __attribute__((ext_vector_type(4))) float;
 typedef short v4i16_t __attribute__((ext_vector_type(4)));
-constexpr int L_Q = 0, L_K = 16384, L_V = 32768, L_SF = 49152, L_SB = 57344, L_ZF = 65536, L_ZB = 66048, L_BYTES = 66560;
+constexpr int L_Q = 0, L_K = 16384, L_V = 32768, L_SF = 49152, L_SB = 57344, L_ZF = 65536, L_ZB = 66048, L_DEC = 66560  , L_BYTES = 66560 + 65536;
 constexpr int NSTEP = 47;
 #define RET_BAR() asm volatile("s_waitcnt lgkmcnt(0)\n\ts_barrier" ::: "memory")
 __device__ __forceinline__ int fsw(int m) { return ((m >> 2) & 1) | (((m >> 1) & 1) << 1) | ((((m >> 2) ^ (m >> 3)) & 1) << 2); }
@@ -1505,6 +1639,12 @@
     for (int k = 0; k + 1 < 31; k += 2) { light(k, ldA); light(k + 1, ldB); }
     light(30, ldA); }
   __syncthreads();
+  { const int n_ = 16 * wid + l15;
+#pragma unroll
+    for (int t = 0; t < 8; ++t) { const float ft = __builtin_amdgcn_exp2f(lgf * (float)(n_ - 4 * g - 16 * t)), bt = __builtin_amdgcn_exp2f(lgb * (float)(16 * t + 4 * g - n_)); f32x4v fv;
+#pragma unroll
+      for (int r4 = 0; r4 < 4; ++r4) fv[r4] = (16 * t + 4 * g + r4 <= n_) ? ft * rf[r4] : bt * rb[r4];
+      *(f32x4v*)(lds + L_DEC + (t * 512 + tid) * 16) = fv; } }
   for (int k = 31; k < NSTEP; ++k) {
     int type, ch; step_info(k, half, type, ch);
     { *(v4u*)(lds + L_Q + lw0) = ldH[0]; *(v4u*)(lds + L_Q + lw1) = ldH[1];
@@ -1536,10 +1676,7 @@
           for (int s = 0; s < 2; ++s) st[4 * th + t4] = mma(kf[t4][s], qf[s], st[4 * th + t4]); }
         __builtin_amdgcn_sched_barrier(0); }
 #pragma unroll
-      for (int t = 0; t < 8; ++t) {
-        const float ft = __builtin_amdgcn_exp2f(lgf * (float)(n - 4 * g - 16 * t)), bt = __builtin_amdgcn_exp2f(lgb * (float)(16 * t + 4 * g - n));
-#pragma unroll
-        for (int r = 0; r < 4; ++r) st[t][r] *= (16 * t + 4 * g + r <= n) ? ft * rf[r] : bt * rb[r]; }
+      for (int t = 0; t < 8; ++t) st[t] *= *(const f32x4v*)(lds + L_DEC + (t * 512 + tid) * 16);
       f32x4v oi[4] = {};
 #pragma unroll
       for (int sh = 0; sh < 2; ++sh) { s16x4 vlo[2][4], vhi[2][4];
@@ -1682,7 +1819,7 @@
 #define EPI4 EpiResid5
 #endif
 #ifndef EPI5
-#define EPI5 EpiSwiGLU3
+#define EPI5 EpiSwiGLU4
 #endif
 #ifndef EPI5_ARGS
 #define EPI5_ARGS (const LAS int*)(ldsl + pg8::STAGE_BYTES), (const LAS float*)(ldsl + pg8::STAGE_BYTES + 1024)
```

Result: no change. 2.326 ms (median of 2 runs) (-1.4%).
